# Kernel tuning notes

Hardware: AMD Instinct MI355X
Metric: run time of the kernel (lower is better)

## Reference

```python
"""Hybrid bidirectional encoder trunk with parallel head groups (Hymba-style).

Each of DEPTH layers: x += 1/2 SwiGLU(RMSNorm(x)); x += W_out concat[mLSTM | DiffAttn | NeighbourhoodAttn | S5](W_in RMSNorm(x)); x += 1/2 SwiGLU(RMSNorm(x)). A final RMSNorm closes the trunk.
Inputs : x_prompt (BATCH, SEQ, D_MODEL), x_sample (DEC_BATCH, DEC_SEQ, D_MODEL), weights stacked over DEPTH.
Outputs: (y_prompt (BATCH, SEQ, D_MODEL), y_sample (DEC_BATCH, DEC_SEQ, D_MODEL)).
"""
import math
import jax, jax.numpy as jnp
from jax import lax
import numpy as np

D_MODEL = 2048
BATCH = 2
SEQ = 8192
DEPTH = 2
DEC_BATCH = 8
DEC_SEQ = 4096

GRID_W = 64
MIX_W = D_MODEL
GROUP_W = MIX_W // 4
D_FF = 5632
NORM_EPS = 1e-6

MLSTM_HEADS = 4
MLSTM_DH = GROUP_W // MLSTM_HEADS
MLSTM_CHUNK = 64
MLSTM_CONV = 5
MLSTM_GATES = 4 * MLSTM_HEADS

DIFF_HEADS = 4
DIFF_DH = GROUP_W // (2 * DIFF_HEADS)
Q_BLOCK = 128
ROPE_THETA = 10000.0

NA_HEADS = 8
NA_DH = GROUP_W // NA_HEADS
NA_WIN_ROWS = 8
NA_WIN_W = 16

S5_GROUP_CH = 16
S5_GROUPS = GROUP_W // S5_GROUP_CH
S5_STATE = 64

SPLIT_SIZES = (GROUP_W, GROUP_W, GROUP_W, GROUP_W, MLSTM_GATES, GROUP_W, GROUP_W, GROUP_W, GROUP_W, GROUP_W, GROUP_W, GROUP_W)
IN_W = 11 * GROUP_W + MLSTM_GATES


def rmsnorm(x, g):
    xf = x.astype(jnp.float32)
    y = xf * lax.rsqrt(jnp.mean(xf * xf, axis=-1, keepdims=True) + NORM_EPS)
    return (y * g.astype(jnp.float32)).astype(x.dtype)


def swiglu(x, wg, wu, wd):
    return (jax.nn.silu(x @ wg) * (x @ wu)) @ wd


def rope_tables(T):
    inv = 1.0 / (ROPE_THETA ** (jnp.arange(0, DIFF_DH, 2, dtype=jnp.float32) / DIFF_DH))
    ang = jnp.arange(T, dtype=jnp.float32)[:, None] * inv[None, :]
    return jnp.cos(ang), jnp.sin(ang)


def apply_rope(x, cos, sin):
    half = DIFF_DH // 2
    xf = x.astype(jnp.float32)
    x1, x2 = xf[..., :half], xf[..., half:]
    c = cos[None, :, None, None, :]
    s = sin[None, :, None, None, :]
    return jnp.concatenate([x1 * c - x2 * s, x2 * c + x1 * s], axis=-1).astype(x.dtype)


def centred_dwconv(x, w, b):
    K = w.shape[0]
    pad = K // 2
    T = x.shape[1]
    xp = jnp.pad(x, ((0, 0), (pad, pad), (0, 0)))
    acc = xp[:, 0:T] * w[0]
    for j in range(1, K):
        acc = acc + xp[:, j:j + T] * w[j]
    return acc + b


def mlstm_direction(q, k, v, ig, fg):
    """Chunkwise-parallel stabilised mLSTM, one direction.
    q, k, v: (B, H, T, d) float32 (k pre-scaled by d^-1/2); ig, fg: (B, H, T) gate pre-activations."""
    Bsz, H, T, d = q.shape
    L = MLSTM_CHUNK
    nc = T // L
    qc = q.reshape(Bsz, H, nc, L, d)
    kc = k.reshape(Bsz, H, nc, L, d)
    vc = v.reshape(Bsz, H, nc, L, d)
    ic = ig.reshape(Bsz, H, nc, L)
    b = jnp.cumsum(jax.nn.log_sigmoid(fg).reshape(Bsz, H, nc, L), axis=-1)
    g = b[..., -1]
    a = g[..., None] - b + ic

    def step(carry, xs):
        C, n, m = carry
        k_j, v_j, a_j, g_j = xs
        m_new = jnp.maximum(g_j + m, jnp.max(a_j, axis=-1))
        decay = jnp.exp(g_j + m - m_new)
        w = jnp.exp(a_j - m_new[..., None])
        C_new = decay[..., None, None] * C + jnp.einsum('bhl,bhld,bhle->bhde', w, k_j, v_j)
        n_new = decay[..., None] * n + jnp.einsum('bhl,bhld->bhd', w, k_j)
        return (C_new, n_new, m_new), (C, n, m)

    init = (jnp.zeros((Bsz, H, d, d), jnp.float32), jnp.zeros((Bsz, H, d), jnp.float32), jnp.zeros((Bsz, H), jnp.float32))
    xs = (jnp.moveaxis(kc, 2, 0), jnp.moveaxis(vc, 2, 0), jnp.moveaxis(a, 2, 0), jnp.moveaxis(g, 2, 0))
    _, (C_prev, n_prev, m_prev) = lax.scan(step, init, xs)
    C_prev = jnp.moveaxis(C_prev, 0, 2)
    n_prev = jnp.moveaxis(n_prev, 0, 2)
    m_prev = jnp.moveaxis(m_prev, 0, 2)

    inter = b + m_prev[..., None]
    mask = jnp.tril(jnp.ones((L, L), dtype=bool))
    dlog = jnp.where(mask, b[..., :, None] - b[..., None, :] + ic[..., None, :], -jnp.inf)
    m_t = jnp.maximum(inter, jnp.max(dlog, axis=-1))
    S = jnp.einsum('bhnld,bhnsd->bhnls', qc, kc) * jnp.exp(dlog - m_t[..., None])
    s_inter = jnp.exp(inter - m_t)
    num = s_inter[..., None] * jnp.einsum('bhnld,bhnde->bhnle', qc, C_prev) + jnp.einsum('bhnls,bhnse->bhnle', S, vc)
    den = jnp.abs(s_inter * jnp.einsum('bhnld,bhnd->bhnl', qc, n_prev) + jnp.sum(S, axis=-1))
    den = jnp.maximum(den, jnp.exp(-m_t))
    return (num / den[..., None]).reshape(Bsz, H, T, d)


def mlstm_mixer(q, k, v, o, gates, conv_w, conv_b, gate_bias, norm_g):
    Bsz, T, _ = q.shape
    qk = jax.nn.silu(centred_dwconv(jnp.concatenate([q, k], axis=-1), conv_w, conv_b))
    q, k = qk[..., :GROUP_W], qk[..., GROUP_W:]

    def heads(t):
        return t.astype(jnp.float32).reshape(Bsz, T, MLSTM_HEADS, MLSTM_DH).transpose(0, 2, 1, 3)

    qh, kh, vh = heads(q), heads(k) * (MLSTM_DH ** -0.5), heads(v)
    gt = (gates.astype(jnp.float32) + gate_bias.astype(jnp.float32)).transpose(0, 2, 1)
    ig_f, fg_f, ig_b, fg_b = jnp.split(gt, 4, axis=1)
    h_f = mlstm_direction(qh, kh, vh, ig_f, fg_f)
    fl = lambda t: jnp.flip(t, axis=2)
    h_b = fl(mlstm_direction(fl(qh), fl(kh), fl(vh), fl(ig_b), fl(fg_b)))
    h = (h_f + h_b).transpose(0, 2, 1, 3)
    h = h * lax.rsqrt(jnp.mean(h * h, axis=-1, keepdims=True) + NORM_EPS)
    h = h * norm_g.astype(jnp.float32).reshape(MLSTM_HEADS, MLSTM_DH)
    h = h.reshape(Bsz, T, GROUP_W)
    return (h * jax.nn.sigmoid(o.astype(jnp.float32))).astype(o.dtype)


def diff_attention(q, k, v, lam_params, norm_g, cos, sin, layer_idx):
    Bsz, T, _ = q.shape
    qh = apply_rope(q.reshape(Bsz, T, DIFF_HEADS, 2, DIFF_DH), cos, sin)
    kh = apply_rope(k.reshape(Bsz, T, DIFF_HEADS, 2, DIFF_DH), cos, sin)
    vh = v.reshape(Bsz, T, DIFF_HEADS, 2 * DIFF_DH)
    lam_init = 0.8 - 0.6 * math.exp(-0.3 * layer_idx)
    lp = lam_params.astype(jnp.float32)
    lam = jnp.exp(jnp.sum(lp[0] * lp[1])) - jnp.exp(jnp.sum(lp[2] * lp[3])) + lam_init
    scale = DIFF_DH ** -0.5
    nb = T // Q_BLOCK
    qb = jnp.moveaxis(qh.reshape(Bsz, nb, Q_BLOCK, DIFF_HEADS, 2, DIFF_DH), 1, 0)

    def block(q_blk):
        s = jnp.einsum('bqhid,bkhid->bhiqk', q_blk, kh).astype(jnp.float32) * scale
        p = jax.nn.softmax(s, axis=-1)
        w = p[:, :, 0] - lam * p[:, :, 1]
        return jnp.einsum('bhqk,bkhe->bqhe', w.astype(vh.dtype), vh)

    out = lax.map(block, qb)
    out = jnp.moveaxis(out, 0, 1).reshape(Bsz, T, DIFF_HEADS, 2 * DIFF_DH)
    out = rmsnorm(out, norm_g) * (1.0 - lam_init)
    return out.reshape(Bsz, T, GROUP_W)


def neighbourhood_attention(q, k, v, rpb):
    Bsz, T, _ = q.shape
    rows = T // GRID_W
    kr = min(NA_WIN_ROWS, rows)
    qg = q.reshape(Bsz, rows, GRID_W, NA_HEADS, NA_DH)
    kg = k.reshape(Bsz, rows, GRID_W, NA_HEADS, NA_DH)
    vg = v.reshape(Bsz, rows, GRID_W, NA_HEADS, NA_DH)
    r_idx = jnp.arange(rows)
    row_start = jnp.clip(r_idx - kr // 2, 0, rows - kr)
    c_idx = jnp.arange(GRID_W)
    col_start = jnp.clip(c_idx - NA_WIN_W // 2, 0, GRID_W - NA_WIN_W)
    col_idx = col_start[:, None] + jnp.arange(NA_WIN_W)[None, :]
    col_off = col_idx - c_idx[:, None] + (NA_WIN_W - 1)
    col_bias = rpb.astype(jnp.float32)[:, :, col_off]
    scale = NA_DH ** -0.5

    def row_block(args):
        r, rs, q_r = args
        k_rows = lax.dynamic_slice_in_dim(kg, rs, kr, axis=1)
        v_rows = lax.dynamic_slice_in_dim(vg, rs, kr, axis=1)
        k_sel = k_rows[:, :, col_idx]
        v_sel = v_rows[:, :, col_idx]
        row_off = rs + jnp.arange(kr) - r + (NA_WIN_ROWS - 1)
        bias = col_bias[:, row_off].transpose(0, 2, 1, 3)
        s = jnp.einsum('bchd,bkcwhd->bhckw', q_r, k_sel).astype(jnp.float32) * scale + bias[None]
        p = jax.nn.softmax(s.reshape(Bsz, NA_HEADS, GRID_W, kr * NA_WIN_W), axis=-1)
        p = p.reshape(Bsz, NA_HEADS, GRID_W, kr, NA_WIN_W)
        return jnp.einsum('bhckw,bkcwhd->bchd', p.astype(v_sel.dtype), v_sel)

    out = lax.map(row_block, (r_idx, row_start, jnp.moveaxis(qg, 1, 0)))
    return jnp.moveaxis(out, 0, 1).reshape(Bsz, T, GROUP_W)


def ssm_combine(e1, e2):
    a1, b1 = e1
    a2, b2 = e2
    return a2 * a1, a2 * b1 + b2


def s5_mixer(u, lam_re, lam_im, log_step, b_re, b_im, c_re, c_im, d_skip, glu_w, glu_b):
    Bsz, T, _ = u.shape
    f32 = jnp.float32
    u_t = jnp.moveaxis(u.astype(f32).reshape(Bsz, T, S5_GROUPS, S5_GROUP_CH), 1, 0)
    u_c = u_t.astype(jnp.complex64)
    b_mat = lax.complex(b_re.astype(f32), b_im.astype(f32))
    c_mat = lax.complex(c_re.astype(f32), c_im.astype(f32))

    def run(direction, seq):
        lam = lax.complex(lam_re[direction].astype(f32), lam_im[direction].astype(f32))
        step = jnp.exp(log_step[direction].astype(f32))[:, None]
        lam_bar = jnp.exp(lam * step)
        b_bar = ((lam_bar - 1.0) / lam)[..., None] * b_mat
        bu = jnp.einsum('tbgc,gpc->tbgp', seq, b_bar)
        a = jnp.broadcast_to(lam_bar[None, None], (T, 1, S5_GROUPS, S5_STATE))
        _, states = lax.associative_scan(ssm_combine, (a, bu), axis=0)
        return states

    s = run(0, u_c) + jnp.flip(run(1, jnp.flip(u_c, axis=0)), axis=0)
    y = jnp.einsum('tbgp,gcp->tbgc', s, c_mat).real + d_skip.astype(f32) * u_t
    y = jnp.moveaxis(y, 0, 1).reshape(Bsz, T, GROUP_W)
    z = jax.nn.gelu(y)
    out = z * jax.nn.sigmoid(z @ glu_w.astype(f32) + glu_b.astype(f32))
    return out.astype(u.dtype)


def encoder_trunk(x, w):
    T = x.shape[1]
    cos, sin = rope_tables(T)
    split_points = [int(p) for p in np.cumsum(SPLIT_SIZES)[:-1]]
    for l in range(DEPTH):
        x = x + 0.5 * swiglu(rmsnorm(x, w['ffn1_norm'][l]), w['ffn1_w_gate'][l], w['ffn1_w_up'][l], w['ffn1_w_down'][l])
        h = rmsnorm(x, w['mix_norm'][l])
        proj = h @ w['w_in'][l]
        mq, mk, mv, mo, mg, dq, dk, dv, nq, nk, nv, su = jnp.split(proj, split_points, axis=-1)
        y_a = mlstm_mixer(mq, mk, mv, mo, mg, w['mlstm_conv_w'][l], w['mlstm_conv_b'][l], w['mlstm_gate_bias'][l], w['mlstm_norm'][l])
        y_b = diff_attention(dq, dk, dv, w['diff_lambda'][l], w['diff_norm'][l], cos, sin, l)
        y_c = neighbourhood_attention(nq, nk, nv, w['na_rpb'][l])
        y_d = s5_mixer(su, w['s5_lambda_re'][l], w['s5_lambda_im'][l], w['s5_log_step'][l], w['s5_b_re'][l], w['s5_b_im'][l], w['s5_c_re'][l], w['s5_c_im'][l], w['s5_d'][l], w['s5_glu_w'][l], w['s5_glu_b'][l])
        mixed = jnp.concatenate([y_a, y_b.astype(x.dtype), y_c.astype(x.dtype), y_d], axis=-1)
        x = x + mixed @ w['w_out'][l]
        x = x + 0.5 * swiglu(rmsnorm(x, w['ffn2_norm'][l]), w['ffn2_w_gate'][l], w['ffn2_w_up'][l], w['ffn2_w_down'][l])
    return rmsnorm(x, w['final_norm'])


def setup_inputs(seed: int = 0) -> dict:
    key = jax.random.key(seed)
    ks = jax.random.split(key, 40)
    f32 = jnp.float32
    nrm = lambda k, shape, scale: jax.random.normal(k, shape, f32) * scale
    gain = lambda k, shape: 1.0 + 0.02 * jax.random.normal(k, shape, f32)
    ib = nrm(ks[10], (DEPTH, 2, MLSTM_HEADS), 0.1)
    fb = jnp.linspace(3.0, 6.0, MLSTM_HEADS, dtype=f32)[None, None, :] + nrm(ks[11], (DEPTH, 2, MLSTM_HEADS), 0.1)
    mlstm_gate_bias = jnp.concatenate([ib[:, 0], fb[:, 0], ib[:, 1], fb[:, 1]], axis=-1)
    s5_lambda_im = math.pi * jnp.arange(S5_STATE, dtype=f32) + nrm(ks[16], (DEPTH, 2, S5_GROUPS, S5_STATE), 0.01)
    return {
        'x_prompt': nrm(ks[0], (BATCH, SEQ, D_MODEL), 1.0),
        'x_sample': nrm(ks[1], (DEC_BATCH, DEC_SEQ, D_MODEL), 1.0),
        'ffn1_norm': gain(ks[2], (DEPTH, D_MODEL)),
        'ffn1_w_gate': nrm(ks[3], (DEPTH, D_MODEL, D_FF), D_MODEL ** -0.5),
        'ffn1_w_up': nrm(ks[4], (DEPTH, D_MODEL, D_FF), D_MODEL ** -0.5),
        'ffn1_w_down': nrm(ks[5], (DEPTH, D_FF, D_MODEL), D_FF ** -0.5),
        'mix_norm': gain(ks[6], (DEPTH, D_MODEL)),
        'w_in': nrm(ks[7], (DEPTH, D_MODEL, IN_W), D_MODEL ** -0.5),
        'mlstm_conv_w': nrm(ks[8], (DEPTH, MLSTM_CONV, 2 * GROUP_W), MLSTM_CONV ** -0.5),
        'mlstm_conv_b': nrm(ks[9], (DEPTH, 2 * GROUP_W), 0.02),
        'mlstm_gate_bias': mlstm_gate_bias,
        'mlstm_norm': gain(ks[12], (DEPTH, GROUP_W)),
        'diff_lambda': nrm(ks[13], (DEPTH, 4, DIFF_DH), 0.1),
        'diff_norm': gain(ks[14], (DEPTH, 2 * DIFF_DH)),
        'na_rpb': nrm(ks[15], (DEPTH, NA_HEADS, 2 * NA_WIN_ROWS - 1, 2 * NA_WIN_W - 1), 0.02),
        's5_lambda_re': -0.5 + nrm(ks[17], (DEPTH, 2, S5_GROUPS, S5_STATE), 0.01),
        's5_lambda_im': s5_lambda_im,
        's5_log_step': jax.random.uniform(ks[18], (DEPTH, 2, S5_GROUPS), f32, math.log(1e-3), math.log(1e-1)),
        's5_b_re': nrm(ks[19], (DEPTH, S5_GROUPS, S5_STATE, S5_GROUP_CH), (2 * S5_GROUP_CH) ** -0.5),
        's5_b_im': nrm(ks[20], (DEPTH, S5_GROUPS, S5_STATE, S5_GROUP_CH), (2 * S5_GROUP_CH) ** -0.5),
        's5_c_re': nrm(ks[21], (DEPTH, S5_GROUPS, S5_GROUP_CH, S5_STATE), (2 * S5_STATE) ** -0.5),
        's5_c_im': nrm(ks[22], (DEPTH, S5_GROUPS, S5_GROUP_CH, S5_STATE), (2 * S5_STATE) ** -0.5),
        's5_d': nrm(ks[23], (DEPTH, S5_GROUPS, S5_GROUP_CH), 1.0),
        's5_glu_w': nrm(ks[24], (DEPTH, GROUP_W, GROUP_W), GROUP_W ** -0.5),
        's5_glu_b': nrm(ks[25], (DEPTH, GROUP_W), 0.02),
        'w_out': nrm(ks[26], (DEPTH, MIX_W, D_MODEL), MIX_W ** -0.5),
        'ffn2_norm': gain(ks[27], (DEPTH, D_MODEL)),
        'ffn2_w_gate': nrm(ks[28], (DEPTH, D_MODEL, D_FF), D_MODEL ** -0.5),
        'ffn2_w_up': nrm(ks[29], (DEPTH, D_MODEL, D_FF), D_MODEL ** -0.5),
        'ffn2_w_down': nrm(ks[30], (DEPTH, D_FF, D_MODEL), D_FF ** -0.5),
        'final_norm': gain(ks[31], (D_MODEL,)),
    }


def reference(x_prompt, x_sample, ffn1_norm, ffn1_w_gate, ffn1_w_up, ffn1_w_down, mix_norm, w_in, mlstm_conv_w, mlstm_conv_b, mlstm_gate_bias, mlstm_norm, diff_lambda, diff_norm, na_rpb, s5_lambda_re, s5_lambda_im, s5_log_step, s5_b_re, s5_b_im, s5_c_re, s5_c_im, s5_d, s5_glu_w, s5_glu_b, w_out, ffn2_norm, ffn2_w_gate, ffn2_w_up, ffn2_w_down, final_norm):
    weights = dict(ffn1_norm=ffn1_norm, ffn1_w_gate=ffn1_w_gate, ffn1_w_up=ffn1_w_up, ffn1_w_down=ffn1_w_down,
                   mix_norm=mix_norm, w_in=w_in, mlstm_conv_w=mlstm_conv_w, mlstm_conv_b=mlstm_conv_b,
                   mlstm_gate_bias=mlstm_gate_bias, mlstm_norm=mlstm_norm, diff_lambda=diff_lambda, diff_norm=diff_norm,
                   na_rpb=na_rpb, s5_lambda_re=s5_lambda_re, s5_lambda_im=s5_lambda_im, s5_log_step=s5_log_step,
                   s5_b_re=s5_b_re, s5_b_im=s5_b_im, s5_c_re=s5_c_re, s5_c_im=s5_c_im, s5_d=s5_d,
                   s5_glu_w=s5_glu_w, s5_glu_b=s5_glu_b, w_out=w_out, ffn2_norm=ffn2_norm, ffn2_w_gate=ffn2_w_gate,
                   ffn2_w_up=ffn2_w_up, ffn2_w_down=ffn2_w_down, final_norm=final_norm)
    y_prompt = encoder_trunk(x_prompt, weights)
    y_sample = encoder_trunk(x_sample, weights)
    return (y_prompt, y_sample)
```

## Files before the change

kernel.hip:

```cpp
#include <hip/hip_runtime.h>
#include <cstdio>
#include <cstdint>

#define GAS __attribute__((address_space(1)))
#define LAS __attribute__((address_space(3)))
typedef unsigned short bf16_t;
typedef short bf16x8 __attribute__((ext_vector_type(8)));
typedef float f32x4 __attribute__((ext_vector_type(4)));
typedef float f32x2 __attribute__((ext_vector_type(2)));
typedef float f32x16 __attribute__((ext_vector_type(16)));
typedef unsigned u32x4 __attribute__((ext_vector_type(4)));
typedef unsigned u32x2 __attribute__((ext_vector_type(2)));

constexpr int DM = 2048, DFF = 5632, DEPTH = 2, GWID = 512;
constexpr int T_P = 8192, B_P = 2, T_S = 4096, B_S = 8;
constexpr int M_P = B_P * T_P, M_S = B_S * T_S, MTOT = M_P + M_S;
constexpr float NORM_EPS = 1e-6f;
constexpr int NWAVES = 8;

constexpr size_t MiB = 1u << 20;
constexpr size_t WS_CTL = 0, CTL_ZERO_BYTES = 32 * 1024;
constexpr size_t WS_ROPE = 1 * MiB;
constexpr size_t WS_W = 4 * MiB;
constexpr size_t W_GU1 = WS_W, W_D1 = W_GU1 + 44 * MiB, W_GU2 = W_D1 + 22 * MiB, W_D2 = W_GU2 + 44 * MiB;
constexpr size_t W_IN = W_D2 + 22 * MiB, W_OUT = W_IN + 23 * MiB, W_GLU = W_OUT + 8 * MiB, W_S5MR = W_GLU + 1 * MiB, W_S5P = W_S5MR + 24 * MiB, W_END = W_S5P + 8 * MiB;
constexpr size_t WS_XN = 200 * MiB;
constexpr size_t WS_BIG = 392 * MiB;
constexpr size_t WS_SPARE = 920 * MiB;
constexpr size_t WS_END = 1016 * MiB;
static_assert(W_END <= WS_XN, "weights fit");
constexpr int CW_BAR = 4096;
static_assert((CW_BAR + 3456) * 4 <= (int)CTL_ZERO_BYTES, "barrier words inside the per-call memset");

constexpr int RING_BYTES = 131072;
constexpr int LDSCTL_OFF = RING_BYTES, MISC_OFF = LDSCTL_OFF + 320;
constexpr int LDS_BYTES = 147456;

#define RLX_AGENT __ATOMIC_RELAXED, __HIP_MEMORY_SCOPE_AGENT
#define LDS_WAIT() asm volatile("s_waitcnt lgkmcnt(0)" ::: "memory")
#define VM_WAIT() asm volatile("s_waitcnt vmcnt(0)" ::: "memory")
__device__ __forceinline__ unsigned f2bf(float f) { unsigned u = __builtin_bit_cast(unsigned, f); return (u + 0x7fffu + ((u >> 16) & 1u)) >> 16; }
__device__ __forceinline__ unsigned pk2(float lo, float hi) { return f2bf(lo) | (f2bf(hi) << 16); }
__device__ __forceinline__ float bf2f(unsigned short b) { return __builtin_bit_cast(float, (unsigned)b << 16); }
__device__ __forceinline__ unsigned cvt_pk_bf16(float lo, float hi) { unsigned r; asm volatile("v_cvt_pk_bf16_f32 %0, %1, %2" : "=v"(r) : "v"(lo), "v"(hi)); return r; }
__device__ __forceinline__ float wave_sum(float v) {
#pragma unroll
    for (int o = 1; o < 64; o <<= 1) v += __shfl_xor(v, o);
    return v;
}
__device__ __forceinline__ int opaque_tid(int wave) { int l_; asm volatile("v_mbcnt_lo_u32_b32 %0, -1, 0\n\tv_mbcnt_hi_u32_b32 %0, -1, %0" : "=v"(l_)); return wave * 64 + l_; }
__device__ __forceinline__ float fast_silu(float g) { return g * __builtin_amdgcn_rcpf(1.f + __expf(-g)); }

namespace pg8 {
constexpr int BM = 256, BK = 64, HALF = 128, HTB = HALF * BK * 2, STAGE_BYTES = 8 * HTB, NXCD = 8, WGM = 8;
__host__ __device__ __forceinline__ int lds_byte(int r, int c) { const int st = (r >> 4) * 2 + (c >> 5), rr = r & 15, cc = c & 31, ob = rr * 64 + cc * 2; return st * 1024 + (ob ^ (((ob >> 9) & 1) << 5)); }
__host__ __device__ __forceinline__ void stage_rc(int b, int& R, int& C) { const int st = b / 1024, sb = b % 1024, swz = sb ^ (((sb >> 9) & 1) << 5); R = (st >> 1) * 16 + swz / 64; C = (st & 1) * 32 + (swz % 64) / 2; }
__host__ __device__ __forceinline__ int perm32(int rho) { const int n = rho >> 4, i = rho & 15; return 8 * (i >> 2) + 4 * n + (i & 3); }

struct Unit { int pm, pn; };
struct Gemm { const bf16_t* A; const bf16_t* Bt; int K, lda, ldb; };

struct StaticOrder {
    int nM, nN, nwg, G, c, wgm, rev;
    __host__ __device__ void init(int nM_, int nN_, int G_, int c_, int wgm_ = WGM, int rev_ = 0) { nM = nM_; nN = nN_; nwg = nM * nN; G = G_; c = c_; wgm = wgm_; rev = rev_; }
    __host__ __device__ bool next(int i, Unit& u) const {
        const long L = (long)i * G + c; if (L >= nwg) return false;
        int wgid = rev ? nwg - 1 - (int)L : (int)L;
        const int nig = wgm * nN, gid = wgid / nig, fm = gid * wgm, gsz = (nM - fm) < wgm ? (nM - fm) : wgm;
        u.pm = fm + ((wgid % nig) % gsz); u.pn = (wgid % nig) / gsz; return true;
    }
    __device__ __forceinline__ void a_ready(const Unit&) const {}
    __device__ __forceinline__ void done(const Unit&) const {}
};

template <class Epi, class Sched, bool ALIGN_EPI = false, bool SP2 = false>
__device__ __forceinline__ void gemm_phase(LAS unsigned char* lds, const Gemm g, const Sched& S, const Epi& E, const int wave0) {
    const int tid = opaque_tid(wave0), wid = wave0, lane = tid & 63, wr = wid >> 2, wc = wid & 3, fr = lane & 15, fq = lane >> 4;
    const int K = g.K, nt = K / BK;
    unsigned voffA[2], voffB[2];
#pragma unroll
    for (int i = 0; i < 2; ++i) { int R, C; stage_rc(tid * 16 + i * 8192, R, C); const int Rb = Epi::PERM ? ((R & ~31) + perm32(R & 31)) : R;
        voffA[i] = (unsigned)(R * g.lda + C) * 2u; voffB[i] = (unsigned)(Rb * g.ldb + C) * 2u; }
    const size_t kstep = (size_t)(BK * 2);
    const size_t hstepA = (size_t)HALF * g.lda * 2, hstepB = (size_t)HALF * g.ldb * 2;
    const size_t tstepA = 2 * hstepA, tstepB = 2 * hstepB;
    const unsigned ldsw = (unsigned)wid * 1024u;
    const int aoff = lds_byte(wr * 64 + fr, fq * 8), boff = lds_byte(wc * 32 + fr, fq * 8);
#define PG8_SA(b, h) (((b) * 2 + (h)) * HTB)
#define PG8_SB(b, h) ((4 + (b) * 2 + (h)) * HTB)
#define PG8_STAGE(bufoff, gbase, voff) do { _Pragma("unroll") for (int _i = 0; _i < 2; ++_i) \
        __builtin_amdgcn_global_load_lds((const unsigned*)((const char*)(gbase) + (voff)[_i]), (LAS unsigned*)(lds + (bufoff) + ldsw + _i * 8192), 16, 0, 0); } while (0)
#define PG8_LDA(dst, b, h) do { _Pragma("unroll") for (int m = 0; m < 4; ++m) _Pragma("unroll") for (int k = 0; k < 2; ++k) dst[m][k] = *(const LAS bf16x8*)(lds + PG8_SA(b, h) + aoff + m * 2048 + k * 1024); } while (0)
#define PG8_LDB(dst, b, h) do { _Pragma("unroll") for (int n = 0; n < 2; ++n) _Pragma("unroll") for (int k = 0; k < 2; ++k) dst[n][k] = *(const LAS bf16x8*)(lds + PG8_SB(b, h) + boff + n * 2048 + k * 1024); } while (0)
#define PG8_MMA(ai, bj, At, Bt) do { __builtin_amdgcn_s_setprio(1); _Pragma("unroll") for (int m = 0; m < 4; ++m) _Pragma("unroll") for (int n = 0; n < 2; ++n) _Pragma("unroll") for (int k = 0; k < 2; ++k) \
        acc[ai][bj][m][n] = __builtin_amdgcn_mfma_f32_16x16x32_bf16(Bt[n][k], At[m][k], acc[ai][bj][m][n], 0, 0, 0); __builtin_amdgcn_s_setprio(0); } while (0)
#define PG8_WAIT_V(n) asm volatile("s_waitcnt vmcnt(" #n ")" ::: "memory")
#define PG8_WAIT_L(n) asm volatile("s_waitcnt lgkmcnt(" #n ")" ::: "memory")
#define PG8_BAR __builtin_amdgcn_s_barrier()
#define PG8_SCHED __builtin_amdgcn_sched_barrier(0)
    Unit cur, nxt; int ui = 0;
    if (!S.next(0, cur)) return;
    f32x4 acc[2][2][4][2];
#pragma unroll
    for (int a = 0; a < 2; ++a)
#pragma unroll
        for (int b = 0; b < 2; ++b)
#pragma unroll
            for (int m = 0; m < 4; ++m)
#pragma unroll
                for (int n = 0; n < 2; ++n) acc[a][b][m][n] = (f32x4){0.f, 0.f, 0.f, 0.f};
    bf16x8 At[4][2], B0[2][2], B1[2][2];
    const char* cA = (const char*)g.A + (size_t)cur.pm * tstepA; const char* cB = (const char*)g.Bt + (size_t)cur.pn * tstepB;
    S.a_ready(cur);
    if constexpr (SP2) {
        PG8_STAGE(PG8_SB(0, 0), cB, voffB); PG8_STAGE(PG8_SB(0, 1), cB + hstepB, voffB); PG8_STAGE(PG8_SA(0, 0), cA, voffA); PG8_STAGE(PG8_SA(0, 1), cA + hstepA, voffA);
        if (wr == 1) PG8_BAR;
        PG8_WAIT_V(2); PG8_BAR;
        PG8_STAGE(PG8_SB(1, 0), cB + kstep, voffB); PG8_STAGE(PG8_SA(1, 0), cA + kstep, voffA); PG8_STAGE(PG8_SB(1, 1), cB + hstepB + kstep, voffB);
        PG8_WAIT_V(6); PG8_BAR;
    } else {
        PG8_STAGE(PG8_SB(0, 0), cB, voffB); PG8_STAGE(PG8_SA(0, 0), cA, voffA); PG8_STAGE(PG8_SB(0, 1), cB + hstepB, voffB); PG8_STAGE(PG8_SA(0, 1), cA + hstepA, voffA);
        if (wr == 1) PG8_BAR;
        PG8_WAIT_V(4); PG8_BAR;
        PG8_STAGE(PG8_SB(1, 0), cB + kstep, voffB); PG8_STAGE(PG8_SA(1, 0), cA + kstep, voffA); PG8_STAGE(PG8_SB(1, 1), cB + hstepB + kstep, voffB);
        PG8_WAIT_V(6); PG8_BAR;
    }
    for (;;) {
        const bool has_next = S.next(ui + 1, nxt);
        const char* nA = has_next ? (const char*)g.A + (size_t)nxt.pm * tstepA : cA; const char* nB = has_next ? (const char*)g.Bt + (size_t)nxt.pn * tstepB : cB;
        for (int t = 0; t < nt; t += 2) {
            const bool last = (t == nt - 2);
            const char* a1 = cA + (size_t)(t + 1) * kstep;
            const char* a2 = last ? nA : cA + (size_t)(t + 2) * kstep; const char* b2 = last ? nB : cB + (size_t)(t + 2) * kstep;
            const char* a3 = a2 + kstep; const char* b3 = b2 + kstep;
            if (last && has_next) S.a_ready(nxt);
            if constexpr (SP2) {
            PG8_LDB(B0, 0, 0); PG8_LDB(B1, 0, 1); PG8_SCHED; PG8_LDA(At, 0, 0); PG8_STAGE(PG8_SA(1, 1), a1 + hstepA, voffA);
            PG8_WAIT_V(8); PG8_WAIT_L(0); PG8_BAR; PG8_MMA(0, 0, At, B0); PG8_MMA(0, 1, At, B1); PG8_BAR; PG8_SCHED;
            PG8_LDA(At, 0, 1); PG8_STAGE(PG8_SB(0, 0), b2, voffB); PG8_STAGE(PG8_SB(0, 1), b2 + hstepB, voffB); PG8_STAGE(PG8_SA(0, 0), a2, voffA);
            PG8_WAIT_V(8); PG8_WAIT_L(0); PG8_BAR; PG8_MMA(1, 0, At, B0); PG8_MMA(1, 1, At, B1); PG8_BAR; PG8_SCHED;
            PG8_LDB(B0, 1, 0); PG8_LDB(B1, 1, 1); PG8_SCHED; PG8_LDA(At, 1, 0); PG8_STAGE(PG8_SA(0, 1), a2 + hstepA, voffA);
            PG8_WAIT_V(8); PG8_WAIT_L(0); PG8_BAR; PG8_MMA(0, 0, At, B0); PG8_MMA(0, 1, At, B1); PG8_BAR; PG8_SCHED;
            PG8_LDA(At, 1, 1); PG8_STAGE(PG8_SB(1, 0), b3, voffB); PG8_STAGE(PG8_SB(1, 1), b3 + hstepB, voffB); PG8_STAGE(PG8_SA(1, 0), a3, voffA);
            PG8_WAIT_V(8); PG8_WAIT_L(0); PG8_BAR; PG8_MMA(1, 0, At, B0); PG8_MMA(1, 1, At, B1); PG8_BAR; PG8_SCHED;
            } else {
            PG8_LDB(B0, 0, 0); PG8_SCHED; PG8_LDA(At, 0, 0); PG8_STAGE(PG8_SA(1, 1), a1 + hstepA, voffA);
            PG8_WAIT_L(8); PG8_BAR; PG8_WAIT_L(0); PG8_MMA(0, 0, At, B0); PG8_BAR; PG8_SCHED;
            PG8_LDB(B1, 0, 1); PG8_STAGE(PG8_SB(0, 0), b2, voffB);
            PG8_BAR; PG8_WAIT_L(0); PG8_MMA(0, 1, At, B1); PG8_BAR;
            PG8_LDA(At, 0, 1); PG8_STAGE(PG8_SA(0, 0), a2, voffA);
            PG8_BAR; PG8_WAIT_L(0); PG8_MMA(1, 0, At, B0); PG8_BAR; PG8_SCHED;
            PG8_STAGE(PG8_SB(0, 1), b2 + hstepB, voffB);
            PG8_WAIT_V(6); PG8_BAR; PG8_MMA(1, 1, At, B1); PG8_BAR;
            PG8_LDB(B0, 1, 0); PG8_SCHED; PG8_LDA(At, 1, 0); PG8_STAGE(PG8_SA(0, 1), a2 + hstepA, voffA);
            PG8_WAIT_L(8); PG8_BAR; PG8_WAIT_L(0); PG8_MMA(0, 0, At, B0); PG8_BAR; PG8_SCHED;
            PG8_LDB(B1, 1, 1); PG8_STAGE(PG8_SB(1, 0), b3, voffB);
            PG8_BAR; PG8_WAIT_L(0); PG8_MMA(0, 1, At, B1); PG8_BAR;
            PG8_LDA(At, 1, 1); PG8_STAGE(PG8_SA(1, 0), a3, voffA);
            PG8_BAR; PG8_WAIT_L(0); PG8_MMA(1, 0, At, B0); PG8_BAR; PG8_SCHED;
            PG8_STAGE(PG8_SB(1, 1), b3 + hstepB, voffB);
            PG8_WAIT_V(6); PG8_BAR; PG8_MMA(1, 1, At, B1); PG8_BAR;
            }
        }
        if constexpr (ALIGN_EPI) { if (wr == 0) PG8_BAR; }
        E(acc, cur, wr, wc, fr, fq); S.done(cur);
        if (!has_next) break;
#pragma unroll
        for (int a = 0; a < 2; ++a)
#pragma unroll
            for (int b = 0; b < 2; ++b)
#pragma unroll
                for (int m = 0; m < 4; ++m)
#pragma unroll
                    for (int n = 0; n < 2; ++n) acc[a][b][m][n] = (f32x4){0.f, 0.f, 0.f, 0.f};
        cur = nxt; cA = nA; cB = nB; ++ui;
        if constexpr (ALIGN_EPI) { if (wr == 1) PG8_BAR; }
    }
    PG8_WAIT_V(0);
    if constexpr (!ALIGN_EPI) { if (wr == 0) PG8_BAR; }
    PG8_BAR;
#undef PG8_SA
#undef PG8_SB
#undef PG8_STAGE
#undef PG8_LDA
#undef PG8_LDB
#undef PG8_MMA
#undef PG8_WAIT_V
#undef PG8_WAIT_L
#undef PG8_BAR
#undef PG8_SCHED
}

struct EpiSwiglu {
    static constexpr bool PERM = true;
    bf16_t* H; int ldh;
    __device__ __forceinline__ void operator()(const f32x4 (&acc)[2][2][4][2], const Unit& u, int wr, int wc, int fr, int fq) const {
        const int row0 = u.pm * BM + wr * 64 + fr, col0 = u.pn * HALF + wc * 32 + 8 * fq;
#pragma unroll
        for (int ai = 0; ai < 2; ++ai)
#pragma unroll
            for (int m = 0; m < 4; ++m) {
                bf16_t* rowp = H + (size_t)(row0 + ai * HALF + m * 16) * ldh + col0;
                const f32x4 g0 = acc[ai][0][m][0], g1 = acc[ai][0][m][1], u0 = acc[ai][1][m][0], u1 = acc[ai][1][m][1];
                u32x4 w;
                w.x = cvt_pk_bf16(fast_silu(g0[0]) * u0[0], fast_silu(g0[1]) * u0[1]); w.y = cvt_pk_bf16(fast_silu(g0[2]) * u0[2], fast_silu(g0[3]) * u0[3]);
                w.z = cvt_pk_bf16(fast_silu(g1[0]) * u1[0], fast_silu(g1[1]) * u1[1]); w.w = cvt_pk_bf16(fast_silu(g1[2]) * u1[2], fast_silu(g1[3]) * u1[3]);
                *(u32x4*)rowp = w;
            }
    }
};
struct EpiDelta {
    static constexpr bool PERM = true;
    bf16_t* D; int ldd; float s;
    __device__ __forceinline__ void operator()(const f32x4 (&acc)[2][2][4][2], const Unit& u, int wr, int wc, int fr, int fq) const {
        const int row0 = u.pm * BM + wr * 64 + fr, col0 = u.pn * BM + wc * 32 + 8 * fq;
#pragma unroll
        for (int ai = 0; ai < 2; ++ai)
#pragma unroll
            for (int m = 0; m < 4; ++m) { bf16_t* rowp = D + (size_t)(row0 + ai * HALF + m * 16) * ldd + col0;
#pragma unroll
                for (int bj = 0; bj < 2; ++bj) { const f32x4 v0 = acc[ai][bj][m][0] * s, v1 = acc[ai][bj][m][1] * s;
                    u32x4 w; w.x = cvt_pk_bf16(v0[0], v0[1]); w.y = cvt_pk_bf16(v0[2], v0[3]); w.z = cvt_pk_bf16(v1[0], v1[1]); w.w = cvt_pk_bf16(v1[2], v1[3]);
                    *(u32x4*)(rowp + bj * HALF) = w; } }
    }
};
struct EpiResid {
    static constexpr bool PERM = true;
    float* X; int ldx; float s;
    __device__ __forceinline__ void operator()(const f32x4 (&acc)[2][2][4][2], const Unit& u, int wr, int wc, int fr, int fq) const {
        const int row0 = u.pm * BM + wr * 64 + fr, col0 = u.pn * BM + wc * 32 + 8 * fq;
#pragma unroll
        for (int ai = 0; ai < 2; ++ai)
#pragma unroll
            for (int m = 0; m < 4; ++m) {
                float* rowp = X + (size_t)(row0 + ai * HALF + m * 16) * ldx + col0;
#pragma unroll
                for (int bj = 0; bj < 2; ++bj) {
                    f32x4 a = *(const f32x4*)(rowp + bj * HALF), b = *(const f32x4*)(rowp + bj * HALF + 4);
                    a = a + acc[ai][bj][m][0] * s; b = b + acc[ai][bj][m][1] * s;
                    *(f32x4*)(rowp + bj * HALF) = a; *(f32x4*)(rowp + bj * HALF + 4) = b;
                }
            }
    }
};
}

#define XB_TMO      128
#define XB_XCNT(j)  (256  + 64 * (j))
#define XB_XSUB(j)  (1280 + 64 * (j))
#define XB_XGEN(j)  (2304 + 64 * (j))
#define XB_TOP      3328
#define XB_TOPGEN   3392
#define XCD_BAR_WORDS 3456
#define XB_SPIN_CAP (1u << 18)
__device__ __forceinline__ unsigned xb_ld(unsigned* p)              { return __hip_atomic_load(p, __ATOMIC_RELAXED, __HIP_MEMORY_SCOPE_AGENT); }
__device__ __forceinline__ unsigned xb_add(unsigned* p, unsigned v) { return __hip_atomic_fetch_add(p, v, __ATOMIC_RELAXED, __HIP_MEMORY_SCOPE_AGENT); }
__device__ __forceinline__ unsigned xb_xcc_id() { return (unsigned)__builtin_amdgcn_s_getreg((3 << 11) | 20) & 0xFu; }
#define XB_SPIN(cond, bar) do { unsigned _sp = 0; while (cond) { __builtin_amdgcn_s_sleep(1); \
    if ((++_sp & 255u) == 0u) { if (xb_ld(&(bar)[XB_TMO])) break; if (_sp > XB_SPIN_CAP) { atomicAdd(&(bar)[XB_TMO], 1u); break; } } } } while (0)
struct XcdBarrier { unsigned* bar; unsigned x; volatile LAS unsigned* st; };
__device__ __forceinline__ XcdBarrier xcd_barrier_post(unsigned* bar, volatile LAS unsigned* st) {
    XcdBarrier b; b.bar = bar; b.x = xb_xcc_id(); b.st = st;
    if (threadIdx.x == 0) (void)xb_add(&bar[XB_XCNT(b.x)], 1u);
    return b;
}
__device__ __forceinline__ void xcd_barrier_complete(unsigned* bar, unsigned x, unsigned& nloc, unsigned& nx) {
    const unsigned G = gridDim.x * gridDim.y * gridDim.z;
    unsigned sum, cnt, mine, sp = 0u;
    for (;;) {
        sum = 0u; cnt = 0u; mine = 0u;
#pragma unroll
        for (unsigned j = 0; j < 16; ++j) { const unsigned c = xb_ld(&bar[XB_XCNT(j)]); sum += c; cnt += (c > 0u) ? 1u : 0u; mine = (j == x) ? c : mine; }
        if (sum == G) break;
        __builtin_amdgcn_s_sleep(1);
        if ((++sp & 255u) == 0u) { if (xb_ld(&bar[XB_TMO])) break; if (sp > XB_SPIN_CAP) { atomicAdd(&bar[XB_TMO], 1u); break; } }
    }
    nloc = mine > 0u ? mine : 1u; nx = cnt > 0u ? cnt : 1u;
}
__device__ __forceinline__ void xcd_barrier(const XcdBarrier& b, const int wave) {
    asm volatile("s_waitcnt vmcnt(0)" ::: "memory");
    __syncthreads();
    if (opaque_tid(wave) == 0) {
        unsigned* bar = b.bar;
        __builtin_amdgcn_s_waitcnt(0);
        unsigned nloc = b.st[0], nx = b.st[1];
        if (nloc == 0u) { xcd_barrier_complete(bar, b.x, nloc, nx); b.st[0] = nloc; b.st[1] = nx; }
        const unsigned old = xb_add(&bar[XB_XSUB(b.x)], 1u);
        const unsigned gen = old / nloc;
        if (old + 1u == (gen + 1u) * nloc) {
            __builtin_amdgcn_fence(__ATOMIC_RELEASE, "agent");
            asm volatile("s_waitcnt vmcnt(0)" ::: "memory");
            const unsigned og = xb_add(&bar[XB_TOP], 1u);
            const unsigned tg = og / nx;
            if (og + 1u == (tg + 1u) * nx) xb_add(&bar[XB_TOPGEN], 1u);
            else XB_SPIN(xb_ld(&bar[XB_TOPGEN]) == tg, bar);
            __builtin_amdgcn_fence(__ATOMIC_ACQUIRE, "agent");
            xb_add(&bar[XB_XGEN(b.x)], 1u);
            asm volatile("s_waitcnt vmcnt(0)" ::: "memory");
        } else {
            XB_SPIN(xb_ld(&bar[XB_XGEN(b.x)]) == gen, bar);
            __builtin_amdgcn_fence(__ATOMIC_ACQUIRE, "agent");
            asm volatile("s_waitcnt vmcnt(0)" ::: "memory");
        }
    }
    __syncthreads();
}

struct Frame {
    LAS unsigned char* lds;
    volatile LAS unsigned* MISC;
    int tid, lane, wave, vcu, G;
};
#define PHASE_FRAME(F0) Frame F = (F0); { const int t_ = opaque_tid(F.wave); F.tid = t_; F.lane = t_ & 63; }

__device__ __forceinline__ void tr_item(const float* W, int ldw, bf16_t* WT, int ldt, int k0, int s0, int d0, int nvalid, LAS float* scr, int lane, bool perm = false) {
    if (!perm && nvalid == 32) {
        const int r8 = lane >> 3, n4 = (lane & 7) * 4;
        f32x4 v[8];
#pragma unroll
        for (int i = 0; i < 8; ++i) v[i] = *(const f32x4*)(W + (size_t)(k0 + 8 * i + r8) * ldw + s0 + n4);
#pragma unroll
        for (int i = 0; i < 8; ++i) { LAS float* p = scr + (8 * i + r8) * 33 + n4; p[0] = v[i].x; p[1] = v[i].y; p[2] = v[i].z; p[3] = v[i].w; }
    } else {
        const int c32 = lane & 31, sc = perm ? s0 + (c32 >> 1) + 32 * (c32 & 1) : s0 + c32;
#pragma unroll 8
        for (int i = 0; i < 32; ++i) { const int kk = 2 * i + (lane >> 5); scr[kk * 33 + c32] = (c32 < nvalid) ? W[(size_t)(k0 + kk) * ldw + sc] : 0.f; }
    }
    LDS_WAIT(); asm volatile("" ::: "memory");
    const int c = lane & 7;
#pragma unroll
    for (int j = 0; j < 4; ++j) { const int n = (lane >> 3) + 8 * j; const LAS float* s = scr + (8 * c) * 33 + n;
        u32x4 o; o.x = pk2(s[0 * 33], s[1 * 33]); o.y = pk2(s[2 * 33], s[3 * 33]); o.z = pk2(s[4 * 33], s[5 * 33]); o.w = pk2(s[6 * 33], s[7 * 33]);
        *(u32x4*)(WT + (size_t)(d0 + n) * ldt + k0 + 8 * c) = o; }
    LDS_WAIT(); asm volatile("" ::: "memory");
}

typedef _Float16 f16x4 __attribute__((ext_vector_type(4)));
__device__ __forceinline__ void rms_phase(const Frame& F0, const float* srcP, const float* srcS, const _Float16* srcH, const bf16_t* deltaLo, const bf16_t* deltaHi, const float* g, bf16_t* dst, _Float16* xout) {
    PHASE_FRAME(F0);
    const int gw = F.vcu * NWAVES + F.wave, NGW = F.G * NWAVES;
    f32x4 gv[8];
#pragma unroll
    for (int j = 0; j < 8; ++j) gv[j] = *(const f32x4*)(g + 4 * F.lane + 256 * j);
    for (int m = gw; m < MTOT; m += NGW) {
        f32x4 v[8]; float s = 0.f;
        if (srcH) {
#pragma unroll
            for (int j = 0; j < 8; ++j) { const f16x4 h = *(const f16x4*)(srcH + (size_t)m * DM + 4 * F.lane + 256 * j); v[j] = (f32x4){(float)h.x, (float)h.y, (float)h.z, (float)h.w}; }
        } else {
            const float* xrow = (m < M_P) ? srcP + (size_t)m * DM : srcS + (size_t)(m - M_P) * DM;
#pragma unroll
            for (int j = 0; j < 8; ++j) v[j] = *(const f32x4*)(xrow + 4 * F.lane + 256 * j);
        }
        if (deltaLo) {
            const bf16_t* delta = m < MTOT / 2 ? deltaLo : deltaHi;
#pragma unroll
            for (int j = 0; j < 8; ++j) { const u32x2 d = *(const u32x2*)(delta + (size_t)m * DM + 4 * F.lane + 256 * j);
                v[j].x += __builtin_bit_cast(float, d.x << 16); v[j].y += __builtin_bit_cast(float, d.x & 0xffff0000u); v[j].z += __builtin_bit_cast(float, d.y << 16); v[j].w += __builtin_bit_cast(float, d.y & 0xffff0000u); }
        }
#pragma unroll
        for (int j = 0; j < 8; ++j) s += (v[j].x * v[j].x + v[j].y * v[j].y) + (v[j].z * v[j].z + v[j].w * v[j].w);
        const float r = 1.f / sqrtf(wave_sum(s) * (1.f / DM) + NORM_EPS);
        bf16_t* orow = dst + (size_t)m * DM;
#pragma unroll
        for (int j = 0; j < 8; ++j) {
            if (xout) *(f16x4*)(xout + (size_t)m * DM + 4 * F.lane + 256 * j) = (f16x4){(_Float16)v[j].x, (_Float16)v[j].y, (_Float16)v[j].z, (_Float16)v[j].w};
            const f32x4 y = v[j] * r * gv[j];
            u32x2 o; o.x = pk2(y.x, y.y); o.y = pk2(y.z, y.w);
            *(u32x2*)(orow + 4 * F.lane + 256 * j) = o;
        }
    }
}
__device__ __forceinline__ void final_norm_rows(const Frame& F0, float* OUT, const _Float16* XH, const bf16_t* delta, const float* g, int m0, int m1, int src_base) {
    PHASE_FRAME(F0);
    const int gw = F.vcu * NWAVES + F.wave, NGW = F.G * NWAVES;
    for (int m = m0 + gw; m < m1; m += NGW) {
        f32x4 v[8]; float s = 0.f;
#pragma unroll
        for (int j = 0; j < 8; ++j) { const f16x4 h = *(const f16x4*)(XH + (size_t)(m - src_base) * DM + 4 * F.lane + 256 * j); const u32x2 d = *(const u32x2*)(delta + (size_t)m * DM + 4 * F.lane + 256 * j);
            v[j].x = (float)h.x + __builtin_bit_cast(float, d.x << 16); v[j].y = (float)h.y + __builtin_bit_cast(float, d.x & 0xffff0000u);
            v[j].z = (float)h.z + __builtin_bit_cast(float, d.y << 16); v[j].w = (float)h.w + __builtin_bit_cast(float, d.y & 0xffff0000u);
            s += (v[j].x * v[j].x + v[j].y * v[j].y) + (v[j].z * v[j].z + v[j].w * v[j].w); }
        const float r = 1.f / sqrtf(wave_sum(s) * (1.f / DM) + NORM_EPS);
#pragma unroll
        for (int j = 0; j < 8; ++j) *(f32x4*)(OUT + (size_t)m * DM + 4 * F.lane + 256 * j) = v[j] * r * (*(const f32x4*)(g + 4 * F.lane + 256 * j));
    }
}

__device__ __forceinline__ void convert_ffn_weights(const Frame& F0, const float* wg, const float* wu, const float* wd, bf16_t* GU, bf16_t* D) {
    PHASE_FRAME(F0);
    LAS float* scr = (LAS float*)(F.lds + F.wave * 16384);
    const int gw = F.vcu * NWAVES + F.wave, NGW = F.G * NWAVES;
    constexpr int NB_FF = DFF / 32, KB_DM = DM / 64, I_G = KB_DM * NB_FF;
    constexpr int NB_DM = DM / 32, KB_FF = DFF / 64, I_D = KB_FF * NB_DM;
    for (int it = gw; it < 2 * I_G + I_D; it += NGW) {
        if (it < 2 * I_G) {
            const int up = it >= I_G, r = it - up * I_G, kb = r / NB_FF, nb = r % NB_FF, n0 = nb * 32;
            const int d0 = 256 * (n0 >> 7) + (n0 & 127) + up * 128;
            tr_item(up ? wu : wg, DFF, GU, DM, kb * 64, n0, d0, 32, scr, F.lane);
        } else {
            const int r = it - 2 * I_G, kb = r / NB_DM, nb = r % NB_DM;
            tr_item(wd, DM, D, DFF, kb * 64, nb * 32, nb * 32, 32, scr, F.lane);
        }
    }
}

constexpr int MH = MTOT / 2;
constexpr int IN_W = 5648, IN_WP = 5888, PRJ_LD = 5120;
constexpr int PC_MQ = 0, PC_MK = 512, PC_MV = 1024, PC_MO = 1536, PC_DQ = 2048, PC_DK = 2560, PC_DV = 3072, PC_NQ = 3584, PC_NK = 4096, PC_NV = 4608;
constexpr int S5L = 32, S5NCH = MH / S5L, S5K = 16 * S5L + 256;
constexpr size_t MX_PROJ = WS_BIG, MX_UG = MX_PROJ + 240 * MiB, MX_QKC = MX_UG + 36 * MiB, MX_CST = MX_QKC + 48 * MiB, MX_E = MX_CST + 96 * MiB, MX_Z = MX_E + 24 * MiB;
constexpr size_t MX_GATES = MX_Z + 24 * MiB, MX_NST = MX_GATES + 2 * MiB, MX_MSC = MX_NST + 2 * MiB, MX_END = MX_MSC + 4 * MiB;
static_assert(MX_END <= WS_END, "mixer buffers fit in BIG");
constexpr float QSCALE = 0.125f * 1.4426950408889634f;

__device__ __forceinline__ int tpos(int half, int row) { return (half == 0 && row < 16384) ? (row & 8191) : (row & 4095); }

typedef short v4i16_t __attribute__((ext_vector_type(4)));
__device__ __forceinline__ unsigned off_a(unsigned row, unsigned ch) { return 2048u * (row >> 3) + 512u * (ch >> 2) + 64u * (row & 7) + 16u * ((ch & 3) ^ ((row >> 2) & 3)); }
struct FragBase { unsigned r0, r1, t0, t1; };
__device__ __forceinline__ FragBase make_fragbase(int lane) {
    const unsigned r32 = lane & 31, h = lane >> 5, blk = (lane >> 4) & 1, q = (lane & 15) >> 2, p = lane & 3;
    FragBase fb;
    fb.r0 = 2048u * (r32 >> 3) + 64u * (r32 & 7) + 16u * (((0u + h) & 3) ^ ((r32 >> 2) & 3));
    fb.r1 = 2048u * (r32 >> 3) + 64u * (r32 & 7) + 16u * (((2u + h) & 3) ^ ((r32 >> 2) & 3));
    fb.t0 = 2048u * h + 64u * q + 16u * ((2u * blk + (p >> 1)) ^ ((2u * h) & 3)) + 8u * (p & 1);
    fb.t1 = 2048u * h + 256u + 64u * q + 16u * ((2u * blk + (p >> 1)) ^ ((2u * h + 1u) & 3)) + 8u * (p & 1);
    return fb;
}
__device__ __forceinline__ bf16x8 rowfrag(const LAS unsigned char* tile, int rb, int s, const FragBase& fb) {
    return *(const LAS bf16x8*)(tile + rb * 8192 + (s >> 1) * 512 + ((s & 1) ? fb.r1 : fb.r0));
}
__device__ __forceinline__ bf16x8 trfrag(const LAS unsigned char* tile, int c, int ks, const FragBase& fb) {
    const v4i16_t lo = __builtin_amdgcn_ds_read_tr16_b64_v4i16((LAS v4i16_t*)(tile + ks * 4096 + c * 512 + fb.t0));
    const v4i16_t hi = __builtin_amdgcn_ds_read_tr16_b64_v4i16((LAS v4i16_t*)(tile + ks * 4096 + c * 512 + fb.t1));
    return (bf16x8){lo[0], lo[1], lo[2], lo[3], hi[0], hi[1], hi[2], hi[3]};
}
__device__ __forceinline__ float max3f(float a, float b, float c) { float r; asm("v_max3_f32 %0, %1, %2, %3" : "=v"(r) : "v"(a), "v"(b), "v"(c)); return r; }
#define SBAR() __builtin_amdgcn_sched_barrier(0)
__device__ __forceinline__ int crow(int r, int hi) { return (r & 3) + 8 * (r >> 2) + 4 * hi; }
#define MFMA32(a, b, c) __builtin_amdgcn_mfma_f32_32x32x16_bf16((a), (b), (c), 0, 0, 0)
__device__ __forceinline__ float swap_max(float v) { auto rr = __builtin_amdgcn_permlane32_swap(__float_as_uint(v), __float_as_uint(v), false, false); return fmaxf(__uint_as_float(rr[0]), __uint_as_float(rr[1])); }
__device__ __forceinline__ float swap_add(float v) { auto rr = __builtin_amdgcn_permlane32_swap(__float_as_uint(v), __float_as_uint(v), false, false); return __uint_as_float(rr[0]) + __uint_as_float(rr[1]); }
#define PK4(P, BASE, OUT) do { unsigned a0_ = cvt_pk_bf16(P[BASE + 0], P[BASE + 1]), a1_ = cvt_pk_bf16(P[BASE + 2], P[BASE + 3]); \
    unsigned b0_ = cvt_pk_bf16(P[BASE + 4], P[BASE + 5]), b1_ = cvt_pk_bf16(P[BASE + 6], P[BASE + 7]); \
    auto r0_ = __builtin_amdgcn_permlane32_swap(a0_, b0_, false, false); auto r1_ = __builtin_amdgcn_permlane32_swap(a1_, b1_, false, false); \
    u32x4 w_ = {r0_[0], r1_[0], r0_[1], r1_[1]}; OUT = __builtin_bit_cast(bf16x8, w_); } while (0)

namespace pg8 {
struct EpiInProj {
    static constexpr bool PERM = true;
    bf16_t* P; bf16_t* UG; float* GT; const float* gbias; const float* rope; int half;
    __device__ __forceinline__ void operator()(const f32x4 (&acc)[2][2][4][2], const Unit& u, int wr, int wc, int fr, int fq) const {
        const int row0 = u.pm * BM + wr * 64 + fr;
        if (u.pn >= 8 && u.pn < 12) {
            const float sc = u.pn < 10 ? QSCALE : 1.f;
#pragma unroll
            for (int ai = 0; ai < 2; ++ai)
#pragma unroll
                for (int m = 0; m < 4; ++m) { const int row = row0 + ai * HALF + m * 16; bf16_t* rowp = P + (size_t)row * PRJ_LD + u.pn * BM + wc * 32 + 8 * fq;
                    const float* tb = rope + ((size_t)tpos(half, row) * 32 + (((wc * 32 + 8 * fq) & 63) >> 1)) * 2;
                    const f32x4 cs0 = *(const f32x4*)tb, cs1 = *(const f32x4*)(tb + 4);
#pragma unroll
                    for (int bj = 0; bj < 2; ++bj) { const f32x4 v0 = acc[ai][bj][m][0], v1 = acc[ai][bj][m][1];
                        u32x4 w;
                        w.x = cvt_pk_bf16((v0[0] * cs0[0] - v0[1] * cs0[1]) * sc, (v0[1] * cs0[0] + v0[0] * cs0[1]) * sc);
                        w.y = cvt_pk_bf16((v0[2] * cs0[2] - v0[3] * cs0[3]) * sc, (v0[3] * cs0[2] + v0[2] * cs0[3]) * sc);
                        w.z = cvt_pk_bf16((v1[0] * cs1[0] - v1[1] * cs1[1]) * sc, (v1[1] * cs1[0] + v1[0] * cs1[1]) * sc);
                        w.w = cvt_pk_bf16((v1[2] * cs1[2] - v1[3] * cs1[3]) * sc, (v1[3] * cs1[2] + v1[2] * cs1[3]) * sc);
                        *(u32x4*)(rowp + bj * HALF) = w; } }
        } else if (u.pn < 20) {
            const int col0 = u.pn * BM + wc * 32 + 8 * fq;
#pragma unroll
            for (int ai = 0; ai < 2; ++ai)
#pragma unroll
                for (int m = 0; m < 4; ++m) { bf16_t* rowp = P + (size_t)(row0 + ai * HALF + m * 16) * PRJ_LD + col0;
#pragma unroll
                    for (int bj = 0; bj < 2; ++bj) { const f32x4 v0 = acc[ai][bj][m][0], v1 = acc[ai][bj][m][1];
                        u32x4 w; w.x = cvt_pk_bf16(v0[0], v0[1]); w.y = cvt_pk_bf16(v0[2], v0[3]); w.z = cvt_pk_bf16(v1[0], v1[1]); w.w = cvt_pk_bf16(v1[2], v1[3]);
                        *(u32x4*)(rowp + bj * HALF) = w; } }
        } else if (u.pn < 22) {
#pragma unroll
            for (int ai = 0; ai < 2; ++ai)
#pragma unroll
                for (int m = 0; m < 4; ++m) { const int row = row0 + ai * HALF + m * 16, chunk = row / S5L, i = row % S5L;
#pragma unroll
                    for (int bj = 0; bj < 2; ++bj) { const int col = (u.pn - 20) * BM + bj * HALF + wc * 32 + 8 * fq, g = col >> 4, c0 = col & 15;
                        const f32x4 v0 = acc[ai][bj][m][0], v1 = acc[ai][bj][m][1];
                        u32x4 w; w.x = cvt_pk_bf16(v0[0], v0[1]); w.y = cvt_pk_bf16(v0[2], v0[3]); w.z = cvt_pk_bf16(v1[0], v1[1]); w.w = cvt_pk_bf16(v1[2], v1[3]);
                        *(u32x4*)(UG + ((size_t)g * S5NCH + chunk) * S5K + i * 16 + c0) = w; } }
        } else {
            if (wc == 0 && fq < 2) {
                const f32x4 b0 = *(const f32x4*)(gbias + 8 * fq), b1 = *(const f32x4*)(gbias + 8 * fq + 4);
#pragma unroll
                for (int ai = 0; ai < 2; ++ai)
#pragma unroll
                    for (int m = 0; m < 4; ++m) { float* gp = GT + (size_t)(row0 + ai * HALF + m * 16) * 16 + 8 * fq;
                        *(f32x4*)gp = acc[ai][0][m][0] + b0; *(f32x4*)(gp + 4) = acc[ai][0][m][1] + b1; }
            }
        }
    }
};
}

__device__ __forceinline__ void convert_mixer_weights(const Frame& F0, const float* win, const float* wout, const float* glu, bf16_t* WIN, bf16_t* WOUT, bf16_t* GLU) {
    PHASE_FRAME(F0);
    LAS float* scr = (LAS float*)(F.lds + F.wave * 16384);
    const int gw = F.vcu * NWAVES + F.wave, NGW = F.G * NWAVES;
    constexpr int I_IN = (DM / 64) * (IN_WP / 32), I_OUT = (DM / 64) * (DM / 32), I_GLU = (GWID / 64) * (GWID / 32);
    for (int it = gw; it < I_IN + I_OUT + I_GLU; it += NGW) {
        if (it < I_IN) {
            const int kb = it / (IN_WP / 32), db = it % (IN_WP / 32), d0 = db * 32;
            int s0, nv; bool perm = false;
            if (d0 < 2048) { s0 = d0; nv = 32; } else if (d0 < 3072) { s0 = (d0 & ~63) + 16 + ((d0 >> 5) & 1) * 16; nv = 32; perm = true; }
            else if (d0 < 5632) { s0 = d0 + 16; nv = 32; } else if (d0 == 5632) { s0 = 2048; nv = 16; } else { s0 = 0; nv = 0; }
            tr_item(win, IN_W, WIN, DM, kb * 64, s0, d0, nv, scr, F.lane, perm);
        } else if (it < I_IN + I_OUT) {
            const int r = it - I_IN, kb = r / (DM / 32), nb = r % (DM / 32);
            tr_item(wout, DM, WOUT, DM, kb * 64, nb * 32, nb * 32, 32, scr, F.lane);
        } else {
            const int r = it - I_IN - I_OUT, kb = r / (GWID / 32), nb = r % (GWID / 32);
            tr_item(glu, GWID, GLU, GWID, kb * 64, nb * 32, nb * 32, 32, scr, F.lane);
        }
    }
}

__device__ __forceinline__ void rope_table_phase(const Frame& F0, float* tab) {
    PHASE_FRAME(F0);
    const int gt = F.vcu * (NWAVES * 64) + F.tid, NT = F.G * NWAVES * 64;
    for (int idx = gt; idx < 8192 * 32; idx += NT) {
        const int t = idx >> 5, i = idx & 31;
        const float inv = powf(10000.f, -(float)(2 * i) / 64.f);
        float s, c; sincosf((float)t * inv, &s, &c);
        tab[2 * idx] = c; tab[2 * idx + 1] = s;
    }
}
__device__ __forceinline__ void rope_apply_phase(const Frame& F0, int half, bf16_t* PR, const float* tab) {
    PHASE_FRAME(F0);
    const long gt = (long)F.vcu * (NWAVES * 64) + F.tid, NT = (long)F.G * NWAVES * 64;
    for (long it = gt; it < (long)MH * 64; it += NT) {
        const int row = (int)(it >> 6), x = (int)(it & 63), vec = x >> 2, ig = x & 3;
        bf16_t* p = PR + (size_t)row * PRJ_LD + PC_DQ + vec * 64 + ig * 8;
        const u32x4 a = *(const u32x4*)p, b = *(const u32x4*)(p + 32);
        const float* tb = tab + ((size_t)tpos(half, row) * 32 + ig * 8) * 2;
        const float sc = vec < 8 ? QSCALE : 1.f;
        u32x4 oa, ob;
#pragma unroll
        for (int e = 0; e < 4; ++e) {
            const f32x4 cs = *(const f32x4*)(tb + 4 * e);
            const float x1a = __builtin_bit_cast(float, a[e] << 16), x1b = __builtin_bit_cast(float, a[e] & 0xffff0000u);
            const float x2a = __builtin_bit_cast(float, b[e] << 16), x2b = __builtin_bit_cast(float, b[e] & 0xffff0000u);
            oa[e] = pk2((x1a * cs[0] - x2a * cs[1]) * sc, (x1b * cs[2] - x2b * cs[3]) * sc);
            ob[e] = pk2((x2a * cs[0] + x1a * cs[1]) * sc, (x2b * cs[2] + x1b * cs[3]) * sc);
        }
        *(u32x4*)p = oa; *(u32x4*)(p + 32) = ob;
    }
}

__device__ __forceinline__ void diffattn_phase(const Frame& F, int half, int layer, const bf16_t* PR, bf16_t* MIXh, const float* lamp, const float* normg) {
    const int tid = opaque_tid(F.wave), lane = tid & 63, wave = F.wave;
    const int map = wave >> 2, qw = wave & 3, r32 = lane & 31, hi = lane >> 5;
    const FragBase fb = make_fragbase(lane);
    LAS unsigned char* lds = F.lds;
    float d01 = 0.f, d23 = 0.f;
    for (int i = 0; i < 64; ++i) { d01 += lamp[i] * lamp[64 + i]; d23 += lamp[128 + i] * lamp[192 + i]; }
    const float lam_init = 0.8f - 0.6f * expf(-0.3f * (float)layer);
    const float lam = expf(d01) - expf(d23) + lam_init, oscale = 1.f - lam_init;
    LAS unsigned char* KB = lds; LAS unsigned char* VB = lds + 32768;
    LAS float* wsf = (LAS float*)(lds + 69632 + wave * 256);
    LAS float* OS = (LAS float*)lds;
    const int srow = tid >> 4, sch = tid & 15;
    const unsigned so0 = off_a(srow, sch), so1 = off_a(srow + 32, sch);
    for (int ui = 0; ; ++ui) {
        int row0, T, head, qb;
        if (gridDim.x == 256) {
            if (ui >= 3) break;
            const int x = blockIdx.x & 7, r = blockIdx.x >> 3;
            if (half == 0) { if (ui < 2) { row0 = (x >> 2) * 8192; T = 8192; head = x & 3; qb = r + 32 * ui; } else { row0 = 16384 + (x >> 2) * 4096; T = 4096; head = x & 3; qb = r; } }
            else { const int p = x + 8 * ui; row0 = (p >> 2) * 4096; T = 4096; head = p & 3; qb = r; }
        } else {
            const int u = blockIdx.x + ui * gridDim.x; if (u >= 768) break;
            if (half == 0) { if (u < 512) { row0 = (u >> 8) * 8192; T = 8192; head = (u >> 6) & 3; qb = u & 63; } else { const int v = u - 512; row0 = 16384 + (v >> 7) * 4096; T = 4096; head = (v >> 5) & 3; qb = v & 31; } }
            else { row0 = (u >> 7) * 4096; T = 4096; head = (u >> 5) & 3; qb = u & 31; }
        }
        const int NT = T / 64;
        const bf16_t* Kg = PR + (size_t)row0 * PRJ_LD + PC_DK + head * 128;
        const bf16_t* Vg = PR + (size_t)row0 * PRJ_LD + PC_DV + head * 128;
        const int qrow = row0 + qb * 128 + qw * 32 + r32;
        bf16x8 qf[4];
#pragma unroll
        for (int kk = 0; kk < 4; ++kk) qf[kk] = *(const bf16x8*)(PR + (size_t)qrow * PRJ_LD + PC_DQ + head * 128 + map * 64 + kk * 16 + hi * 8);
        u32x4 sk0, sk1, sv0, sv1, tk0, tk1, tv0, tv1;
#define DA_LOAD(j) do { const size_t ro_ = (size_t)((j) * 64 + srow) * PRJ_LD + sch * 8; sk0 = *(const u32x4*)(Kg + ro_); sk1 = *(const u32x4*)(Kg + ro_ + 32 * PRJ_LD); \
        sv0 = *(const u32x4*)(Vg + ro_); sv1 = *(const u32x4*)(Vg + ro_ + 32 * PRJ_LD); } while (0)
#define DA_LOAD2(j) do { const size_t ro_ = (size_t)((j) * 64 + srow) * PRJ_LD + sch * 8; tk0 = *(const u32x4*)(Kg + ro_); tk1 = *(const u32x4*)(Kg + ro_ + 32 * PRJ_LD); \
        tv0 = *(const u32x4*)(Vg + ro_); tv1 = *(const u32x4*)(Vg + ro_ + 32 * PRJ_LD); } while (0)
#define DA_WRITE(b) do { *(LAS u32x4*)(KB + (b) * 16384 + so0) = sk0; *(LAS u32x4*)(KB + (b) * 16384 + so1) = sk1; \
        *(LAS u32x4*)(VB + (b) * 16384 + so0) = sv0; *(LAS u32x4*)(VB + (b) * 16384 + so1) = sv1; } while (0)
#define DA_WRITE2(b) do { *(LAS u32x4*)(KB + (b) * 16384 + so0) = tk0; *(LAS u32x4*)(KB + (b) * 16384 + so1) = tk1; \
        *(LAS u32x4*)(VB + (b) * 16384 + so0) = tv0; *(LAS u32x4*)(VB + (b) * 16384 + so1) = tv1; } while (0)
        DA_LOAD(0); DA_WRITE(0); DA_LOAD2(1); __syncthreads();
        constexpr float DTHR = 10.f;
        float m_run = 0.f;
        f32x16 o[4], lacc, negm;
#pragma unroll
        for (int r = 0; r < 16; ++r) { lacc[r] = 0.f; negm[r] = 0.f; }
#pragma unroll
        for (int d = 0; d < 4; ++d)
#pragma unroll
            for (int r = 0; r < 16; ++r) o[d][r] = 0.f;
        const bf16x8 ones = {0x3F80, 0x3F80, 0x3F80, 0x3F80, 0x3F80, 0x3F80, 0x3F80, 0x3F80};
        for (int j = 0; j < NT; j += 2) {
          { const int b = 0;
            if (j + 2 < NT) DA_LOAD(j + 2);
            const LAS unsigned char* Kt = KB + b * 16384; const LAS unsigned char* Vt = VB + b * 16384;
            f32x16 p0, p1;
            {
                bf16x8 ka[4], kb[4];
#pragma unroll
                for (int kk = 0; kk < 4; ++kk) { ka[kk] = rowfrag(Kt + map * 1024, 0, kk, fb); kb[kk] = rowfrag(Kt + map * 1024, 1, kk, fb); }
                SBAR();
                p0 = MFMA32(ka[0], qf[0], negm); p1 = MFMA32(kb[0], qf[0], negm);
#pragma unroll
                for (int kk = 1; kk < 4; ++kk) { p0 = MFMA32(ka[kk], qf[kk], p0); p1 = MFMA32(kb[kk], qf[kk], p1); }
            }
            bf16x8 vA[4], vB[4];
#pragma unroll
            for (int d = 0; d < 4; ++d) vA[d] = trfrag(Vt, d, 0, fb);
            float pmax = max3f(p0[0], p1[0], p0[1]);
            pmax = max3f(pmax, p1[1], p0[2]);
#pragma unroll
            for (int r = 2; r < 15; ++r) pmax = max3f(pmax, p1[r], p0[r + 1]);
            pmax = fmaxf(pmax, p1[15]);
            pmax = swap_max(pmax);
            if (__builtin_expect(!__all(pmax <= DTHR) || j == 0, 0)) {
                const float dlt = j == 0 ? pmax : fmaxf(pmax, 0.f), alpha = j == 0 ? 1.f : __builtin_amdgcn_exp2f(-dlt);
                m_run += dlt;
#pragma unroll
                for (int r = 0; r < 16; ++r) { p0[r] -= dlt; p1[r] -= dlt; negm[r] = -m_run; }
                if (hi == 0) wsf[r32] = alpha;
#pragma unroll
                for (int r = 0; r < 16; ++r) { const float al = wsf[crow(r, hi)]; lacc[r] *= al;
#pragma unroll
                    for (int d = 0; d < 4; ++d) o[d][r] *= al; }
            }
#pragma unroll
            for (int r = 0; r < 16; ++r) { p0[r] = __builtin_amdgcn_exp2f(p0[r]); p1[r] = __builtin_amdgcn_exp2f(p1[r]); }
            bf16x8 pa[4];
            PK4(p0, 0, pa[0]); PK4(p0, 8, pa[1]); PK4(p1, 0, pa[2]); PK4(p1, 8, pa[3]);
#define DA_PV_STEP(KS, VC, VN) do { if ((KS) < 3) { _Pragma("unroll") for (int d = 0; d < 4; ++d) VN[d] = trfrag(Vt, d, (KS) + 1, fb); } SBAR(); \
                lacc = MFMA32(pa[KS], ones, lacc); _Pragma("unroll") for (int d = 0; d < 4; ++d) o[d] = MFMA32(pa[KS], VC[d], o[d]); SBAR(); } while (0)
            DA_PV_STEP(0, vA, vB); DA_PV_STEP(1, vB, vA); DA_PV_STEP(2, vA, vB); DA_PV_STEP(3, vB, vA);
#undef DA_PV_STEP
            DA_WRITE2(1);
            __syncthreads();
          }
          { const int b = 1;
            if (j + 3 < NT) DA_LOAD2(j + 3);
            const LAS unsigned char* Kt = KB + b * 16384; const LAS unsigned char* Vt = VB + b * 16384;
            f32x16 p0, p1;
            {
                bf16x8 ka[4], kb[4];
#pragma unroll
                for (int kk = 0; kk < 4; ++kk) { ka[kk] = rowfrag(Kt + map * 1024, 0, kk, fb); kb[kk] = rowfrag(Kt + map * 1024, 1, kk, fb); }
                SBAR();
                p0 = MFMA32(ka[0], qf[0], negm); p1 = MFMA32(kb[0], qf[0], negm);
#pragma unroll
                for (int kk = 1; kk < 4; ++kk) { p0 = MFMA32(ka[kk], qf[kk], p0); p1 = MFMA32(kb[kk], qf[kk], p1); }
            }
            bf16x8 vA[4], vB[4];
#pragma unroll
            for (int d = 0; d < 4; ++d) vA[d] = trfrag(Vt, d, 0, fb);
            float pmax = max3f(p0[0], p1[0], p0[1]);
            pmax = max3f(pmax, p1[1], p0[2]);
#pragma unroll
            for (int r = 2; r < 15; ++r) pmax = max3f(pmax, p1[r], p0[r + 1]);
            pmax = fmaxf(pmax, p1[15]);
            pmax = swap_max(pmax);
            if (__builtin_expect(!__all(pmax <= DTHR) || false, 0)) {
                const float dlt = false ? pmax : fmaxf(pmax, 0.f), alpha = false ? 1.f : __builtin_amdgcn_exp2f(-dlt);
                m_run += dlt;
#pragma unroll
                for (int r = 0; r < 16; ++r) { p0[r] -= dlt; p1[r] -= dlt; negm[r] = -m_run; }
                if (hi == 0) wsf[r32] = alpha;
#pragma unroll
                for (int r = 0; r < 16; ++r) { const float al = wsf[crow(r, hi)]; lacc[r] *= al;
#pragma unroll
                    for (int d = 0; d < 4; ++d) o[d][r] *= al; }
            }
#pragma unroll
            for (int r = 0; r < 16; ++r) { p0[r] = __builtin_amdgcn_exp2f(p0[r]); p1[r] = __builtin_amdgcn_exp2f(p1[r]); }
            bf16x8 pa[4];
            PK4(p0, 0, pa[0]); PK4(p0, 8, pa[1]); PK4(p1, 0, pa[2]); PK4(p1, 8, pa[3]);
#define DA_PV_STEP(KS, VC, VN) do { if ((KS) < 3) { _Pragma("unroll") for (int d = 0; d < 4; ++d) VN[d] = trfrag(Vt, d, (KS) + 1, fb); } SBAR(); \
                lacc = MFMA32(pa[KS], ones, lacc); _Pragma("unroll") for (int d = 0; d < 4; ++d) o[d] = MFMA32(pa[KS], VC[d], o[d]); SBAR(); } while (0)
            DA_PV_STEP(0, vA, vB); DA_PV_STEP(1, vB, vA); DA_PV_STEP(2, vA, vB); DA_PV_STEP(3, vB, vA);
#undef DA_PV_STEP
            if (j + 2 < NT) DA_WRITE(0);
            __syncthreads();
          }
        }
        float rl[16];
#pragma unroll
        for (int r = 0; r < 16; ++r) rl[r] = 1.f / lacc[r];
        if (map == 1) {
#pragma unroll
            for (int d = 0; d < 4; ++d)
#pragma unroll
                for (int r = 0; r < 16; ++r) OS[(qw * 32 + crow(r, hi)) * 132 + d * 32 + r32] = -lam * o[d][r] * rl[r];
        }
        __syncthreads();
        if (map == 0) {
#pragma unroll
            for (int d = 0; d < 4; ++d)
#pragma unroll
                for (int r = 0; r < 16; ++r) OS[(qw * 32 + crow(r, hi)) * 132 + d * 32 + r32] += o[d][r] * rl[r];
        }
        __syncthreads();
        const float g0 = normg[lane], g1 = normg[64 + lane];
        for (int i = 0; i < 16; ++i) {
            const int row = wave * 16 + i;
            const float v0 = OS[row * 132 + lane], v1 = OS[row * 132 + 64 + lane];
            const float rs = 1.f / sqrtf(wave_sum(v0 * v0 + v1 * v1) * (1.f / 128.f) + NORM_EPS) * oscale;
            bf16_t* orow = MIXh + (size_t)(row0 + qb * 128 + row) * DM + 512 + head * 128;
            orow[lane] = (bf16_t)f2bf(v0 * rs * g0); orow[64 + lane] = (bf16_t)f2bf(v1 * rs * g1);
        }
        __syncthreads();
#undef DA_LOAD
#undef DA_WRITE
#undef DA_LOAD2
#undef DA_WRITE2
    }
}

constexpr int ML_NCH = MH / 64;
constexpr int MSC_B = 0, MSC_ICB = 8 * MH, MSC_PMX = 16 * MH, MSC_WL = 24 * MH, MSC_G = 32 * MH, MSC_AMAX = MSC_G + 8 * ML_NCH, MSC_MPREV = MSC_AMAX + 8 * ML_NCH;
static_assert((size_t)(MSC_MPREV + 8 * ML_NCH) * 4 <= 4 * MiB, "MSC fits");
__device__ __forceinline__ void unpack8(const u32x4 v, float (&f)[8]) {
#pragma unroll
    for (int e = 0; e < 4; ++e) { f[2 * e] = __builtin_bit_cast(float, v[e] << 16); f[2 * e + 1] = __builtin_bit_cast(float, v[e] & 0xffff0000u); }
}
__device__ __forceinline__ void mlstm_conv_phase(const Frame& F0, int half, const bf16_t* PR, bf16_t* QKC, const float* cw, const float* cb) {
    PHASE_FRAME(F0);
    const long gt = (long)F.vcu * (NWAVES * 64) + F.tid, NT = (long)F.G * NWAVES * 64;
    for (long it = gt; it < (long)(MH / 16) * 128; it += NT) {
        const int cg = (int)(it & 127), tb = (int)(it >> 7), c0 = cg * 8;
        float w[5][8], bias[8];
#pragma unroll
        for (int j = 0; j < 5; ++j) { const f32x4 a = *(const f32x4*)(cw + j * 1024 + c0), b = *(const f32x4*)(cw + j * 1024 + c0 + 4);
            w[j][0] = a[0]; w[j][1] = a[1]; w[j][2] = a[2]; w[j][3] = a[3]; w[j][4] = b[0]; w[j][5] = b[1]; w[j][6] = b[2]; w[j][7] = b[3]; }
        { const f32x4 a = *(const f32x4*)(cb + c0), b = *(const f32x4*)(cb + c0 + 4); bias[0] = a[0]; bias[1] = a[1]; bias[2] = a[2]; bias[3] = a[3]; bias[4] = b[0]; bias[5] = b[1]; bias[6] = b[2]; bias[7] = b[3]; }
        const float osc = cg >= 64 ? 0.08838834764831845f : 1.f;
        const int rowb = tb * 16, posb = tpos(half, rowb), T = (half == 0 && rowb < 16384) ? 8192 : 4096;
        u32x4 rr[20];
#pragma unroll
        for (int q = 0; q < 20; ++q) { const int pp = posb + q - 2;
            rr[q] = (pp >= 0 && pp < T) ? *(const u32x4*)(PR + (size_t)(rowb + q - 2) * PRJ_LD + c0) : (u32x4){0u, 0u, 0u, 0u}; }
#pragma unroll
        for (int i = 0; i < 16; ++i) {
            float acc[8];
#pragma unroll
            for (int e = 0; e < 8; ++e) acc[e] = bias[e];
#pragma unroll
            for (int j = 0; j < 5; ++j) { float x[8]; unpack8(rr[i + j], x);
#pragma unroll
                for (int e = 0; e < 8; ++e) acc[e] += w[j][e] * x[e]; }
            u32x4 o;
#pragma unroll
            for (int e = 0; e < 4; ++e) o[e] = pk2(fast_silu(acc[2 * e]) * osc, fast_silu(acc[2 * e + 1]) * osc);
            *(u32x4*)(QKC + (size_t)(rowb + i) * 1024 + c0) = o;
        }
    }
}
__device__ __forceinline__ float log_sigmoid(float x) { return fminf(x, 0.f) - log1pf(expf(-fabsf(x))); }
__device__ __forceinline__ void mlstm_scalar_phase(const Frame& F0, const float* GT, float* MSC) {
    PHASE_FRAME(F0);
    const int gw = F.vcu * NWAVES + F.wave, NGW = F.G * NWAVES, lane = F.lane;
    for (int it = gw; it < ML_NCH * 8; it += NGW) {
        const int jc = it >> 3, hd = it & 7, h = hd >> 1, dir = hd & 1, row = jc * 64 + lane;
        const float ic = GT[(size_t)row * 16 + dir * 8 + h], fg = GT[(size_t)row * 16 + dir * 8 + 4 + h];
        const float lf = log_sigmoid(fg);
        float b = lf;
#pragma unroll
        for (int o = 1; o < 64; o <<= 1) { const float t = dir == 0 ? __shfl_up(b, o) : __shfl_down(b, o); if (dir == 0 ? (lane >= o) : (lane + o < 64)) b += t; }
        const float g = dir == 0 ? __shfl(b, 63) : __shfl(b, 0);
        const float a = g - b + ic;
        float amax = a;
#pragma unroll
        for (int o = 1; o < 64; o <<= 1) amax = fmaxf(amax, __shfl_xor(amax, o));
        const float icb = ic - b;
        float pm = icb;
#pragma unroll
        for (int o = 1; o < 64; o <<= 1) { const float t = dir == 0 ? __shfl_up(pm, o) : __shfl_down(pm, o); if (dir == 0 ? (lane >= o) : (lane + o < 64)) pm = fmaxf(pm, t); }
        MSC[MSC_B + hd * MH + row] = b; MSC[MSC_ICB + hd * MH + row] = icb; MSC[MSC_PMX + hd * MH + row] = pm; MSC[MSC_WL + hd * MH + row] = expf(a - amax);
        if (lane == 0) { MSC[MSC_G + hd * ML_NCH + jc] = g; MSC[MSC_AMAX + hd * ML_NCH + jc] = amax; }
    }
}
__device__ __forceinline__ void mlstm_state_phase(const Frame& F0, const bf16_t* PR, const bf16_t* QKC, const float* MSC, bf16_t* CST, float* NST) {
    PHASE_FRAME(F0);
    const int tid = F.tid, lane = F.lane, wave = F.wave, r32 = lane & 31, hi = lane >> 5;
    LAS unsigned char* Vt = F.lds; LAS unsigned char* Kt = F.lds + 16384;
    const int srow = tid >> 4, sch = tid & 15;
    const unsigned so0 = off_a(srow, sch), so1 = off_a(srow + 32, sch);
    const int eb = wave >> 1, db0 = 2 * (wave & 1);
    const FragBase fb = make_fragbase(lane);
    for (int u = blockIdx.x; u < ML_NCH * 4; u += gridDim.x) {
        const int jc = u >> 2, h = u & 3, row0 = jc * 64;
        *(LAS u32x4*)(Vt + so0) = *(const u32x4*)(PR + (size_t)(row0 + srow) * PRJ_LD + PC_MV + h * 128 + sch * 8);
        *(LAS u32x4*)(Vt + so1) = *(const u32x4*)(PR + (size_t)(row0 + srow + 32) * PRJ_LD + PC_MV + h * 128 + sch * 8);
        const u32x4 k0 = *(const u32x4*)(QKC + (size_t)(row0 + srow) * 1024 + 512 + h * 128 + sch * 8);
        const u32x4 k1 = *(const u32x4*)(QKC + (size_t)(row0 + srow + 32) * 1024 + 512 + h * 128 + sch * 8);
        for (int dir = 0; dir < 2; ++dir) {
            const int hd = h * 2 + dir, unit = u * 2 + dir;
            const float w0 = MSC[MSC_WL + hd * MH + row0 + srow], w1 = MSC[MSC_WL + hd * MH + row0 + srow + 32];
            { float x[8]; unpack8(k0, x); u32x4 o;
#pragma unroll
              for (int e = 0; e < 4; ++e) o[e] = pk2(x[2 * e] * w0, x[2 * e + 1] * w0);
              *(LAS u32x4*)(Kt + so0) = o; }
            { float x[8]; unpack8(k1, x); u32x4 o;
#pragma unroll
              for (int e = 0; e < 4; ++e) o[e] = pk2(x[2 * e] * w1, x[2 * e + 1] * w1);
              *(LAS u32x4*)(Kt + so1) = o; }
            __syncthreads();
            f32x16 acc0, acc1;
#pragma unroll
            for (int r = 0; r < 16; ++r) { acc0[r] = 0.f; acc1[r] = 0.f; }
#pragma unroll
            for (int ks = 0; ks < 4; ++ks) {
                const bf16x8 a = trfrag(Vt + eb * 512, 0, ks, fb), b0 = trfrag(Kt + db0 * 512, 0, ks, fb), b1 = trfrag(Kt + db0 * 512, 1, ks, fb);
                acc0 = MFMA32(a, b0, acc0); acc1 = MFMA32(a, b1, acc1);
            }
            bf16_t* cs = CST + (size_t)unit * 16384;
#pragma unroll
            for (int r = 0; r < 16; ++r) { const int e = 32 * eb + crow(r, hi);
                cs[e * 128 + 32 * db0 + r32] = (bf16_t)f2bf(acc0[r]); cs[e * 128 + 32 * (db0 + 1) + r32] = (bf16_t)f2bf(acc1[r]); }
            if (tid < 128) {
                float sum = 0.f;
                for (int l = 0; l < 64; ++l) sum += bf2f(*(const LAS unsigned short*)(Kt + off_a(l, tid >> 3) + (tid & 7) * 2));
                NST[(size_t)unit * 128 + tid] = sum;
            }
            __syncthreads();
        }
    }
}
__device__ __forceinline__ void mlstm_scan_phase(const Frame& F0, int half, float* MSC, bf16_t* CST, float* NST) {
    PHASE_FRAME(F0);
    const int gw = F.vcu * NWAVES + F.wave, NGW = F.G * NWAVES, lane = F.lane;
    const int nchain = (half == 0 ? 4 : 6) * 8;
    for (int it = gw; it < nchain * 33; it += NGW) {
        const int chain = it / 33, wi = it % 33, s = chain >> 3, hd = chain & 7, h = hd >> 1, dir = hd & 1;
        const int row0 = half == 0 ? (s < 2 ? s * 8192 : 16384 + (s - 2) * 4096) : s * 4096, T = (half == 0 && s < 2) ? 8192 : 4096;
        const int c0 = row0 / 64, nc = T / 64;
        float m = 0.f;
        if (wi < 32) {
            const int grp = wi * 64 + lane;
            float C[8];
#pragma unroll
            for (int e = 0; e < 8; ++e) C[e] = 0.f;
            for (int j0 = 0; j0 < nc; j0 += 16) {
                u32x4 U[16];
#pragma unroll
                for (int q = 0; q < 16; ++q) { const int jc = dir == 0 ? c0 + j0 + q : c0 + nc - 1 - (j0 + q); U[q] = *(const u32x4*)(CST + ((size_t)(jc * 4 + h) * 2 + dir) * 16384 + grp * 8); }
#pragma unroll
                for (int q = 0; q < 16; ++q) {
                    const int jc = dir == 0 ? c0 + j0 + q : c0 + nc - 1 - (j0 + q);
                    const float g = MSC[MSC_G + hd * ML_NCH + jc], am = MSC[MSC_AMAX + hd * ML_NCH + jc];
                    const float mn = fmaxf(g + m, am), dec = expf(g + m - mn), inc = expf(am - mn);
                    if (wi == 0 && lane == 0) MSC[MSC_MPREV + hd * ML_NCH + jc] = m;
                    m = mn;
                    u32x4 o;
#pragma unroll
                    for (int e = 0; e < 4; ++e) o[e] = pk2(C[2 * e], C[2 * e + 1]);
                    *(u32x4*)(CST + ((size_t)(jc * 4 + h) * 2 + dir) * 16384 + grp * 8) = o;
                    float x[8]; unpack8(U[q], x);
#pragma unroll
                    for (int e = 0; e < 8; ++e) C[e] = dec * C[e] + inc * x[e];
                }
            }
        } else {
            float n0 = 0.f, n1 = 0.f;
            for (int j = 0; j < nc; ++j) {
                const int jc = dir == 0 ? c0 + j : c0 + nc - 1 - j;
                const float g = MSC[MSC_G + hd * ML_NCH + jc], am = MSC[MSC_AMAX + hd * ML_NCH + jc];
                const float mn = fmaxf(g + m, am), dec = expf(g + m - mn), inc = expf(am - mn);
                m = mn;
                float* np = NST + ((size_t)(jc * 4 + h) * 2 + dir) * 128 + lane * 2;
                const f32x2 uu = *(const f32x2*)np;
                *(f32x2*)np = (f32x2){n0, n1};
                n0 = dec * n0 + inc * uu[0]; n1 = dec * n1 + inc * uu[1];
            }
        }
    }
}
__device__ __forceinline__ void mlstm_out_phase(const Frame& F0, const bf16_t* PR, const bf16_t* QKC, const float* MSC, const bf16_t* CST, const float* NST, const float* normg, bf16_t* MIXh) {
    PHASE_FRAME(F0);
    const int tid = F.tid, lane = F.lane, wave = F.wave, r32 = lane & 31, hi = lane >> 5;
    LAS unsigned char* Qt = F.lds; LAS unsigned char* Kt = F.lds + 16384; LAS unsigned char* Vt = F.lds + 32768; LAS unsigned char* CT0 = F.lds + 49152;
    LAS float* HS = (LAS float*)F.lds;
    LAS float* SC = (LAS float*)(F.lds + 114688);
    LAS float* wsx = (LAS float*)(F.lds + 118784 + wave * 512);
    const int lb = wave & 1, eb = wave >> 1, l = 32 * lb + r32;
    const FragBase fb = make_fragbase(lane);
    const int NU = ML_NCH * 4;
    u32x4 gq0, gq1, gk0, gk1, gv0, gv1, gc0[4], gc1[4]; float gs0, gs1; unsigned go[8];
#define MO_GATES(uu) do { const int jc_ = (uu) >> 2, h_ = (uu) & 3, l_ = opaque_tid(wave) & 63; \
        _Pragma("unroll") for (int i = 0; i < 8; ++i) go[i] = *(const unsigned*)(PR + (size_t)(jc_ * 64 + wave * 8 + i) * PRJ_LD + PC_MO + h_ * 128 + 2 * l_); } while (0)
#define MO_LOADS(uu) do { const int jc_ = (uu) >> 2, h_ = (uu) & 3, t_ = opaque_tid(wave), srow = t_ >> 4, sch = t_ & 15; const size_t r0_ = (size_t)(jc_ * 64 + srow), r1_ = r0_ + 32; \
        gq0 = *(const u32x4*)(QKC + r0_ * 1024 + h_ * 128 + sch * 8);       gq1 = *(const u32x4*)(QKC + r1_ * 1024 + h_ * 128 + sch * 8); \
        gk0 = *(const u32x4*)(QKC + r0_ * 1024 + 512 + h_ * 128 + sch * 8); gk1 = *(const u32x4*)(QKC + r1_ * 1024 + 512 + h_ * 128 + sch * 8); \
        gv0 = *(const u32x4*)(PR + r0_ * PRJ_LD + PC_MV + h_ * 128 + sch * 8); gv1 = *(const u32x4*)(PR + r1_ * PRJ_LD + PC_MV + h_ * 128 + sch * 8); \
        { const bf16_t* cs_ = CST + (size_t)(uu) * 2 * 16384; \
          _Pragma("unroll") for (int i = 0; i < 4; ++i) { const int id = t_ + 512 * i; gc0[i] = *(const u32x4*)(cs_ + id * 8); gc1[i] = *(const u32x4*)(cs_ + 16384 + id * 8); } } \
        { const int d_ = t_ / 320, j_ = t_ % 320, hd_ = h_ * 2 + d_; \
          gs0 = j_ < 64 ? MSC[MSC_B + hd_ * MH + jc_ * 64 + j_] : j_ < 128 ? MSC[MSC_ICB + hd_ * MH + jc_ * 64 + j_ - 64] : j_ < 192 ? MSC[MSC_PMX + hd_ * MH + jc_ * 64 + j_ - 128] : NST[((size_t)(uu) * 2 + d_) * 128 + j_ - 192]; } \
        if (t_ < 128) gs1 = NST[((size_t)(uu) * 2 + 1) * 128 + t_]; } while (0)
#define MO_WRITE() do { const int t_ = opaque_tid(wave), srow = t_ >> 4, sch = t_ & 15; const unsigned so0 = off_a(srow, sch), so1 = off_a(srow + 32, sch); \
        *(LAS u32x4*)(Qt + so0) = gq0; *(LAS u32x4*)(Qt + so1) = gq1; *(LAS u32x4*)(Kt + so0) = gk0; *(LAS u32x4*)(Kt + so1) = gk1; *(LAS u32x4*)(Vt + so0) = gv0; *(LAS u32x4*)(Vt + so1) = gv1; \
        _Pragma("unroll") for (int i = 0; i < 4; ++i) { const int id = t_ + 512 * i, e = id >> 4, ch = id & 15; *(LAS u32x4*)(CT0 + off_a(e, ch)) = gc0[i]; *(LAS u32x4*)(CT0 + 32768 + off_a(e, ch)) = gc1[i]; } \
        SC[t_] = gs0; if (t_ < 128) SC[512 + t_] = gs1; } while (0)
    int u = blockIdx.x;
    if (u < NU) { MO_LOADS(u); MO_GATES(u); }
    for (; u < NU; u += gridDim.x) {
        const int jc = u >> 2, h = u & 3, row0 = jc * 64;
        MO_WRITE();
        const float m_prev0 = MSC[MSC_MPREV + (h * 2) * ML_NCH + jc], m_prev1 = MSC[MSC_MPREV + (h * 2 + 1) * ML_NCH + jc];
        __syncthreads();
        if (u + (int)gridDim.x < NU) MO_LOADS(u + (int)gridDim.x);
        f32x16 hsum;
#pragma unroll
        for (int r = 0; r < 16; ++r) hsum[r] = 0.f;
#pragma unroll 1
        for (int dir = 0; dir < 2; ++dir) {
            const LAS unsigned char* CT = CT0 + dir * 32768;
            const LAS float* SCb = SC + dir * 320; const LAS float* SCi = SCb + 64; const LAS float* SCp = SCb + 128; const LAS float* SCn = SCb + 192;
            const float m_prev = dir == 0 ? m_prev0 : m_prev1;
            f32x16 s0, s1;
#pragma unroll
            for (int r = 0; r < 16; ++r) { s0[r] = 0.f; s1[r] = 0.f; }
#pragma unroll
            for (int ks = 0; ks < 8; ++ks) { const bf16x8 bq = rowfrag(Qt + lb * 8192, 0, ks, fb); s0 = MFMA32(rowfrag(Kt, 0, ks, fb), bq, s0); s1 = MFMA32(rowfrag(Kt, 1, ks, fb), bq, s1); }
            int l_ = l; asm volatile("" : "+v"(l_));
            const float b_l = SCb[l], m_t = b_l + fmaxf(m_prev, SCp[l]), sint = __expf(b_l + m_prev - m_t), bm = b_l - m_t;
            float rs = 0.f;
#pragma unroll
            for (int r = 0; r < 16; ++r) {
                const int sa = crow(r, hi), sb = 32 + sa;
                const bool va = dir == 0 ? (sa <= l_) : (sa >= l_), vb = dir == 0 ? (sb <= l_) : (sb >= l_);
                const float ia = SCi[sa], ib = SCi[sb];
                s0[r] *= __expf(va ? bm + ia : -1e30f); s1[r] *= __expf(vb ? bm + ib : -1e30f);
                rs += s0[r] + s1[r];
            }
            rs = swap_add(rs);
            float qn = 0.f;
#pragma unroll
            for (int c = 0; c < 8; ++c) { float x[8]; unpack8(*(const LAS u32x4*)(Qt + off_a(l, 8 * hi + c)), x);
#pragma unroll
                for (int e = 0; e < 8; ++e) qn += x[e] * SCn[64 * hi + 8 * c + e]; }
            qn = swap_add(qn);
            const float den = fmaxf(fabsf(sint * qn + rs), __expf(-m_t)), dinv = 1.f / den;
            if (hi == 0) { wsx[r32] = sint * dinv; wsx[32 + r32] = dinv; }
            bf16x8 pa[4];
            PK4(s0, 0, pa[0]); PK4(s0, 8, pa[1]); PK4(s1, 0, pa[2]); PK4(s1, 8, pa[3]);
            f32x16 ao, ai;
#pragma unroll
            for (int r = 0; r < 16; ++r) { ao[r] = 0.f; ai[r] = 0.f; }
#pragma unroll
            for (int ks = 0; ks < 4; ++ks) ao = MFMA32(pa[ks], trfrag(Vt + eb * 512, 0, ks, fb), ao);
#pragma unroll
            for (int ks = 0; ks < 8; ++ks) ai = MFMA32(rowfrag(Qt + lb * 8192, 0, ks, fb), rowfrag(CT + eb * 8192, 0, ks, fb), ai);
#pragma unroll
            for (int r = 0; r < 16; ++r) { const int lr = crow(r, hi); hsum[r] += ai[r] * wsx[lr] + ao[r] * wsx[32 + lr]; }
        }
        __syncthreads();
#pragma unroll
        for (int r = 0; r < 16; ++r) HS[(32 * lb + crow(r, hi)) * 132 + 32 * eb + r32] = hsum[r];
        __syncthreads();
        { const f32x2 gg = *(const f32x2*)(normg + h * 128 + 2 * lane);
#pragma unroll
          for (int i = 0; i < 8; ++i) {
            const int row = wave * 8 + i;
            const f32x2 v = *(const LAS f32x2*)(HS + row * 132 + 2 * lane);
            const float rr = 1.f / sqrtf(wave_sum(v.x * v.x + v.y * v.y) * (1.f / 128.f) + NORM_EPS);
            const float o0 = __builtin_bit_cast(float, go[i] << 16), o1 = __builtin_bit_cast(float, go[i] & 0xffff0000u);
            *(unsigned*)(MIXh + (size_t)(row0 + row) * DM + h * 128 + 2 * lane) = pk2(v.x * rr * gg.x / (1.f + __expf(-o0)), v.y * rr * gg.y / (1.f + __expf(-o1)));
          } }
        __syncthreads();
        if (u + (int)gridDim.x < NU) MO_GATES(u + (int)gridDim.x);
    }
#undef MO_LOADS
#undef MO_WRITE
#undef MO_GATES
}

constexpr size_t W_LBL = W_GLU + 512 * 1024;
__device__ __forceinline__ void s5_build_phase(const Frame& F0, int layer, const float* const* in, bf16_t* MR, bf16_t* PM, float* LBL) {
    PHASE_FRAME(F0);
    const int tid = F.tid;
    LAS float* PWr = (LAS float*)F.lds; LAS float* PWi = PWr + 2 * 34 * 64;
    LAS float* BBr = PWi + 2 * 34 * 64; LAS float* BBi = BBr + 2 * 64 * 16;
    LAS float* CCr = BBi + 2 * 64 * 16; LAS float* CCi = CCr + 16 * 64;
    LAS float* KT = CCi + 16 * 64;
    for (int ug = blockIdx.x; ug < 256; ug += gridDim.x) {
        const int g = ug >> 3, part = ug & 7;
        const float* lre = in[15] + (size_t)layer * 2 * 32 * 64; const float* lim = in[16] + (size_t)layer * 2 * 32 * 64; const float* lst = in[17] + layer * 2 * 32;
        const float* bre = in[18] + ((size_t)layer * 32 + g) * 64 * 16; const float* bim = in[19] + ((size_t)layer * 32 + g) * 64 * 16;
        const float* cre = in[20] + ((size_t)layer * 32 + g) * 16 * 64; const float* cim = in[21] + ((size_t)layer * 32 + g) * 16 * 64;
        const float* dsk = in[22] + ((size_t)layer * 32 + g) * 16;
        for (int idx = tid; idx < 2 * 34 * 64; idx += NWAVES * 64) {
            const int dir = idx / (34 * 64), tau = (idx / 64) % 34, p = idx & 63;
            const float st = expf(lst[dir * 32 + g]), x = lre[(dir * 32 + g) * 64 + p] * st * (float)tau, y = lim[(dir * 32 + g) * 64 + p] * st * (float)tau;
            float sn, cs; sincosf(y, &sn, &cs); const float ex = expf(x);
            PWr[idx] = ex * cs; PWi[idx] = ex * sn;
        }
        for (int idx = tid; idx < 2 * 64 * 16; idx += NWAVES * 64) {
            const int dir = idx >> 10, p = (idx >> 4) & 63, c = idx & 15;
            const float lr = lre[(dir * 32 + g) * 64 + p], li = lim[(dir * 32 + g) * 64 + p], st = expf(lst[dir * 32 + g]), x = lr * st, y = li * st;
            float sn, cs; sincosf(y, &sn, &cs); float sh, ch; sincosf(0.5f * y, &sh, &ch);
            const float er = expm1f(x) * cs - 2.f * sh * sh, ei = expf(x) * sn;
            const float dn = 1.f / (lr * lr + li * li), qr = (er * lr + ei * li) * dn, qi = (ei * lr - er * li) * dn;
            const float br = bre[p * 16 + c], bi = bim[p * 16 + c];
            BBr[idx] = qr * br - qi * bi; BBi[idx] = qr * bi + qi * br;
        }
        for (int idx = tid; idx < 16 * 64; idx += NWAVES * 64) { CCr[idx] = cre[idx]; CCi[idx] = cim[idx]; }
        __syncthreads();
        for (int idx = tid; idx < 2 * 32 * 16; idx += NWAVES * 64) {
            const int dir = idx >> 9, tau = (idx >> 4) & 31, c = idx & 15;
            f32x4 a0 = {0.f, 0.f, 0.f, 0.f}, a1 = a0, a2 = a0, a3 = a0;
            for (int p = 0; p < 64; ++p) {
                const float pr = PWr[(dir * 34 + tau) * 64 + p], pi = PWi[(dir * 34 + tau) * 64 + p], cr = CCr[c * 64 + p], ci = CCi[c * 64 + p];
                const float wr = cr * pr - ci * pi, wi = cr * pi + ci * pr;
                const LAS f32x4* br = (const LAS f32x4*)(BBr + (dir * 64 + p) * 16); const LAS f32x4* bi = (const LAS f32x4*)(BBi + (dir * 64 + p) * 16);
                a0 += br[0] * wr - bi[0] * wi; a1 += br[1] * wr - bi[1] * wi; a2 += br[2] * wr - bi[2] * wi; a3 += br[3] * wr - bi[3] * wi;
            }
            LAS f32x4* kt = (LAS f32x4*)(KT + ((dir * 32 + tau) * 16 + c) * 16);
            kt[0] = a0; kt[1] = a1; kt[2] = a2; kt[3] = a3;
        }
        __syncthreads();
        bf16_t* mr = MR + (size_t)g * 512 * S5K;
        for (int idx = tid; idx < 64 * (S5K / 2); idx += NWAVES * 64) {
            const int row = part * 64 + idx / (S5K / 2), col = (idx % (S5K / 2)) * 2, i = row >> 4, c = row & 15;
            float v[2];
#pragma unroll
            for (int e = 0; e < 2; ++e) {
                const int cc = col + e;
                if (cc < 512) {
                    const int k = cc >> 4, c2 = cc & 15; float a = 0.f;
                    if (k <= i) a += KT[((0 * 32 + (i - k)) * 16 + c) * 16 + c2];
                    if (k >= i) a += KT[((1 * 32 + (k - i)) * 16 + c) * 16 + c2];
                    if (k == i && c == c2) a += dsk[c];
                    v[e] = a;
                } else {
                    const int x = cc - 512, dir = x >> 7, p = (x >> 1) & 63, ri = x & 1, tau = dir == 0 ? i + 1 : S5L - i;
                    const float pr = PWr[(dir * 34 + tau) * 64 + p], pi = PWi[(dir * 34 + tau) * 64 + p], cr = CCr[c * 64 + p], ci = CCi[c * 64 + p];
                    v[e] = ri == 0 ? (cr * pr - ci * pi) : -(cr * pi + ci * pr);
                }
            }
            *(unsigned*)(mr + (size_t)row * S5K + col) = pk2(v[0], v[1]);
        }
        bf16_t* pm = PM + (size_t)g * 256 * 512;
        for (int idx = tid; idx < 32 * 256; idx += NWAVES * 64) {
            const int n = part * 32 + (idx >> 8), col = (idx & 255) * 2, dir = n >> 7, p = (n >> 1) & 63, ri = n & 1;
            float v[2];
#pragma unroll
            for (int e = 0; e < 2; ++e) {
                const int cc = col + e, k = cc >> 4, c2 = cc & 15, tau = dir == 0 ? S5L - 1 - k : k;
                const float pr = PWr[(dir * 34 + tau) * 64 + p], pi = PWi[(dir * 34 + tau) * 64 + p], br = BBr[(dir * 64 + p) * 16 + c2], bi = BBi[(dir * 64 + p) * 16 + c2];
                v[e] = ri == 0 ? (pr * br - pi * bi) : (pr * bi + pi * br);
            }
            *(unsigned*)(pm + (size_t)n * 512 + col) = pk2(v[0], v[1]);
        }
        if (part == 0 && tid < 128) { const int dir = tid >> 6, p = tid & 63; LBL[((g * 2 + dir) * 64 + p) * 2] = PWr[(dir * 34 + S5L) * 64 + p]; LBL[((g * 2 + dir) * 64 + p) * 2 + 1] = PWi[(dir * 34 + S5L) * 64 + p]; }
        __syncthreads();
    }
}
namespace pg8 {
struct S5OrderA { int G, c;
    __device__ bool next(int i, Unit& u) const { const int L = i * G + c; if (L >= 96) return false; const int g = L / 3; u.pm = L; u.pn = g; return true; }
    __device__ __forceinline__ void a_ready(const Unit&) const {} __device__ __forceinline__ void done(const Unit&) const {} };
struct S5OrderB { int G, c;
    __device__ bool next(int i, Unit& u) const { const int L = i * G + c; if (L >= 192) return false; const int g = L / 6, r = L % 6; u.pm = g * 3 + r % 3; u.pn = g * 2 + r / 3; return true; }
    __device__ __forceinline__ void a_ready(const Unit&) const {} __device__ __forceinline__ void done(const Unit&) const {} };
struct EpiS5E {
    static constexpr bool PERM = true; float* E;
    __device__ __forceinline__ void operator()(const f32x4 (&acc)[2][2][4][2], const Unit& u, int wr, int wc, int fr, int fq) const {
        const int row0 = u.pm * BM + wr * 64 + fr, col0 = wc * 32 + 8 * fq;
#pragma unroll
        for (int ai = 0; ai < 2; ++ai)
#pragma unroll
            for (int m = 0; m < 4; ++m) { float* rowp = E + (size_t)(row0 + ai * HALF + m * 16) * 256 + col0;
#pragma unroll
                for (int bj = 0; bj < 2; ++bj) { *(f32x4*)(rowp + bj * HALF) = acc[ai][bj][m][0]; *(f32x4*)(rowp + bj * HALF + 4) = acc[ai][bj][m][1]; } }
    }
};
__device__ __forceinline__ float gelu_tanh(float x) { const float t = 1.5957691216057308f * (x + 0.044715f * x * x * x); return x * __builtin_amdgcn_rcpf(1.f + __expf(-t)); }
struct EpiS5Z {
    static constexpr bool PERM = true; bf16_t* Z;
    __device__ __forceinline__ void operator()(const f32x4 (&acc)[2][2][4][2], const Unit& u, int wr, int wc, int fr, int fq) const {
        const int g = u.pn >> 1, row0 = u.pm * BM + wr * 64 + fr - g * S5NCH;
#pragma unroll
        for (int ai = 0; ai < 2; ++ai)
#pragma unroll
            for (int m = 0; m < 4; ++m) { const int chunk = row0 + ai * HALF + m * 16;
#pragma unroll
                for (int bj = 0; bj < 2; ++bj) { const int col = (u.pn & 1) * BM + bj * HALF + wc * 32 + 8 * fq, i = col >> 4, c0 = col & 15;
                    const f32x4 v0 = acc[ai][bj][m][0], v1 = acc[ai][bj][m][1];
                    u32x4 w; w.x = cvt_pk_bf16(gelu_tanh(v0[0]), gelu_tanh(v0[1])); w.y = cvt_pk_bf16(gelu_tanh(v0[2]), gelu_tanh(v0[3]));
                    w.z = cvt_pk_bf16(gelu_tanh(v1[0]), gelu_tanh(v1[1])); w.w = cvt_pk_bf16(gelu_tanh(v1[2]), gelu_tanh(v1[3]));
                    *(u32x4*)(Z + (size_t)(chunk * S5L + i) * GWID + 16 * g + c0) = w; } }
    }
};
struct EpiGlu {
    static constexpr bool PERM = true; const bf16_t* Z; const float* bias; bf16_t* O;
    __device__ __forceinline__ void operator()(const f32x4 (&acc)[2][2][4][2], const Unit& u, int wr, int wc, int fr, int fq) const {
        const int row0 = u.pm * BM + wr * 64 + fr, col0 = u.pn * BM + wc * 32 + 8 * fq;
#pragma unroll
        for (int ai = 0; ai < 2; ++ai)
#pragma unroll
            for (int m = 0; m < 4; ++m) { const size_t row = (size_t)(row0 + ai * HALF + m * 16);
#pragma unroll
                for (int bj = 0; bj < 2; ++bj) { const int col = col0 + bj * HALF;
                    const u32x4 zz = *(const u32x4*)(Z + row * GWID + col);
                    const f32x4 b0 = *(const f32x4*)(bias + col), b1 = *(const f32x4*)(bias + col + 4);
                    const f32x4 v0 = acc[ai][bj][m][0] + b0, v1 = acc[ai][bj][m][1] + b1;
                    float z[8];
#pragma unroll
                    for (int e = 0; e < 4; ++e) { z[2 * e] = __builtin_bit_cast(float, zz[e] << 16); z[2 * e + 1] = __builtin_bit_cast(float, zz[e] & 0xffff0000u); }
                    u32x4 w;
                    w.x = cvt_pk_bf16(z[0] * __builtin_amdgcn_rcpf(1.f + __expf(-v0[0])), z[1] * __builtin_amdgcn_rcpf(1.f + __expf(-v0[1])));
                    w.y = cvt_pk_bf16(z[2] * __builtin_amdgcn_rcpf(1.f + __expf(-v0[2])), z[3] * __builtin_amdgcn_rcpf(1.f + __expf(-v0[3])));
                    w.z = cvt_pk_bf16(z[4] * __builtin_amdgcn_rcpf(1.f + __expf(-v1[0])), z[5] * __builtin_amdgcn_rcpf(1.f + __expf(-v1[1])));
                    w.w = cvt_pk_bf16(z[6] * __builtin_amdgcn_rcpf(1.f + __expf(-v1[2])), z[7] * __builtin_amdgcn_rcpf(1.f + __expf(-v1[3])));
                    *(u32x4*)(O + row * DM + 1536 + col) = w; } }
    }
};
}
__device__ __forceinline__ void s5_scan_phase(const Frame& F0, int half, const float* E, const float* LBL, bf16_t* UG) {
    PHASE_FRAME(F0);
    const int gt = F.vcu * (NWAVES * 64) + F.tid, NT = F.G * NWAVES * 64;
    const int nseq = half == 0 ? 4 : 6;
    for (int it = gt; it < nseq * 4096; it += NT) {
        const int s = it >> 12, g = (it >> 7) & 31, dir = (it >> 6) & 1, p = it & 63;
        const int row0 = half == 0 ? (s < 2 ? s * 8192 : 16384 + (s - 2) * 4096) : s * 4096, T = (half == 0 && s < 2) ? 8192 : 4096;
        const int c0 = row0 / S5L, ncs = T / S5L;
        const float ar = LBL[((g * 2 + dir) * 64 + p) * 2], ai = LBL[((g * 2 + dir) * 64 + p) * 2 + 1];
        float sr = 0.f, si = 0.f;
        for (int j0 = 0; j0 < ncs; j0 += 32) {
            f32x2 ev[32];
#pragma unroll
            for (int q = 0; q < 32; ++q) { const int ch = dir == 0 ? c0 + j0 + q : c0 + ncs - 1 - (j0 + q); ev[q] = *(const f32x2*)(E + ((size_t)g * S5NCH + ch) * 256 + dir * 128 + 2 * p); }
#pragma unroll
            for (int q = 0; q < 32; ++q) { const int ch = dir == 0 ? c0 + j0 + q : c0 + ncs - 1 - (j0 + q);
                *(unsigned*)(UG + ((size_t)g * S5NCH + ch) * S5K + 512 + dir * 128 + 2 * p) = pk2(sr, si);
                const float nr = ar * sr - ai * si + ev[q][0], ni = ar * si + ai * sr + ev[q][1]; sr = nr; si = ni; }
        }
    }
}

__device__ __forceinline__ void na_phase(const Frame& F0, int half, const bf16_t* PR, const float* rpb, bf16_t* MIXh) {
    PHASE_FRAME(F0);
    const int tid = F.tid, lane = F.lane, wave = F.wave, r32 = lane & 31, hi = lane >> 5;
    LAS unsigned char* Qt = F.lds; LAS unsigned char* Kt = F.lds + 32768; LAS unsigned char* Vt = F.lds + 65536;
    LAS float* RP = (LAS float*)(F.lds + 98304);
    LAS float* wsx = (LAS float*)(F.lds + 114688 + wave * 256);
    const int hl = wave >> 1, qb = wave & 1, qc = 32 * qb + r32, cs = min(max(qc - 8, 0), 48);
    const FragBase fb = make_fragbase(lane);
    constexpr float QS2 = 0.125f * 1.4426950408889634f, LOG2E = 1.4426950408889634f;
    { const int t1 = opaque_tid(wave); for (int i = t1; i < 8 * 465; i += NWAVES * 64) RP[i] = rpb[i]; }
    for (int u = F.vcu; u < (MH / 64) * 2; u += gridDim.x) {
        const int gr = u >> 1, hq = u & 1;
        int row0, r, rows;
        if (half == 0) { if (gr < 256) { row0 = (gr >> 7) * 8192; r = gr & 127; rows = 128; } else { const int g2 = gr - 256; row0 = 16384 + (g2 >> 6) * 4096; r = g2 & 63; rows = 64; } }
        else { row0 = (gr >> 6) * 4096; r = gr & 63; rows = 64; }
        const int rs = min(max(r - 4, 0), rows - 8);
        { const int t2 = opaque_tid(wave);
#pragma unroll
        for (int i = 0; i < 4; ++i) { const int id = t2 + 512 * i, row = id >> 5, c32 = id & 31;
            *(LAS u32x4*)(Qt + (c32 >> 4) * 16384 + off_a(row, c32 & 15)) = *(const u32x4*)(PR + (size_t)(row0 + r * 64 + row) * PRJ_LD + PC_NQ + hq * 256 + c32 * 8); }
        }
        u32x4 kA[4], vA[4], kB[4], vB[4];
#define NA_LOAD(KS, VS, kr) do { _Pragma("unroll") for (int i = 0; i < 4; ++i) { const int id = tid + 512 * i, row = id >> 5, c32 = id & 31; \
            const bf16_t* gp = PR + (size_t)(row0 + (rs + (kr)) * 64 + row) * PRJ_LD + hq * 256 + c32 * 8; KS[i] = *(const u32x4*)(gp + PC_NK); VS[i] = *(const u32x4*)(gp + PC_NV); } } while (0)
#define NA_WRITE(KS, VS) do { _Pragma("unroll") for (int i = 0; i < 4; ++i) { const int id = tid + 512 * i, row = id >> 5, c32 = id & 31; const unsigned o_ = (c32 >> 4) * 16384 + off_a(row, c32 & 15); \
            *(LAS u32x4*)(Kt + o_) = KS[i]; *(LAS u32x4*)(Vt + o_) = VS[i]; } } while (0)
        NA_LOAD(kA, vA, 0); NA_LOAD(kB, vB, 1);
        float m_run = -1e30f, l_run = 0.f;
        f32x16 o[2];
#pragma unroll
        for (int r_ = 0; r_ < 16; ++r_) { o[0][r_] = 0.f; o[1][r_] = 0.f; }
        bf16x8 qf[4];
#pragma unroll 1
        for (int kr = 0; kr < 8; kr += 2) {
            NA_WRITE(kA, vA);
            __syncthreads();
            if (kr == 0) {
#pragma unroll
                for (int kk = 0; kk < 4; ++kk) qf[kk] = rowfrag(Qt + (hl >> 1) * 16384 + qb * 8192 + (hl & 1) * 1024, 0, kk, fb);
            }
            if (kr + 2 < 8) NA_LOAD(kA, vA, kr + 2);
            {
            const LAS unsigned char* Kh = Kt + (hl >> 1) * 16384 + (hl & 1) * 1024; const LAS unsigned char* Vh = Vt + (hl >> 1) * 16384 + (hl & 1) * 1024;
            f32x16 p0, p1;
#pragma unroll
            for (int r_ = 0; r_ < 16; ++r_) { p0[r_] = 0.f; p1[r_] = 0.f; }
#pragma unroll
            for (int kk = 0; kk < 4; ++kk) { p0 = MFMA32(rowfrag(Kh, 0, kk, fb), qf[kk], p0); p1 = MFMA32(rowfrag(Kh, 1, kk, fb), qf[kk], p1); }
            const LAS float* rp = RP + (hq * 4 + hl) * 465 + (rs + (kr) - r + 7) * 31;
            int bq_ = 15 - qc; asm volatile("" : "+v"(bq_));
            int cs_ = cs; asm volatile("" : "+v"(cs_));
            float pmax = -1e30f;
#pragma unroll
            for (int r_ = 0; r_ < 16; ++r_) {
                const int ka = crow(r_, hi), kb = 32 + ka;
                const bool va = (unsigned)(ka - cs_) < 16u, vb = (unsigned)(kb - cs_) < 16u;
                const float ba = rp[min(max(ka + bq_, 0), 30)], bb = rp[min(max(kb + bq_, 0), 30)];
                p0[r_] = va ? p0[r_] * QS2 + ba * LOG2E : -1e30f; p1[r_] = vb ? p1[r_] * QS2 + bb * LOG2E : -1e30f;
                pmax = fmaxf(pmax, fmaxf(p0[r_], p1[r_]));
            }
            pmax = swap_max(pmax);
            const float mn = fmaxf(m_run, pmax), alpha = __builtin_amdgcn_exp2f(m_run - mn); m_run = mn;
            float ps = 0.f;
#pragma unroll
            for (int r_ = 0; r_ < 16; ++r_) { p0[r_] = __builtin_amdgcn_exp2f(p0[r_] - mn); p1[r_] = __builtin_amdgcn_exp2f(p1[r_] - mn); ps += p0[r_] + p1[r_]; }
            ps = swap_add(ps); l_run = l_run * alpha + ps;
            if (hi == 0) wsx[r32] = alpha;
#pragma unroll
            for (int r_ = 0; r_ < 16; ++r_) { const float al = wsx[crow(r_, hi)]; o[0][r_] *= al; o[1][r_] *= al; }
            bf16x8 pa[4];
            PK4(p0, 0, pa[0]); PK4(p0, 8, pa[1]); PK4(p1, 0, pa[2]); PK4(p1, 8, pa[3]);
#pragma unroll
            for (int d = 0; d < 2; ++d)
#pragma unroll
                for (int ks = 0; ks < 4; ++ks) o[d] = MFMA32(pa[ks], trfrag(Vh, d, ks, fb), o[d]);
            }
            __syncthreads();
            NA_WRITE(kB, vB);
            __syncthreads();
            if (kr + 3 < 8) NA_LOAD(kB, vB, kr + 3);
            {
            const LAS unsigned char* Kh = Kt + (hl >> 1) * 16384 + (hl & 1) * 1024; const LAS unsigned char* Vh = Vt + (hl >> 1) * 16384 + (hl & 1) * 1024;
            f32x16 p0, p1;
#pragma unroll
            for (int r_ = 0; r_ < 16; ++r_) { p0[r_] = 0.f; p1[r_] = 0.f; }
#pragma unroll
            for (int kk = 0; kk < 4; ++kk) { p0 = MFMA32(rowfrag(Kh, 0, kk, fb), qf[kk], p0); p1 = MFMA32(rowfrag(Kh, 1, kk, fb), qf[kk], p1); }
            const LAS float* rp = RP + (hq * 4 + hl) * 465 + (rs + (kr + 1) - r + 7) * 31;
            int bq_ = 15 - qc; asm volatile("" : "+v"(bq_));
            int cs_ = cs; asm volatile("" : "+v"(cs_));
            float pmax = -1e30f;
#pragma unroll
            for (int r_ = 0; r_ < 16; ++r_) {
                const int ka = crow(r_, hi), kb = 32 + ka;
                const bool va = (unsigned)(ka - cs_) < 16u, vb = (unsigned)(kb - cs_) < 16u;
                const float ba = rp[min(max(ka + bq_, 0), 30)], bb = rp[min(max(kb + bq_, 0), 30)];
                p0[r_] = va ? p0[r_] * QS2 + ba * LOG2E : -1e30f; p1[r_] = vb ? p1[r_] * QS2 + bb * LOG2E : -1e30f;
                pmax = fmaxf(pmax, fmaxf(p0[r_], p1[r_]));
            }
            pmax = swap_max(pmax);
            const float mn = fmaxf(m_run, pmax), alpha = __builtin_amdgcn_exp2f(m_run - mn); m_run = mn;
            float ps = 0.f;
#pragma unroll
            for (int r_ = 0; r_ < 16; ++r_) { p0[r_] = __builtin_amdgcn_exp2f(p0[r_] - mn); p1[r_] = __builtin_amdgcn_exp2f(p1[r_] - mn); ps += p0[r_] + p1[r_]; }
            ps = swap_add(ps); l_run = l_run * alpha + ps;
            if (hi == 0) wsx[r32] = alpha;
#pragma unroll
            for (int r_ = 0; r_ < 16; ++r_) { const float al = wsx[crow(r_, hi)]; o[0][r_] *= al; o[1][r_] *= al; }
            bf16x8 pa[4];
            PK4(p0, 0, pa[0]); PK4(p0, 8, pa[1]); PK4(p1, 0, pa[2]); PK4(p1, 8, pa[3]);
#pragma unroll
            for (int d = 0; d < 2; ++d)
#pragma unroll
                for (int ks = 0; ks < 4; ++ks) o[d] = MFMA32(pa[ks], trfrag(Vh, d, ks, fb), o[d]);
            }
            __syncthreads();
        }
        if (hi == 0) wsx[32 + r32] = l_run;
        const int head = hq * 4 + hl;
#pragma unroll
        for (int r_ = 0; r_ < 16; ++r_) { const int q = 32 * qb + crow(r_, hi); const float rl = 1.f / wsx[32 + crow(r_, hi)];
            bf16_t* op = MIXh + (size_t)(row0 + r * 64 + q) * DM + 1024 + head * 64;
            op[r32] = (bf16_t)f2bf(o[0][r_] * rl); op[32 + r32] = (bf16_t)f2bf(o[1][r_] * rl); }
#undef NA_LOAD
#undef NA_WRITE
    }
}

__device__ __forceinline__ void zero_mixed_cols(const Frame& F0, bf16_t* MIXh, int c0) {
    PHASE_FRAME(F0);
    const long gt = (long)F.vcu * (NWAVES * 64) + F.tid, NT = (long)F.G * NWAVES * 64;
    for (long it = gt; it < (long)MH * 64; it += NT) { const int row = (int)(it >> 6), ch = (int)(it & 63);
        *(u32x4*)(MIXh + (size_t)row * DM + c0 + ch * 8) = (u32x4){0u, 0u, 0u, 0u}; }
}

#ifndef EN_DIFF
#define EN_DIFF 1
#endif
#ifndef EN_MLSTM
#define EN_MLSTM 1
#endif
#ifndef EN_NA
#define EN_NA 1
#endif
#ifndef EN_S5
#define EN_S5 1
#endif
struct Args { const float* in[31]; float* out; unsigned char* ws; int ph_lo, ph_hi; };
constexpr size_t SZ_WGATE = (size_t)DM * DFF, SZ_WDOWN = (size_t)DFF * DM;

__global__ void __launch_bounds__(NWAVES * 64, 2) mk_fwd(Args args) {
    extern __shared__ __attribute__((aligned(16))) unsigned char lds_raw[];
    Frame F;
    F.lds = (LAS unsigned char*)lds_raw;
    F.MISC = (volatile LAS unsigned*)(F.lds + MISC_OFF);
    F.tid = threadIdx.x; F.lane = F.tid & 63; F.wave = __builtin_amdgcn_readfirstlane(F.tid >> 6);
    F.G = gridDim.x; { const int bx = blockIdx.x; F.vcu = (F.G % 8 == 0) ? (bx % 8) * (F.G / 8) + bx / 8 : bx; }
    unsigned char* ws = args.ws;
    unsigned* ctl = (unsigned*)(ws + WS_CTL);
    for (int u = F.tid; u < (LDS_BYTES - LDSCTL_OFF) / 4; u += NWAVES * 64) ((LAS unsigned*)(F.lds + LDSCTL_OFF))[u] = 0u;
    __syncthreads();
    XcdBarrier bar = xcd_barrier_post(ctl + CW_BAR, F.MISC + 8);
    const int lo = args.ph_lo, hi = args.ph_hi;
    int ph = 0;
#define IN_PH() (lo <= ph && ph < hi)
#define END_PH() do { if (lo <= ph && ph + 1 < hi) xcd_barrier(bar, F.wave); ++ph; } while (0)

    float* X = args.out;
    _Float16* XH = (_Float16*)((unsigned char*)args.out + (size_t)MTOT * DM * 2);
    bf16_t* XN = (bf16_t*)(ws + WS_XN);
    bf16_t* HB = (bf16_t*)(ws + WS_BIG);
    bf16_t* PROJ = (bf16_t*)(ws + MX_PROJ);
    bf16_t* UG = (bf16_t*)(ws + MX_UG);
    float* GATES = (float*)(ws + MX_GATES);
    float* ROPE = (float*)(ws + WS_ROPE);
    float* S5E = (float*)(ws + MX_E); bf16_t* S5Z = (bf16_t*)(ws + MX_Z);
    bf16_t* QKC = (bf16_t*)(ws + MX_QKC); bf16_t* CST = (bf16_t*)(ws + MX_CST); float* NST = (float*)(ws + MX_NST); float* MSC = (float*)(ws + MX_MSC);

{ constexpr int layer = 0;
        if (IN_PH()) {
{ constexpr int rep = 0;
            convert_ffn_weights(F, args.in[3] + layer * SZ_WGATE, args.in[4] + layer * SZ_WGATE, args.in[5] + layer * SZ_WDOWN, (bf16_t*)(ws + W_GU1), (bf16_t*)(ws + W_D1));
            convert_ffn_weights(F, args.in[27] + layer * SZ_WGATE, args.in[28] + layer * SZ_WGATE, args.in[29] + layer * SZ_WDOWN, (bf16_t*)(ws + W_GU2), (bf16_t*)(ws + W_D2));
            convert_mixer_weights(F, args.in[7] + (size_t)layer * DM * IN_W, args.in[25] + (size_t)layer * DM * DM, args.in[23] + (size_t)layer * GWID * GWID,
                                  (bf16_t*)(ws + W_IN), (bf16_t*)(ws + W_OUT), (bf16_t*)(ws + W_GLU));
}
            if (layer == 0) rope_table_phase(F, ROPE);
            __syncthreads();
{ constexpr int rep = 0;
            if (EN_S5) s5_build_phase(F, layer, args.in, (bf16_t*)(ws + W_S5MR), (bf16_t*)(ws + W_S5P), (float*)(ws + W_LBL));
}
        }
        END_PH();
{ constexpr int f = 0;
            if (IN_PH()) {
{ constexpr int rep = 0;
                const float* g = (f == 0 ? args.in[2] : args.in[26]) + layer * DM;
                if (layer == 0 && f == 0) rms_phase(F, args.in[0], args.in[1], nullptr, nullptr, nullptr, g, XN, nullptr);
                else if (f == 0) rms_phase(F, nullptr, nullptr, XH, XN, XN, g, XN, XH);
                else rms_phase(F, nullptr, nullptr, XH, (const bf16_t*)(ws + WS_SPARE), HB, g, XN, XH);
}
            }
            END_PH();
            if (IN_PH()) {
{ constexpr int rep = 0;
                pg8::Gemm g{XN, (const bf16_t*)(ws + (f == 0 ? W_GU1 : W_GU2)), DM, DM, DM};
                pg8::StaticOrder S; S.init(MTOT / 256, 2 * DFF / 256, F.G, (int)blockIdx.x, 32);
                pg8::EpiSwiglu E{HB, DFF};
                pg8::gemm_phase<pg8::EpiSwiglu, pg8::StaticOrder, true, true>(F.lds, g, S, E, F.wave);
}
            }
            END_PH();
            if (IN_PH()) {
{ constexpr int rep = 0;
                pg8::Gemm g{HB, (const bf16_t*)(ws + (f == 0 ? W_D1 : W_D2)), DFF, DFF, DFF};
                pg8::StaticOrder S; S.init(MTOT / 256, DM / 256, F.G, (int)blockIdx.x, 4, 0);
                pg8::EpiDelta E{XN, DM, 0.5f};
                pg8::gemm_phase<pg8::EpiDelta, pg8::StaticOrder, true, true>(F.lds, g, S, E, F.wave);
}
            }
            END_PH();
            if (f == 0) {
                if (IN_PH()) { if (layer == 0) rms_phase(F, args.in[0], args.in[1], nullptr, XN, XN, args.in[6] + layer * DM, XN, XH);
                    else rms_phase(F, nullptr, nullptr, XH, XN, XN, args.in[6] + layer * DM, XN, XH); }
                END_PH();
{ constexpr int half = 0;
                    bf16_t* MIXh = XN + (size_t)half * MH * DM;
                    if (IN_PH()) {
{ constexpr int rep = 0;
                        pg8::Gemm g{XN + (size_t)half * MH * DM, (const bf16_t*)(ws + W_IN), DM, DM, DM};
                        pg8::StaticOrder S; S.init(MH / 256, IN_WP / 256, F.G, (int)blockIdx.x, 32);
                        pg8::EpiInProj E{PROJ, UG, GATES, args.in[10] + layer * 16, ROPE, half};
                        pg8::gemm_phase<pg8::EpiInProj, pg8::StaticOrder, true, true>(F.lds, g, S, E, F.wave);
}
                    }
                    END_PH();
                    if (IN_PH()) {
{ constexpr int rep = 0;
                        if (EN_MLSTM) { mlstm_conv_phase(F, half, PROJ, QKC, args.in[8] + layer * 5 * 1024, args.in[9] + layer * 1024); mlstm_scalar_phase(F, GATES, MSC); }
}
                        if (!EN_MLSTM) zero_mixed_cols(F, MIXh, 0);
                        if (!EN_DIFF) zero_mixed_cols(F, MIXh, 512);
                        if (!EN_NA) zero_mixed_cols(F, MIXh, 1024);
                        if (!EN_S5) zero_mixed_cols(F, MIXh, 1536);
                        if (EN_S5) { __syncthreads();
                            pg8::Gemm g{UG, (const bf16_t*)(ws + W_S5P), 512, S5K, 512}; pg8::S5OrderA S{F.G, (int)blockIdx.x}; pg8::EpiS5E E{S5E};
                            pg8::gemm_phase<pg8::EpiS5E, pg8::S5OrderA, true, true>(F.lds, g, S, E, F.wave); }
                    }
                    END_PH();
                    if (IN_PH()) {
{ constexpr int rep = 0;
                        if (EN_S5) s5_scan_phase(F, half, S5E, (const float*)(ws + W_LBL), UG);
}
{ constexpr int rep = 0;
                        if (EN_NA) { na_phase(F, half, PROJ, args.in[14] + (size_t)layer * 8 * 465, MIXh); __syncthreads(); }
}
{ constexpr int rep = 0;
                        if (EN_MLSTM) mlstm_state_phase(F, PROJ, QKC, MSC, CST, NST);
}
                    }
                    END_PH();
                    if (IN_PH()) {
                        if (EN_MLSTM) mlstm_scan_phase(F, half, MSC, CST, NST);
{ constexpr int rep = 0;
                        if (EN_S5) { pg8::Gemm g{UG, (const bf16_t*)(ws + W_S5MR), S5K, S5K, S5K}; pg8::S5OrderB S{F.G, (int)blockIdx.x}; pg8::EpiS5Z E{S5Z};
                            pg8::gemm_phase<pg8::EpiS5Z, pg8::S5OrderB, true, true>(F.lds, g, S, E, F.wave); __syncthreads(); }
}
{ constexpr int rep = 0;
                        if (EN_DIFF) diffattn_phase(F, half, layer, PROJ, MIXh, args.in[12] + layer * 256, args.in[13] + layer * 128);
}
                    }
                    END_PH();
                    if (IN_PH()) {
{ constexpr int rep = 0;
                        if (EN_MLSTM) mlstm_out_phase(F, PROJ, QKC, MSC, CST, NST, args.in[11] + layer * GWID, MIXh);
}
                        if (EN_S5) { __syncthreads();
                            pg8::Gemm g{S5Z, (const bf16_t*)(ws + W_GLU), GWID, GWID, GWID}; pg8::StaticOrder S; S.init(MH / 256, GWID / 256, F.G, (int)blockIdx.x);
                            pg8::EpiGlu E{S5Z, args.in[24] + layer * GWID, MIXh};
                            pg8::gemm_phase<pg8::EpiGlu, pg8::StaticOrder, true, true>(F.lds, g, S, E, F.wave); }
                    }
                    END_PH();
                    if (IN_PH()) {
{ constexpr int rep = 0;
                        pg8::Gemm g{MIXh, (const bf16_t*)(ws + W_OUT), DM, DM, DM};
                        pg8::StaticOrder S; S.init(MH / 256, DM / 256, F.G, (int)blockIdx.x, 32);
                        pg8::EpiDelta E{half == 0 ? (bf16_t*)(ws + WS_SPARE) : HB + (size_t)MH * DM, DM, 1.0f};
                        pg8::gemm_phase<pg8::EpiDelta, pg8::StaticOrder, true, true>(F.lds, g, S, E, F.wave);
}
                    }
                    END_PH();
}
{ constexpr int half = 1;
                    bf16_t* MIXh = XN + (size_t)half * MH * DM;
                    if (IN_PH()) {
{ constexpr int rep = 0;
                        pg8::Gemm g{XN + (size_t)half * MH * DM, (const bf16_t*)(ws + W_IN), DM, DM, DM};
                        pg8::StaticOrder S; S.init(MH / 256, IN_WP / 256, F.G, (int)blockIdx.x, 32);
                        pg8::EpiInProj E{PROJ, UG, GATES, args.in[10] + layer * 16, ROPE, half};
                        pg8::gemm_phase<pg8::EpiInProj, pg8::StaticOrder, true, true>(F.lds, g, S, E, F.wave);
}
                    }
                    END_PH();
                    if (IN_PH()) {
{ constexpr int rep = 0;
                        if (EN_MLSTM) { mlstm_conv_phase(F, half, PROJ, QKC, args.in[8] + layer * 5 * 1024, args.in[9] + layer * 1024); mlstm_scalar_phase(F, GATES, MSC); }
}
                        if (!EN_MLSTM) zero_mixed_cols(F, MIXh, 0);
                        if (!EN_DIFF) zero_mixed_cols(F, MIXh, 512);
                        if (!EN_NA) zero_mixed_cols(F, MIXh, 1024);
                        if (!EN_S5) zero_mixed_cols(F, MIXh, 1536);
                        if (EN_S5) { __syncthreads();
                            pg8::Gemm g{UG, (const bf16_t*)(ws + W_S5P), 512, S5K, 512}; pg8::S5OrderA S{F.G, (int)blockIdx.x}; pg8::EpiS5E E{S5E};
                            pg8::gemm_phase<pg8::EpiS5E, pg8::S5OrderA, true, true>(F.lds, g, S, E, F.wave); }
                    }
                    END_PH();
                    if (IN_PH()) {
{ constexpr int rep = 0;
                        if (EN_S5) s5_scan_phase(F, half, S5E, (const float*)(ws + W_LBL), UG);
}
{ constexpr int rep = 0;
                        if (EN_NA) { na_phase(F, half, PROJ, args.in[14] + (size_t)layer * 8 * 465, MIXh); __syncthreads(); }
}
{ constexpr int rep = 0;
                        if (EN_MLSTM) mlstm_state_phase(F, PROJ, QKC, MSC, CST, NST);
}
                    }
                    END_PH();
                    if (IN_PH()) {
                        if (EN_MLSTM) mlstm_scan_phase(F, half, MSC, CST, NST);
{ constexpr int rep = 0;
                        if (EN_S5) { pg8::Gemm g{UG, (const bf16_t*)(ws + W_S5MR), S5K, S5K, S5K}; pg8::S5OrderB S{F.G, (int)blockIdx.x}; pg8::EpiS5Z E{S5Z};
                            pg8::gemm_phase<pg8::EpiS5Z, pg8::S5OrderB, true, true>(F.lds, g, S, E, F.wave); __syncthreads(); }
}
{ constexpr int rep = 0;
                        if (EN_DIFF) diffattn_phase(F, half, layer, PROJ, MIXh, args.in[12] + layer * 256, args.in[13] + layer * 128);
}
                    }
                    END_PH();
                    if (IN_PH()) {
{ constexpr int rep = 0;
                        if (EN_MLSTM) mlstm_out_phase(F, PROJ, QKC, MSC, CST, NST, args.in[11] + layer * GWID, MIXh);
}
                        if (EN_S5) { __syncthreads();
                            pg8::Gemm g{S5Z, (const bf16_t*)(ws + W_GLU), GWID, GWID, GWID}; pg8::StaticOrder S; S.init(MH / 256, GWID / 256, F.G, (int)blockIdx.x);
                            pg8::EpiGlu E{S5Z, args.in[24] + layer * GWID, MIXh};
                            pg8::gemm_phase<pg8::EpiGlu, pg8::StaticOrder, true, true>(F.lds, g, S, E, F.wave); }
                    }
                    END_PH();
                    if (IN_PH()) {
{ constexpr int rep = 0;
                        pg8::Gemm g{MIXh, (const bf16_t*)(ws + W_OUT), DM, DM, DM};
                        pg8::StaticOrder S; S.init(MH / 256, DM / 256, F.G, (int)blockIdx.x, 32);
                        pg8::EpiDelta E{half == 0 ? (bf16_t*)(ws + WS_SPARE) : HB + (size_t)MH * DM, DM, 1.0f};
                        pg8::gemm_phase<pg8::EpiDelta, pg8::StaticOrder, true, true>(F.lds, g, S, E, F.wave);
}
                    }
                    END_PH();
}
            }
}
{ constexpr int f = 1;
            if (IN_PH()) {
{ constexpr int rep = 0;
                const float* g = (f == 0 ? args.in[2] : args.in[26]) + layer * DM;
                if (layer == 0 && f == 0) rms_phase(F, args.in[0], args.in[1], nullptr, nullptr, nullptr, g, XN, nullptr);
                else if (f == 0) rms_phase(F, nullptr, nullptr, XH, XN, XN, g, XN, XH);
                else rms_phase(F, nullptr, nullptr, XH, (const bf16_t*)(ws + WS_SPARE), HB, g, XN, XH);
}
            }
            END_PH();
            if (IN_PH()) {
{ constexpr int rep = 0;
                pg8::Gemm g{XN, (const bf16_t*)(ws + (f == 0 ? W_GU1 : W_GU2)), DM, DM, DM};
                pg8::StaticOrder S; S.init(MTOT / 256, 2 * DFF / 256, F.G, (int)blockIdx.x, 32);
                pg8::EpiSwiglu E{HB, DFF};
                pg8::gemm_phase<pg8::EpiSwiglu, pg8::StaticOrder, true, true>(F.lds, g, S, E, F.wave);
}
            }
            END_PH();
            if (IN_PH()) {
{ constexpr int rep = 0;
                pg8::Gemm g{HB, (const bf16_t*)(ws + (f == 0 ? W_D1 : W_D2)), DFF, DFF, DFF};
                pg8::StaticOrder S; S.init(MTOT / 256, DM / 256, F.G, (int)blockIdx.x, 4, 0);
                pg8::EpiDelta E{XN, DM, 0.5f};
                pg8::gemm_phase<pg8::EpiDelta, pg8::StaticOrder, true, true>(F.lds, g, S, E, F.wave);
}
            }
            END_PH();
            if (f == 0) {
                if (IN_PH()) { if (layer == 0) rms_phase(F, args.in[0], args.in[1], nullptr, XN, XN, args.in[6] + layer * DM, XN, XH);
                    else rms_phase(F, nullptr, nullptr, XH, XN, XN, args.in[6] + layer * DM, XN, XH); }
                END_PH();
{ constexpr int half = 0;
                    bf16_t* MIXh = XN + (size_t)half * MH * DM;
                    if (IN_PH()) {
{ constexpr int rep = 0;
                        pg8::Gemm g{XN + (size_t)half * MH * DM, (const bf16_t*)(ws + W_IN), DM, DM, DM};
                        pg8::StaticOrder S; S.init(MH / 256, IN_WP / 256, F.G, (int)blockIdx.x, 32);
                        pg8::EpiInProj E{PROJ, UG, GATES, args.in[10] + layer * 16, ROPE, half};
                        pg8::gemm_phase<pg8::EpiInProj, pg8::StaticOrder, true, true>(F.lds, g, S, E, F.wave);
}
                    }
                    END_PH();
                    if (IN_PH()) {
{ constexpr int rep = 0;
                        if (EN_MLSTM) { mlstm_conv_phase(F, half, PROJ, QKC, args.in[8] + layer * 5 * 1024, args.in[9] + layer * 1024); mlstm_scalar_phase(F, GATES, MSC); }
}
                        if (!EN_MLSTM) zero_mixed_cols(F, MIXh, 0);
                        if (!EN_DIFF) zero_mixed_cols(F, MIXh, 512);
                        if (!EN_NA) zero_mixed_cols(F, MIXh, 1024);
                        if (!EN_S5) zero_mixed_cols(F, MIXh, 1536);
                        if (EN_S5) { __syncthreads();
                            pg8::Gemm g{UG, (const bf16_t*)(ws + W_S5P), 512, S5K, 512}; pg8::S5OrderA S{F.G, (int)blockIdx.x}; pg8::EpiS5E E{S5E};
                            pg8::gemm_phase<pg8::EpiS5E, pg8::S5OrderA, true, true>(F.lds, g, S, E, F.wave); }
                    }
                    END_PH();
                    if (IN_PH()) {
{ constexpr int rep = 0;
                        if (EN_S5) s5_scan_phase(F, half, S5E, (const float*)(ws + W_LBL), UG);
}
{ constexpr int rep = 0;
                        if (EN_NA) { na_phase(F, half, PROJ, args.in[14] + (size_t)layer * 8 * 465, MIXh); __syncthreads(); }
}
{ constexpr int rep = 0;
                        if (EN_MLSTM) mlstm_state_phase(F, PROJ, QKC, MSC, CST, NST);
}
                    }
                    END_PH();
                    if (IN_PH()) {
                        if (EN_MLSTM) mlstm_scan_phase(F, half, MSC, CST, NST);
{ constexpr int rep = 0;
                        if (EN_S5) { pg8::Gemm g{UG, (const bf16_t*)(ws + W_S5MR), S5K, S5K, S5K}; pg8::S5OrderB S{F.G, (int)blockIdx.x}; pg8::EpiS5Z E{S5Z};
                            pg8::gemm_phase<pg8::EpiS5Z, pg8::S5OrderB, true, true>(F.lds, g, S, E, F.wave); __syncthreads(); }
}
{ constexpr int rep = 0;
                        if (EN_DIFF) diffattn_phase(F, half, layer, PROJ, MIXh, args.in[12] + layer * 256, args.in[13] + layer * 128);
}
                    }
                    END_PH();
                    if (IN_PH()) {
{ constexpr int rep = 0;
                        if (EN_MLSTM) mlstm_out_phase(F, PROJ, QKC, MSC, CST, NST, args.in[11] + layer * GWID, MIXh);
}
                        if (EN_S5) { __syncthreads();
                            pg8::Gemm g{S5Z, (const bf16_t*)(ws + W_GLU), GWID, GWID, GWID}; pg8::StaticOrder S; S.init(MH / 256, GWID / 256, F.G, (int)blockIdx.x);
                            pg8::EpiGlu E{S5Z, args.in[24] + layer * GWID, MIXh};
                            pg8::gemm_phase<pg8::EpiGlu, pg8::StaticOrder, true, true>(F.lds, g, S, E, F.wave); }
                    }
                    END_PH();
                    if (IN_PH()) {
{ constexpr int rep = 0;
                        pg8::Gemm g{MIXh, (const bf16_t*)(ws + W_OUT), DM, DM, DM};
                        pg8::StaticOrder S; S.init(MH / 256, DM / 256, F.G, (int)blockIdx.x, 32);
                        pg8::EpiDelta E{half == 0 ? (bf16_t*)(ws + WS_SPARE) : HB + (size_t)MH * DM, DM, 1.0f};
                        pg8::gemm_phase<pg8::EpiDelta, pg8::StaticOrder, true, true>(F.lds, g, S, E, F.wave);
}
                    }
                    END_PH();
}
{ constexpr int half = 1;
                    bf16_t* MIXh = XN + (size_t)half * MH * DM;
                    if (IN_PH()) {
{ constexpr int rep = 0;
                        pg8::Gemm g{XN + (size_t)half * MH * DM, (const bf16_t*)(ws + W_IN), DM, DM, DM};
                        pg8::StaticOrder S; S.init(MH / 256, IN_WP / 256, F.G, (int)blockIdx.x, 32);
                        pg8::EpiInProj E{PROJ, UG, GATES, args.in[10] + layer * 16, ROPE, half};
                        pg8::gemm_phase<pg8::EpiInProj, pg8::StaticOrder, true, true>(F.lds, g, S, E, F.wave);
}
                    }
                    END_PH();
                    if (IN_PH()) {
{ constexpr int rep = 0;
                        if (EN_MLSTM) { mlstm_conv_phase(F, half, PROJ, QKC, args.in[8] + layer * 5 * 1024, args.in[9] + layer * 1024); mlstm_scalar_phase(F, GATES, MSC); }
}
                        if (!EN_MLSTM) zero_mixed_cols(F, MIXh, 0);
                        if (!EN_DIFF) zero_mixed_cols(F, MIXh, 512);
                        if (!EN_NA) zero_mixed_cols(F, MIXh, 1024);
                        if (!EN_S5) zero_mixed_cols(F, MIXh, 1536);
                        if (EN_S5) { __syncthreads();
                            pg8::Gemm g{UG, (const bf16_t*)(ws + W_S5P), 512, S5K, 512}; pg8::S5OrderA S{F.G, (int)blockIdx.x}; pg8::EpiS5E E{S5E};
                            pg8::gemm_phase<pg8::EpiS5E, pg8::S5OrderA, true, true>(F.lds, g, S, E, F.wave); }
                    }
                    END_PH();
                    if (IN_PH()) {
{ constexpr int rep = 0;
                        if (EN_S5) s5_scan_phase(F, half, S5E, (const float*)(ws + W_LBL), UG);
}
{ constexpr int rep = 0;
                        if (EN_NA) { na_phase(F, half, PROJ, args.in[14] + (size_t)layer * 8 * 465, MIXh); __syncthreads(); }
}
{ constexpr int rep = 0;
                        if (EN_MLSTM) mlstm_state_phase(F, PROJ, QKC, MSC, CST, NST);
}
                    }
                    END_PH();
                    if (IN_PH()) {
                        if (EN_MLSTM) mlstm_scan_phase(F, half, MSC, CST, NST);
{ constexpr int rep = 0;
                        if (EN_S5) { pg8::Gemm g{UG, (const bf16_t*)(ws + W_S5MR), S5K, S5K, S5K}; pg8::S5OrderB S{F.G, (int)blockIdx.x}; pg8::EpiS5Z E{S5Z};
                            pg8::gemm_phase<pg8::EpiS5Z, pg8::S5OrderB, true, true>(F.lds, g, S, E, F.wave); __syncthreads(); }
}
{ constexpr int rep = 0;
                        if (EN_DIFF) diffattn_phase(F, half, layer, PROJ, MIXh, args.in[12] + layer * 256, args.in[13] + layer * 128);
}
                    }
                    END_PH();
                    if (IN_PH()) {
{ constexpr int rep = 0;
                        if (EN_MLSTM) mlstm_out_phase(F, PROJ, QKC, MSC, CST, NST, args.in[11] + layer * GWID, MIXh);
}
                        if (EN_S5) { __syncthreads();
                            pg8::Gemm g{S5Z, (const bf16_t*)(ws + W_GLU), GWID, GWID, GWID}; pg8::StaticOrder S; S.init(MH / 256, GWID / 256, F.G, (int)blockIdx.x);
                            pg8::EpiGlu E{S5Z, args.in[24] + layer * GWID, MIXh};
                            pg8::gemm_phase<pg8::EpiGlu, pg8::StaticOrder, true, true>(F.lds, g, S, E, F.wave); }
                    }
                    END_PH();
                    if (IN_PH()) {
{ constexpr int rep = 0;
                        pg8::Gemm g{MIXh, (const bf16_t*)(ws + W_OUT), DM, DM, DM};
                        pg8::StaticOrder S; S.init(MH / 256, DM / 256, F.G, (int)blockIdx.x, 32);
                        pg8::EpiDelta E{half == 0 ? (bf16_t*)(ws + WS_SPARE) : HB + (size_t)MH * DM, DM, 1.0f};
                        pg8::gemm_phase<pg8::EpiDelta, pg8::StaticOrder, true, true>(F.lds, g, S, E, F.wave);
}
                    }
                    END_PH();
}
            }
}
}
{ constexpr int layer = 1;
        if (IN_PH()) {
{ constexpr int rep = 0;
            convert_ffn_weights(F, args.in[3] + layer * SZ_WGATE, args.in[4] + layer * SZ_WGATE, args.in[5] + layer * SZ_WDOWN, (bf16_t*)(ws + W_GU1), (bf16_t*)(ws + W_D1));
            convert_ffn_weights(F, args.in[27] + layer * SZ_WGATE, args.in[28] + layer * SZ_WGATE, args.in[29] + layer * SZ_WDOWN, (bf16_t*)(ws + W_GU2), (bf16_t*)(ws + W_D2));
            convert_mixer_weights(F, args.in[7] + (size_t)layer * DM * IN_W, args.in[25] + (size_t)layer * DM * DM, args.in[23] + (size_t)layer * GWID * GWID,
                                  (bf16_t*)(ws + W_IN), (bf16_t*)(ws + W_OUT), (bf16_t*)(ws + W_GLU));
}
            if (layer == 0) rope_table_phase(F, ROPE);
            __syncthreads();
{ constexpr int rep = 0;
            if (EN_S5) s5_build_phase(F, layer, args.in, (bf16_t*)(ws + W_S5MR), (bf16_t*)(ws + W_S5P), (float*)(ws + W_LBL));
}
        }
        END_PH();
{ constexpr int f = 0;
            if (IN_PH()) {
{ constexpr int rep = 0;
                const float* g = (f == 0 ? args.in[2] : args.in[26]) + layer * DM;
                if (layer == 0 && f == 0) rms_phase(F, args.in[0], args.in[1], nullptr, nullptr, nullptr, g, XN, nullptr);
                else if (f == 0) rms_phase(F, nullptr, nullptr, XH, XN, XN, g, XN, XH);
                else rms_phase(F, nullptr, nullptr, XH, (const bf16_t*)(ws + WS_SPARE), HB, g, XN, XH);
}
            }
            END_PH();
            if (IN_PH()) {
{ constexpr int rep = 0;
                pg8::Gemm g{XN, (const bf16_t*)(ws + (f == 0 ? W_GU1 : W_GU2)), DM, DM, DM};
                pg8::StaticOrder S; S.init(MTOT / 256, 2 * DFF / 256, F.G, (int)blockIdx.x, 32);
                pg8::EpiSwiglu E{HB, DFF};
                pg8::gemm_phase<pg8::EpiSwiglu, pg8::StaticOrder, true, true>(F.lds, g, S, E, F.wave);
}
            }
            END_PH();
            if (IN_PH()) {
{ constexpr int rep = 0;
                pg8::Gemm g{HB, (const bf16_t*)(ws + (f == 0 ? W_D1 : W_D2)), DFF, DFF, DFF};
                pg8::StaticOrder S; S.init(MTOT / 256, DM / 256, F.G, (int)blockIdx.x, 4, 0);
                pg8::EpiDelta E{XN, DM, 0.5f};
                pg8::gemm_phase<pg8::EpiDelta, pg8::StaticOrder, true, true>(F.lds, g, S, E, F.wave);
}
            }
            END_PH();
            if (f == 0) {
                if (IN_PH()) { if (layer == 0) rms_phase(F, args.in[0], args.in[1], nullptr, XN, XN, args.in[6] + layer * DM, XN, XH);
                    else rms_phase(F, nullptr, nullptr, XH, XN, XN, args.in[6] + layer * DM, XN, XH); }
                END_PH();
{ constexpr int half = 0;
                    bf16_t* MIXh = XN + (size_t)half * MH * DM;
                    if (IN_PH()) {
{ constexpr int rep = 0;
                        pg8::Gemm g{XN + (size_t)half * MH * DM, (const bf16_t*)(ws + W_IN), DM, DM, DM};
                        pg8::StaticOrder S; S.init(MH / 256, IN_WP / 256, F.G, (int)blockIdx.x, 32);
                        pg8::EpiInProj E{PROJ, UG, GATES, args.in[10] + layer * 16, ROPE, half};
                        pg8::gemm_phase<pg8::EpiInProj, pg8::StaticOrder, true, true>(F.lds, g, S, E, F.wave);
}
                    }
                    END_PH();
                    if (IN_PH()) {
{ constexpr int rep = 0;
                        if (EN_MLSTM) { mlstm_conv_phase(F, half, PROJ, QKC, args.in[8] + layer * 5 * 1024, args.in[9] + layer * 1024); mlstm_scalar_phase(F, GATES, MSC); }
}
                        if (!EN_MLSTM) zero_mixed_cols(F, MIXh, 0);
                        if (!EN_DIFF) zero_mixed_cols(F, MIXh, 512);
                        if (!EN_NA) zero_mixed_cols(F, MIXh, 1024);
                        if (!EN_S5) zero_mixed_cols(F, MIXh, 1536);
                        if (EN_S5) { __syncthreads();
                            pg8::Gemm g{UG, (const bf16_t*)(ws + W_S5P), 512, S5K, 512}; pg8::S5OrderA S{F.G, (int)blockIdx.x}; pg8::EpiS5E E{S5E};
                            pg8::gemm_phase<pg8::EpiS5E, pg8::S5OrderA, true, true>(F.lds, g, S, E, F.wave); }
                    }
                    END_PH();
                    if (IN_PH()) {
{ constexpr int rep = 0;
                        if (EN_S5) s5_scan_phase(F, half, S5E, (const float*)(ws + W_LBL), UG);
}
{ constexpr int rep = 0;
                        if (EN_NA) { na_phase(F, half, PROJ, args.in[14] + (size_t)layer * 8 * 465, MIXh); __syncthreads(); }
}
{ constexpr int rep = 0;
                        if (EN_MLSTM) mlstm_state_phase(F, PROJ, QKC, MSC, CST, NST);
}
                    }
                    END_PH();
                    if (IN_PH()) {
                        if (EN_MLSTM) mlstm_scan_phase(F, half, MSC, CST, NST);
{ constexpr int rep = 0;
                        if (EN_S5) { pg8::Gemm g{UG, (const bf16_t*)(ws + W_S5MR), S5K, S5K, S5K}; pg8::S5OrderB S{F.G, (int)blockIdx.x}; pg8::EpiS5Z E{S5Z};
                            pg8::gemm_phase<pg8::EpiS5Z, pg8::S5OrderB, true, true>(F.lds, g, S, E, F.wave); __syncthreads(); }
}
{ constexpr int rep = 0;
                        if (EN_DIFF) diffattn_phase(F, half, layer, PROJ, MIXh, args.in[12] + layer * 256, args.in[13] + layer * 128);
}
                    }
                    END_PH();
                    if (IN_PH()) {
{ constexpr int rep = 0;
                        if (EN_MLSTM) mlstm_out_phase(F, PROJ, QKC, MSC, CST, NST, args.in[11] + layer * GWID, MIXh);
}
                        if (EN_S5) { __syncthreads();
                            pg8::Gemm g{S5Z, (const bf16_t*)(ws + W_GLU), GWID, GWID, GWID}; pg8::StaticOrder S; S.init(MH / 256, GWID / 256, F.G, (int)blockIdx.x);
                            pg8::EpiGlu E{S5Z, args.in[24] + layer * GWID, MIXh};
                            pg8::gemm_phase<pg8::EpiGlu, pg8::StaticOrder, true, true>(F.lds, g, S, E, F.wave); }
                    }
                    END_PH();
                    if (IN_PH()) {
{ constexpr int rep = 0;
                        pg8::Gemm g{MIXh, (const bf16_t*)(ws + W_OUT), DM, DM, DM};
                        pg8::StaticOrder S; S.init(MH / 256, DM / 256, F.G, (int)blockIdx.x, 32);
                        pg8::EpiDelta E{half == 0 ? (bf16_t*)(ws + WS_SPARE) : HB + (size_t)MH * DM, DM, 1.0f};
                        pg8::gemm_phase<pg8::EpiDelta, pg8::StaticOrder, true, true>(F.lds, g, S, E, F.wave);
}
                    }
                    END_PH();
}
{ constexpr int half = 1;
                    bf16_t* MIXh = XN + (size_t)half * MH * DM;
                    if (IN_PH()) {
{ constexpr int rep = 0;
                        pg8::Gemm g{XN + (size_t)half * MH * DM, (const bf16_t*)(ws + W_IN), DM, DM, DM};
                        pg8::StaticOrder S; S.init(MH / 256, IN_WP / 256, F.G, (int)blockIdx.x, 32);
                        pg8::EpiInProj E{PROJ, UG, GATES, args.in[10] + layer * 16, ROPE, half};
                        pg8::gemm_phase<pg8::EpiInProj, pg8::StaticOrder, true, true>(F.lds, g, S, E, F.wave);
}
                    }
                    END_PH();
                    if (IN_PH()) {
{ constexpr int rep = 0;
                        if (EN_MLSTM) { mlstm_conv_phase(F, half, PROJ, QKC, args.in[8] + layer * 5 * 1024, args.in[9] + layer * 1024); mlstm_scalar_phase(F, GATES, MSC); }
}
                        if (!EN_MLSTM) zero_mixed_cols(F, MIXh, 0);
                        if (!EN_DIFF) zero_mixed_cols(F, MIXh, 512);
                        if (!EN_NA) zero_mixed_cols(F, MIXh, 1024);
                        if (!EN_S5) zero_mixed_cols(F, MIXh, 1536);
                        if (EN_S5) { __syncthreads();
                            pg8::Gemm g{UG, (const bf16_t*)(ws + W_S5P), 512, S5K, 512}; pg8::S5OrderA S{F.G, (int)blockIdx.x}; pg8::EpiS5E E{S5E};
                            pg8::gemm_phase<pg8::EpiS5E, pg8::S5OrderA, true, true>(F.lds, g, S, E, F.wave); }
                    }
                    END_PH();
                    if (IN_PH()) {
{ constexpr int rep = 0;
                        if (EN_S5) s5_scan_phase(F, half, S5E, (const float*)(ws + W_LBL), UG);
}
{ constexpr int rep = 0;
                        if (EN_NA) { na_phase(F, half, PROJ, args.in[14] + (size_t)layer * 8 * 465, MIXh); __syncthreads(); }
}
{ constexpr int rep = 0;
                        if (EN_MLSTM) mlstm_state_phase(F, PROJ, QKC, MSC, CST, NST);
}
                    }
                    END_PH();
                    if (IN_PH()) {
                        if (EN_MLSTM) mlstm_scan_phase(F, half, MSC, CST, NST);
{ constexpr int rep = 0;
                        if (EN_S5) { pg8::Gemm g{UG, (const bf16_t*)(ws + W_S5MR), S5K, S5K, S5K}; pg8::S5OrderB S{F.G, (int)blockIdx.x}; pg8::EpiS5Z E{S5Z};
                            pg8::gemm_phase<pg8::EpiS5Z, pg8::S5OrderB, true, true>(F.lds, g, S, E, F.wave); __syncthreads(); }
}
{ constexpr int rep = 0;
                        if (EN_DIFF) diffattn_phase(F, half, layer, PROJ, MIXh, args.in[12] + layer * 256, args.in[13] + layer * 128);
}
                    }
                    END_PH();
                    if (IN_PH()) {
{ constexpr int rep = 0;
                        if (EN_MLSTM) mlstm_out_phase(F, PROJ, QKC, MSC, CST, NST, args.in[11] + layer * GWID, MIXh);
}
                        if (EN_S5) { __syncthreads();
                            pg8::Gemm g{S5Z, (const bf16_t*)(ws + W_GLU), GWID, GWID, GWID}; pg8::StaticOrder S; S.init(MH / 256, GWID / 256, F.G, (int)blockIdx.x);
                            pg8::EpiGlu E{S5Z, args.in[24] + layer * GWID, MIXh};
                            pg8::gemm_phase<pg8::EpiGlu, pg8::StaticOrder, true, true>(F.lds, g, S, E, F.wave); }
                    }
                    END_PH();
                    if (IN_PH()) {
{ constexpr int rep = 0;
                        pg8::Gemm g{MIXh, (const bf16_t*)(ws + W_OUT), DM, DM, DM};
                        pg8::StaticOrder S; S.init(MH / 256, DM / 256, F.G, (int)blockIdx.x, 32);
                        pg8::EpiDelta E{half == 0 ? (bf16_t*)(ws + WS_SPARE) : HB + (size_t)MH * DM, DM, 1.0f};
                        pg8::gemm_phase<pg8::EpiDelta, pg8::StaticOrder, true, true>(F.lds, g, S, E, F.wave);
}
                    }
                    END_PH();
}
            }
}
{ constexpr int f = 1;
            if (IN_PH()) {
{ constexpr int rep = 0;
                const float* g = (f == 0 ? args.in[2] : args.in[26]) + layer * DM;
                if (layer == 0 && f == 0) rms_phase(F, args.in[0], args.in[1], nullptr, nullptr, nullptr, g, XN, nullptr);
                else if (f == 0) rms_phase(F, nullptr, nullptr, XH, XN, XN, g, XN, XH);
                else rms_phase(F, nullptr, nullptr, XH, (const bf16_t*)(ws + WS_SPARE), HB, g, XN, XH);
}
            }
            END_PH();
            if (IN_PH()) {
{ constexpr int rep = 0;
                pg8::Gemm g{XN, (const bf16_t*)(ws + (f == 0 ? W_GU1 : W_GU2)), DM, DM, DM};
                pg8::StaticOrder S; S.init(MTOT / 256, 2 * DFF / 256, F.G, (int)blockIdx.x, 32);
                pg8::EpiSwiglu E{HB, DFF};
                pg8::gemm_phase<pg8::EpiSwiglu, pg8::StaticOrder, true, true>(F.lds, g, S, E, F.wave);
}
            }
            END_PH();
            if (IN_PH()) {
{ constexpr int rep = 0;
                pg8::Gemm g{HB, (const bf16_t*)(ws + (f == 0 ? W_D1 : W_D2)), DFF, DFF, DFF};
                pg8::StaticOrder S; S.init(MTOT / 256, DM / 256, F.G, (int)blockIdx.x, 4, 0);
                pg8::EpiDelta E{XN, DM, 0.5f};
                pg8::gemm_phase<pg8::EpiDelta, pg8::StaticOrder, true, true>(F.lds, g, S, E, F.wave);
}
            }
            END_PH();
            if (f == 0) {
                if (IN_PH()) { if (layer == 0) rms_phase(F, args.in[0], args.in[1], nullptr, XN, XN, args.in[6] + layer * DM, XN, XH);
                    else rms_phase(F, nullptr, nullptr, XH, XN, XN, args.in[6] + layer * DM, XN, XH); }
                END_PH();
{ constexpr int half = 0;
                    bf16_t* MIXh = XN + (size_t)half * MH * DM;
                    if (IN_PH()) {
{ constexpr int rep = 0;
                        pg8::Gemm g{XN + (size_t)half * MH * DM, (const bf16_t*)(ws + W_IN), DM, DM, DM};
                        pg8::StaticOrder S; S.init(MH / 256, IN_WP / 256, F.G, (int)blockIdx.x, 32);
                        pg8::EpiInProj E{PROJ, UG, GATES, args.in[10] + layer * 16, ROPE, half};
                        pg8::gemm_phase<pg8::EpiInProj, pg8::StaticOrder, true, true>(F.lds, g, S, E, F.wave);
}
                    }
                    END_PH();
                    if (IN_PH()) {
{ constexpr int rep = 0;
                        if (EN_MLSTM) { mlstm_conv_phase(F, half, PROJ, QKC, args.in[8] + layer * 5 * 1024, args.in[9] + layer * 1024); mlstm_scalar_phase(F, GATES, MSC); }
}
                        if (!EN_MLSTM) zero_mixed_cols(F, MIXh, 0);
                        if (!EN_DIFF) zero_mixed_cols(F, MIXh, 512);
                        if (!EN_NA) zero_mixed_cols(F, MIXh, 1024);
                        if (!EN_S5) zero_mixed_cols(F, MIXh, 1536);
                        if (EN_S5) { __syncthreads();
                            pg8::Gemm g{UG, (const bf16_t*)(ws + W_S5P), 512, S5K, 512}; pg8::S5OrderA S{F.G, (int)blockIdx.x}; pg8::EpiS5E E{S5E};
                            pg8::gemm_phase<pg8::EpiS5E, pg8::S5OrderA, true, true>(F.lds, g, S, E, F.wave); }
                    }
                    END_PH();
                    if (IN_PH()) {
{ constexpr int rep = 0;
                        if (EN_S5) s5_scan_phase(F, half, S5E, (const float*)(ws + W_LBL), UG);
}
{ constexpr int rep = 0;
                        if (EN_NA) { na_phase(F, half, PROJ, args.in[14] + (size_t)layer * 8 * 465, MIXh); __syncthreads(); }
}
{ constexpr int rep = 0;
                        if (EN_MLSTM) mlstm_state_phase(F, PROJ, QKC, MSC, CST, NST);
}
                    }
                    END_PH();
                    if (IN_PH()) {
                        if (EN_MLSTM) mlstm_scan_phase(F, half, MSC, CST, NST);
{ constexpr int rep = 0;
                        if (EN_S5) { pg8::Gemm g{UG, (const bf16_t*)(ws + W_S5MR), S5K, S5K, S5K}; pg8::S5OrderB S{F.G, (int)blockIdx.x}; pg8::EpiS5Z E{S5Z};
                            pg8::gemm_phase<pg8::EpiS5Z, pg8::S5OrderB, true, true>(F.lds, g, S, E, F.wave); __syncthreads(); }
}
{ constexpr int rep = 0;
                        if (EN_DIFF) diffattn_phase(F, half, layer, PROJ, MIXh, args.in[12] + layer * 256, args.in[13] + layer * 128);
}
                    }
                    END_PH();
                    if (IN_PH()) {
{ constexpr int rep = 0;
                        if (EN_MLSTM) mlstm_out_phase(F, PROJ, QKC, MSC, CST, NST, args.in[11] + layer * GWID, MIXh);
}
                        if (EN_S5) { __syncthreads();
                            pg8::Gemm g{S5Z, (const bf16_t*)(ws + W_GLU), GWID, GWID, GWID}; pg8::StaticOrder S; S.init(MH / 256, GWID / 256, F.G, (int)blockIdx.x);
                            pg8::EpiGlu E{S5Z, args.in[24] + layer * GWID, MIXh};
                            pg8::gemm_phase<pg8::EpiGlu, pg8::StaticOrder, true, true>(F.lds, g, S, E, F.wave); }
                    }
                    END_PH();
                    if (IN_PH()) {
{ constexpr int rep = 0;
                        pg8::Gemm g{MIXh, (const bf16_t*)(ws + W_OUT), DM, DM, DM};
                        pg8::StaticOrder S; S.init(MH / 256, DM / 256, F.G, (int)blockIdx.x, 32);
                        pg8::EpiDelta E{half == 0 ? (bf16_t*)(ws + WS_SPARE) : HB + (size_t)MH * DM, DM, 1.0f};
                        pg8::gemm_phase<pg8::EpiDelta, pg8::StaticOrder, true, true>(F.lds, g, S, E, F.wave);
}
                    }
                    END_PH();
}
{ constexpr int half = 1;
                    bf16_t* MIXh = XN + (size_t)half * MH * DM;
                    if (IN_PH()) {
{ constexpr int rep = 0;
                        pg8::Gemm g{XN + (size_t)half * MH * DM, (const bf16_t*)(ws + W_IN), DM, DM, DM};
                        pg8::StaticOrder S; S.init(MH / 256, IN_WP / 256, F.G, (int)blockIdx.x, 32);
                        pg8::EpiInProj E{PROJ, UG, GATES, args.in[10] + layer * 16, ROPE, half};
                        pg8::gemm_phase<pg8::EpiInProj, pg8::StaticOrder, true, true>(F.lds, g, S, E, F.wave);
}
                    }
                    END_PH();
                    if (IN_PH()) {
{ constexpr int rep = 0;
                        if (EN_MLSTM) { mlstm_conv_phase(F, half, PROJ, QKC, args.in[8] + layer * 5 * 1024, args.in[9] + layer * 1024); mlstm_scalar_phase(F, GATES, MSC); }
}
                        if (!EN_MLSTM) zero_mixed_cols(F, MIXh, 0);
                        if (!EN_DIFF) zero_mixed_cols(F, MIXh, 512);
                        if (!EN_NA) zero_mixed_cols(F, MIXh, 1024);
                        if (!EN_S5) zero_mixed_cols(F, MIXh, 1536);
                        if (EN_S5) { __syncthreads();
                            pg8::Gemm g{UG, (const bf16_t*)(ws + W_S5P), 512, S5K, 512}; pg8::S5OrderA S{F.G, (int)blockIdx.x}; pg8::EpiS5E E{S5E};
                            pg8::gemm_phase<pg8::EpiS5E, pg8::S5OrderA, true, true>(F.lds, g, S, E, F.wave); }
                    }
                    END_PH();
                    if (IN_PH()) {
{ constexpr int rep = 0;
                        if (EN_S5) s5_scan_phase(F, half, S5E, (const float*)(ws + W_LBL), UG);
}
{ constexpr int rep = 0;
                        if (EN_NA) { na_phase(F, half, PROJ, args.in[14] + (size_t)layer * 8 * 465, MIXh); __syncthreads(); }
}
{ constexpr int rep = 0;
                        if (EN_MLSTM) mlstm_state_phase(F, PROJ, QKC, MSC, CST, NST);
}
                    }
                    END_PH();
                    if (IN_PH()) {
                        if (EN_MLSTM) mlstm_scan_phase(F, half, MSC, CST, NST);
{ constexpr int rep = 0;
                        if (EN_S5) { pg8::Gemm g{UG, (const bf16_t*)(ws + W_S5MR), S5K, S5K, S5K}; pg8::S5OrderB S{F.G, (int)blockIdx.x}; pg8::EpiS5Z E{S5Z};
                            pg8::gemm_phase<pg8::EpiS5Z, pg8::S5OrderB, true, true>(F.lds, g, S, E, F.wave); __syncthreads(); }
}
{ constexpr int rep = 0;
                        if (EN_DIFF) diffattn_phase(F, half, layer, PROJ, MIXh, args.in[12] + layer * 256, args.in[13] + layer * 128);
}
                    }
                    END_PH();
                    if (IN_PH()) {
{ constexpr int rep = 0;
                        if (EN_MLSTM) mlstm_out_phase(F, PROJ, QKC, MSC, CST, NST, args.in[11] + layer * GWID, MIXh);
}
                        if (EN_S5) { __syncthreads();
                            pg8::Gemm g{S5Z, (const bf16_t*)(ws + W_GLU), GWID, GWID, GWID}; pg8::StaticOrder S; S.init(MH / 256, GWID / 256, F.G, (int)blockIdx.x);
                            pg8::EpiGlu E{S5Z, args.in[24] + layer * GWID, MIXh};
                            pg8::gemm_phase<pg8::EpiGlu, pg8::StaticOrder, true, true>(F.lds, g, S, E, F.wave); }
                    }
                    END_PH();
                    if (IN_PH()) {
{ constexpr int rep = 0;
                        pg8::Gemm g{MIXh, (const bf16_t*)(ws + W_OUT), DM, DM, DM};
                        pg8::StaticOrder S; S.init(MH / 256, DM / 256, F.G, (int)blockIdx.x, 32);
                        pg8::EpiDelta E{half == 0 ? (bf16_t*)(ws + WS_SPARE) : HB + (size_t)MH * DM, DM, 1.0f};
                        pg8::gemm_phase<pg8::EpiDelta, pg8::StaticOrder, true, true>(F.lds, g, S, E, F.wave);
}
                    }
                    END_PH();
}
            }
}
}
    if (IN_PH()) {
        constexpr int FT = 3072, A_END = MH - FT;
        _Float16* XT = (_Float16*)(ws + WS_SPARE);
        { const long gt = (long)F.vcu * (NWAVES * 64) + opaque_tid(F.wave), NT = (long)F.G * NWAVES * 64;
          for (long i = gt; i < (long)FT * DM / 8; i += NT) *(u32x4*)(XT + i * 8) = *(const u32x4*)(XH + (size_t)(MTOT - FT) * DM + i * 8); }
        final_norm_rows(F, X, XH, XN, args.in[30], 0, MH, 0);
        for (int a0 = 0; a0 < A_END; ) {
            xcd_barrier(bar, F.wave);
            const int a1 = (a0 + MH) / 2;
            final_norm_rows(F, X, XH, XN, args.in[30], MH + a0, MH + a1, 0);
            a0 = a1;
        }
        xcd_barrier(bar, F.wave);
        final_norm_rows(F, X, XT, XN, args.in[30], MTOT - FT, MTOT, MTOT - FT);
        if (xb_ld(ctl + CW_BAR + XB_TMO) != 0u) {
            const int gw = F.vcu * NWAVES + F.wave, NGW = F.G * NWAVES, ln = opaque_tid(F.wave) & 63; const float q = __builtin_nanf("");
            for (int m = gw; m < MTOT; m += NGW) X[(size_t)m * DM + ln] = q;
        }
    }
    ++ph;
#undef IN_PH
#undef END_PH
}

extern "C" void kernel_launch(void* const* d_in, const int* in_sizes, int n_in, void* d_out, int out_size, void* d_ws, size_t ws_size, hipStream_t stream) {
    static int grid = 0;
    if (grid == 0) {
        if (n_in != 31 || out_size != MTOT * DM || ws_size < WS_END) { fprintf(stderr, "kernel_launch: shape mismatch: n_in %d out %d ws %zu (need %zu)\n", n_in, out_size, ws_size, (size_t)WS_END); grid = -1; return; }
        int dev = 0, cus = 0, per_cu = 0;
        if (hipGetDevice(&dev) != hipSuccess || hipDeviceGetAttribute(&cus, hipDeviceAttributeMultiprocessorCount, dev) != hipSuccess) { grid = -1; return; }
        if (hipFuncSetAttribute((const void*)mk_fwd, hipFuncAttributeMaxDynamicSharedMemorySize, LDS_BYTES) != hipSuccess) { fprintf(stderr, "kernel_launch: hipFuncSetAttribute failed\n"); grid = -1; return; }
        if (hipOccupancyMaxActiveBlocksPerMultiprocessor(&per_cu, (const void*)mk_fwd, NWAVES * 64, LDS_BYTES) != hipSuccess || per_cu < 1) { fprintf(stderr, "kernel_launch: occupancy query says %d\n", per_cu); (void)hipGetLastError(); grid = -1; return; }
        grid = cus;
    }
    if (grid < 0) return;
    (void)hipMemsetAsync((char*)d_ws + WS_CTL, 0, CTL_ZERO_BYTES, stream);
    Args a{};
    for (int i = 0; i < 31; ++i) a.in[i] = (const float*)d_in[i];
    a.out = (float*)d_out; a.ws = (unsigned char*)d_ws; a.ph_lo = 0; a.ph_hi = 1 << 30;
    hipLaunchKernelGGL(mk_fwd, dim3(grid), dim3(NWAVES * 64), LDS_BYTES, stream, a);
    const hipError_t le = hipPeekAtLastError();
    if (le != hipSuccess) fprintf(stderr, "kernel_launch: launch failed: %s\n", hipGetErrorName(le));
}
```

Measured before the change: 18.00 ms.

## Merge first RMSNorm into weight-prep phase and defer half-0 out-projection into half-1 in-proj phase

Moves the pre-FFN1 RMSNorm into the same phase as weight conversion and S5 build, which removes one grid-wide barrier per layer. The half-0 output-projection GEMM no longer gets its own phase; it is folded into the half-1 input-projection phase, so the two GEMMs share one barrier. The control-region memset grows to 1 MiB and the barrier-word static_assert is dropped. The half-0 out-projection now reads XN (where half-0 mixer output lives), and its ordering relative to the writes of the following phases has to stay correct.

```diff
diff --git a/kernel.hip b/kernel.hip
--- a/kernel.hip
+++ b/kernel.hip
@@ -19,7 +19,7 @@
 constexpr int NWAVES = 8;
 
 constexpr size_t MiB = 1u << 20;
-constexpr size_t WS_CTL = 0, CTL_ZERO_BYTES = 32 * 1024;
+constexpr size_t WS_CTL = 0, CTL_ZERO_BYTES = 1 * MiB;
 constexpr size_t WS_ROPE = 1 * MiB;
 constexpr size_t WS_W = 4 * MiB;
 constexpr size_t W_GU1 = WS_W, W_D1 = W_GU1 + 44 * MiB, W_GU2 = W_D1 + 22 * MiB, W_D2 = W_GU2 + 44 * MiB;
@@ -30,7 +30,6 @@
 constexpr size_t WS_END = 1016 * MiB;
 static_assert(W_END <= WS_XN, "weights fit");
 constexpr int CW_BAR = 4096;
-static_assert((CW_BAR + 3456) * 4 <= (int)CTL_ZERO_BYTES, "barrier words inside the per-call memset");
 
 constexpr int RING_BYTES = 131072;
 constexpr int LDSCTL_OFF = RING_BYTES, MISC_OFF = LDSCTL_OFF + 320;
@@ -1347,18 +1346,15 @@
 { constexpr int rep = 0;
             if (EN_S5) s5_build_phase(F, layer, args.in, (bf16_t*)(ws + W_S5MR), (bf16_t*)(ws + W_S5P), (float*)(ws + W_LBL));
 }
+            if (layer == 0) rms_phase(F, args.in[0], args.in[1], nullptr, nullptr, nullptr, args.in[2] + layer * DM, XN, nullptr);
+            else rms_phase(F, nullptr, nullptr, XH, XN, XN, args.in[2] + layer * DM, XN, XH);
         }
         END_PH();
 { constexpr int f = 0;
-            if (IN_PH()) {
-{ constexpr int rep = 0;
-                const float* g = (f == 0 ? args.in[2] : args.in[26]) + layer * DM;
-                if (layer == 0 && f == 0) rms_phase(F, args.in[0], args.in[1], nullptr, nullptr, nullptr, g, XN, nullptr);
-                else if (f == 0) rms_phase(F, nullptr, nullptr, XH, XN, XN, g, XN, XH);
-                else rms_phase(F, nullptr, nullptr, XH, (const bf16_t*)(ws + WS_SPARE), HB, g, XN, XH);
-}
-            }
+            if (f == 1) {
+            if (IN_PH()) rms_phase(F, nullptr, nullptr, XH, (const bf16_t*)(ws + WS_SPARE), HB, args.in[26] + layer * DM, XN, XH);
             END_PH();
+            }
             if (IN_PH()) {
 { constexpr int rep = 0;
                 pg8::Gemm g{XN, (const bf16_t*)(ws + (f == 0 ? W_GU1 : W_GU2)), DM, DM, DM};
@@ -1390,6 +1386,12 @@
                         pg8::EpiInProj E{PROJ, UG, GATES, args.in[10] + layer * 16, ROPE, half};
                         pg8::gemm_phase<pg8::EpiInProj, pg8::StaticOrder, true, true>(F.lds, g, S, E, F.wave);
 }
+                        if (half == 1) {
+                            pg8::Gemm g0{XN, (const bf16_t*)(ws + W_OUT), DM, DM, DM};
+                            pg8::StaticOrder S0; S0.init(MH / 256, DM / 256, F.G, (int)blockIdx.x, 32);
+                            pg8::EpiDelta E0{(bf16_t*)(ws + WS_SPARE), DM, 1.0f};
+                            pg8::gemm_phase<pg8::EpiDelta, pg8::StaticOrder, true, true>(F.lds, g0, S0, E0, F.wave);
+                        }
                     }
                     END_PH();
                     if (IN_PH()) {
@@ -1438,15 +1440,15 @@
                             pg8::gemm_phase<pg8::EpiGlu, pg8::StaticOrder, true, true>(F.lds, g, S, E, F.wave); }
                     }
                     END_PH();
-                    if (IN_PH()) {
-{ constexpr int rep = 0;
+                    if (half == 1) {
+                    if (IN_PH()) {
                         pg8::Gemm g{MIXh, (const bf16_t*)(ws + W_OUT), DM, DM, DM};
                         pg8::StaticOrder S; S.init(MH / 256, DM / 256, F.G, (int)blockIdx.x, 32);
-                        pg8::EpiDelta E{half == 0 ? (bf16_t*)(ws + WS_SPARE) : HB + (size_t)MH * DM, DM, 1.0f};
+                        pg8::EpiDelta E{HB + (size_t)MH * DM, DM, 1.0f};
                         pg8::gemm_phase<pg8::EpiDelta, pg8::StaticOrder, true, true>(F.lds, g, S, E, F.wave);
-}
-                    }
-                    END_PH();
+                    }
+                    END_PH();
+                    }
 }
 { constexpr int half = 1;
                     bf16_t* MIXh = XN + (size_t)half * MH * DM;
@@ -1457,6 +1459,12 @@
                         pg8::EpiInProj E{PROJ, UG, GATES, args.in[10] + layer * 16, ROPE, half};
                         pg8::gemm_phase<pg8::EpiInProj, pg8::StaticOrder, true, true>(F.lds, g, S, E, F.wave);
 }
+                        if (half == 1) {
+                            pg8::Gemm g0{XN, (const bf16_t*)(ws + W_OUT), DM, DM, DM};
+                            pg8::StaticOrder S0; S0.init(MH / 256, DM / 256, F.G, (int)blockIdx.x, 32);
+                            pg8::EpiDelta E0{(bf16_t*)(ws + WS_SPARE), DM, 1.0f};
+                            pg8::gemm_phase<pg8::EpiDelta, pg8::StaticOrder, true, true>(F.lds, g0, S0, E0, F.wave);
+                        }
                     }
                     END_PH();
                     if (IN_PH()) {
@@ -1505,28 +1513,23 @@
                             pg8::gemm_phase<pg8::EpiGlu, pg8::StaticOrder, true, true>(F.lds, g, S, E, F.wave); }
                     }
                     END_PH();
-                    if (IN_PH()) {
-{ constexpr int rep = 0;
+                    if (half == 1) {
+                    if (IN_PH()) {
                         pg8::Gemm g{MIXh, (const bf16_t*)(ws + W_OUT), DM, DM, DM};
                         pg8::StaticOrder S; S.init(MH / 256, DM / 256, F.G, (int)blockIdx.x, 32);
-                        pg8::EpiDelta E{half == 0 ? (bf16_t*)(ws + WS_SPARE) : HB + (size_t)MH * DM, DM, 1.0f};
+                        pg8::EpiDelta E{HB + (size_t)MH * DM, DM, 1.0f};
                         pg8::gemm_phase<pg8::EpiDelta, pg8::StaticOrder, true, true>(F.lds, g, S, E, F.wave);
-}
-                    }
-                    END_PH();
+                    }
+                    END_PH();
+                    }
 }
             }
 }
 { constexpr int f = 1;
-            if (IN_PH()) {
-{ constexpr int rep = 0;
-                const float* g = (f == 0 ? args.in[2] : args.in[26]) + layer * DM;
-                if (layer == 0 && f == 0) rms_phase(F, args.in[0], args.in[1], nullptr, nullptr, nullptr, g, XN, nullptr);
-                else if (f == 0) rms_phase(F, nullptr, nullptr, XH, XN, XN, g, XN, XH);
-                else rms_phase(F, nullptr, nullptr, XH, (const bf16_t*)(ws + WS_SPARE), HB, g, XN, XH);
-}
-            }
+            if (f == 1) {
+            if (IN_PH()) rms_phase(F, nullptr, nullptr, XH, (const bf16_t*)(ws + WS_SPARE), HB, args.in[26] + layer * DM, XN, XH);
             END_PH();
+            }
             if (IN_PH()) {
 { constexpr int rep = 0;
                 pg8::Gemm g{XN, (const bf16_t*)(ws + (f == 0 ? W_GU1 : W_GU2)), DM, DM, DM};
@@ -1558,6 +1561,12 @@
                         pg8::EpiInProj E{PROJ, UG, GATES, args.in[10] + layer * 16, ROPE, half};
                         pg8::gemm_phase<pg8::EpiInProj, pg8::StaticOrder, true, true>(F.lds, g, S, E, F.wave);
 }
+                        if (half == 1) {
+                            pg8::Gemm g0{XN, (const bf16_t*)(ws + W_OUT), DM, DM, DM};
+                            pg8::StaticOrder S0; S0.init(MH / 256, DM / 256, F.G, (int)blockIdx.x, 32);
+                            pg8::EpiDelta E0{(bf16_t*)(ws + WS_SPARE), DM, 1.0f};
+                            pg8::gemm_phase<pg8::EpiDelta, pg8::StaticOrder, true, true>(F.lds, g0, S0, E0, F.wave);
+                        }
                     }
                     END_PH();
                     if (IN_PH()) {
@@ -1606,15 +1615,15 @@
                             pg8::gemm_phase<pg8::EpiGlu, pg8::StaticOrder, true, true>(F.lds, g, S, E, F.wave); }
                     }
                     END_PH();
-                    if (IN_PH()) {
-{ constexpr int rep = 0;
+                    if (half == 1) {
+                    if (IN_PH()) {
                         pg8::Gemm g{MIXh, (const bf16_t*)(ws + W_OUT), DM, DM, DM};
                         pg8::StaticOrder S; S.init(MH / 256, DM / 256, F.G, (int)blockIdx.x, 32);
-                        pg8::EpiDelta E{half == 0 ? (bf16_t*)(ws + WS_SPARE) : HB + (size_t)MH * DM, DM, 1.0f};
+                        pg8::EpiDelta E{HB + (size_t)MH * DM, DM, 1.0f};
                         pg8::gemm_phase<pg8::EpiDelta, pg8::StaticOrder, true, true>(F.lds, g, S, E, F.wave);
-}
-                    }
-                    END_PH();
+                    }
+                    END_PH();
+                    }
 }
 { constexpr int half = 1;
                     bf16_t* MIXh = XN + (size_t)half * MH * DM;
@@ -1625,6 +1634,12 @@
                         pg8::EpiInProj E{PROJ, UG, GATES, args.in[10] + layer * 16, ROPE, half};
                         pg8::gemm_phase<pg8::EpiInProj, pg8::StaticOrder, true, true>(F.lds, g, S, E, F.wave);
 }
+                        if (half == 1) {
+                            pg8::Gemm g0{XN, (const bf16_t*)(ws + W_OUT), DM, DM, DM};
+                            pg8::StaticOrder S0; S0.init(MH / 256, DM / 256, F.G, (int)blockIdx.x, 32);
+                            pg8::EpiDelta E0{(bf16_t*)(ws + WS_SPARE), DM, 1.0f};
+                            pg8::gemm_phase<pg8::EpiDelta, pg8::StaticOrder, true, true>(F.lds, g0, S0, E0, F.wave);
+                        }
                     }
                     END_PH();
                     if (IN_PH()) {
@@ -1673,15 +1688,15 @@
                             pg8::gemm_phase<pg8::EpiGlu, pg8::StaticOrder, true, true>(F.lds, g, S, E, F.wave); }
                     }
                     END_PH();
-                    if (IN_PH()) {
-{ constexpr int rep = 0;
+                    if (half == 1) {
+                    if (IN_PH()) {
                         pg8::Gemm g{MIXh, (const bf16_t*)(ws + W_OUT), DM, DM, DM};
                         pg8::StaticOrder S; S.init(MH / 256, DM / 256, F.G, (int)blockIdx.x, 32);
-                        pg8::EpiDelta E{half == 0 ? (bf16_t*)(ws + WS_SPARE) : HB + (size_t)MH * DM, DM, 1.0f};
+                        pg8::EpiDelta E{HB + (size_t)MH * DM, DM, 1.0f};
                         pg8::gemm_phase<pg8::EpiDelta, pg8::StaticOrder, true, true>(F.lds, g, S, E, F.wave);
-}
-                    }
-                    END_PH();
+                    }
+                    END_PH();
+                    }
 }
             }
 }
@@ -1699,18 +1714,15 @@
 { constexpr int rep = 0;
             if (EN_S5) s5_build_phase(F, layer, args.in, (bf16_t*)(ws + W_S5MR), (bf16_t*)(ws + W_S5P), (float*)(ws + W_LBL));
 }
+            if (layer == 0) rms_phase(F, args.in[0], args.in[1], nullptr, nullptr, nullptr, args.in[2] + layer * DM, XN, nullptr);
+            else rms_phase(F, nullptr, nullptr, XH, XN, XN, args.in[2] + layer * DM, XN, XH);
         }
         END_PH();
 { constexpr int f = 0;
-            if (IN_PH()) {
-{ constexpr int rep = 0;
-                const float* g = (f == 0 ? args.in[2] : args.in[26]) + layer * DM;
-                if (layer == 0 && f == 0) rms_phase(F, args.in[0], args.in[1], nullptr, nullptr, nullptr, g, XN, nullptr);
-                else if (f == 0) rms_phase(F, nullptr, nullptr, XH, XN, XN, g, XN, XH);
-                else rms_phase(F, nullptr, nullptr, XH, (const bf16_t*)(ws + WS_SPARE), HB, g, XN, XH);
-}
-            }
+            if (f == 1) {
+            if (IN_PH()) rms_phase(F, nullptr, nullptr, XH, (const bf16_t*)(ws + WS_SPARE), HB, args.in[26] + layer * DM, XN, XH);
             END_PH();
+            }
             if (IN_PH()) {
 { constexpr int rep = 0;
                 pg8::Gemm g{XN, (const bf16_t*)(ws + (f == 0 ? W_GU1 : W_GU2)), DM, DM, DM};
@@ -1742,6 +1754,12 @@
                         pg8::EpiInProj E{PROJ, UG, GATES, args.in[10] + layer * 16, ROPE, half};
                         pg8::gemm_phase<pg8::EpiInProj, pg8::StaticOrder, true, true>(F.lds, g, S, E, F.wave);
 }
+                        if (half == 1) {
+                            pg8::Gemm g0{XN, (const bf16_t*)(ws + W_OUT), DM, DM, DM};
+                            pg8::StaticOrder S0; S0.init(MH / 256, DM / 256, F.G, (int)blockIdx.x, 32);
+                            pg8::EpiDelta E0{(bf16_t*)(ws + WS_SPARE), DM, 1.0f};
+                            pg8::gemm_phase<pg8::EpiDelta, pg8::StaticOrder, true, true>(F.lds, g0, S0, E0, F.wave);
+                        }
                     }
                     END_PH();
                     if (IN_PH()) {
@@ -1790,15 +1808,15 @@
                             pg8::gemm_phase<pg8::EpiGlu, pg8::StaticOrder, true, true>(F.lds, g, S, E, F.wave); }
                     }
                     END_PH();
-                    if (IN_PH()) {
-{ constexpr int rep = 0;
+                    if (half == 1) {
+                    if (IN_PH()) {
                         pg8::Gemm g{MIXh, (const bf16_t*)(ws + W_OUT), DM, DM, DM};
                         pg8::StaticOrder S; S.init(MH / 256, DM / 256, F.G, (int)blockIdx.x, 32);
-                        pg8::EpiDelta E{half == 0 ? (bf16_t*)(ws + WS_SPARE) : HB + (size_t)MH * DM, DM, 1.0f};
+                        pg8::EpiDelta E{HB + (size_t)MH * DM, DM, 1.0f};
                         pg8::gemm_phase<pg8::EpiDelta, pg8::StaticOrder, true, true>(F.lds, g, S, E, F.wave);
-}
-                    }
-                    END_PH();
+                    }
+                    END_PH();
+                    }
 }
 { constexpr int half = 1;
                     bf16_t* MIXh = XN + (size_t)half * MH * DM;
@@ -1809,6 +1827,12 @@
                         pg8::EpiInProj E{PROJ, UG, GATES, args.in[10] + layer * 16, ROPE, half};
                         pg8::gemm_phase<pg8::EpiInProj, pg8::StaticOrder, true, true>(F.lds, g, S, E, F.wave);
 }
+                        if (half == 1) {
+                            pg8::Gemm g0{XN, (const bf16_t*)(ws + W_OUT), DM, DM, DM};
+                            pg8::StaticOrder S0; S0.init(MH / 256, DM / 256, F.G, (int)blockIdx.x, 32);
+                            pg8::EpiDelta E0{(bf16_t*)(ws + WS_SPARE), DM, 1.0f};
+                            pg8::gemm_phase<pg8::EpiDelta, pg8::StaticOrder, true, true>(F.lds, g0, S0, E0, F.wave);
+                        }
                     }
                     END_PH();
                     if (IN_PH()) {
@@ -1857,28 +1881,23 @@
                             pg8::gemm_phase<pg8::EpiGlu, pg8::StaticOrder, true, true>(F.lds, g, S, E, F.wave); }
                     }
                     END_PH();
-                    if (IN_PH()) {
-{ constexpr int rep = 0;
+                    if (half == 1) {
+                    if (IN_PH()) {
                         pg8::Gemm g{MIXh, (const bf16_t*)(ws + W_OUT), DM, DM, DM};
                         pg8::StaticOrder S; S.init(MH / 256, DM / 256, F.G, (int)blockIdx.x, 32);
-                        pg8::EpiDelta E{half == 0 ? (bf16_t*)(ws + WS_SPARE) : HB + (size_t)MH * DM, DM, 1.0f};
+                        pg8::EpiDelta E{HB + (size_t)MH * DM, DM, 1.0f};
                         pg8::gemm_phase<pg8::EpiDelta, pg8::StaticOrder, true, true>(F.lds, g, S, E, F.wave);
-}
-                    }
-                    END_PH();
+                    }
+                    END_PH();
+                    }
 }
             }
 }
 { constexpr int f = 1;
-            if (IN_PH()) {
-{ constexpr int rep = 0;
-                const float* g = (f == 0 ? args.in[2] : args.in[26]) + layer * DM;
-                if (layer == 0 && f == 0) rms_phase(F, args.in[0], args.in[1], nullptr, nullptr, nullptr, g, XN, nullptr);
-                else if (f == 0) rms_phase(F, nullptr, nullptr, XH, XN, XN, g, XN, XH);
-                else rms_phase(F, nullptr, nullptr, XH, (const bf16_t*)(ws + WS_SPARE), HB, g, XN, XH);
-}
-            }
+            if (f == 1) {
+            if (IN_PH()) rms_phase(F, nullptr, nullptr, XH, (const bf16_t*)(ws + WS_SPARE), HB, args.in[26] + layer * DM, XN, XH);
             END_PH();
+            }
             if (IN_PH()) {
 { constexpr int rep = 0;
                 pg8::Gemm g{XN, (const bf16_t*)(ws + (f == 0 ? W_GU1 : W_GU2)), DM, DM, DM};
@@ -1910,6 +1929,12 @@
                         pg8::EpiInProj E{PROJ, UG, GATES, args.in[10] + layer * 16, ROPE, half};
                         pg8::gemm_phase<pg8::EpiInProj, pg8::StaticOrder, true, true>(F.lds, g, S, E, F.wave);
 }
+                        if (half == 1) {
+                            pg8::Gemm g0{XN, (const bf16_t*)(ws + W_OUT), DM, DM, DM};
+                            pg8::StaticOrder S0; S0.init(MH / 256, DM / 256, F.G, (int)blockIdx.x, 32);
+                            pg8::EpiDelta E0{(bf16_t*)(ws + WS_SPARE), DM, 1.0f};
+                            pg8::gemm_phase<pg8::EpiDelta, pg8::StaticOrder, true, true>(F.lds, g0, S0, E0, F.wave);
+                        }
                     }
                     END_PH();
                     if (IN_PH()) {
@@ -1958,15 +1983,15 @@
                             pg8::gemm_phase<pg8::EpiGlu, pg8::StaticOrder, true, true>(F.lds, g, S, E, F.wave); }
                     }
                     END_PH();
-                    if (IN_PH()) {
-{ constexpr int rep = 0;
+                    if (half == 1) {
+                    if (IN_PH()) {
                         pg8::Gemm g{MIXh, (const bf16_t*)(ws + W_OUT), DM, DM, DM};
                         pg8::StaticOrder S; S.init(MH / 256, DM / 256, F.G, (int)blockIdx.x, 32);
-                        pg8::EpiDelta E{half == 0 ? (bf16_t*)(ws + WS_SPARE) : HB + (size_t)MH * DM, DM, 1.0f};
+                        pg8::EpiDelta E{HB + (size_t)MH * DM, DM, 1.0f};
                         pg8::gemm_phase<pg8::EpiDelta, pg8::StaticOrder, true, true>(F.lds, g, S, E, F.wave);
-}
-                    }
-                    END_PH();
+                    }
+                    END_PH();
+                    }
 }
 { constexpr int half = 1;
                     bf16_t* MIXh = XN + (size_t)half * MH * DM;
@@ -1977,6 +2002,12 @@
                         pg8::EpiInProj E{PROJ, UG, GATES, args.in[10] + layer * 16, ROPE, half};
                         pg8::gemm_phase<pg8::EpiInProj, pg8::StaticOrder, true, true>(F.lds, g, S, E, F.wave);
 }
+                        if (half == 1) {
+                            pg8::Gemm g0{XN, (const bf16_t*)(ws + W_OUT), DM, DM, DM};
+                            pg8::StaticOrder S0; S0.init(MH / 256, DM / 256, F.G, (int)blockIdx.x, 32);
+                            pg8::EpiDelta E0{(bf16_t*)(ws + WS_SPARE), DM, 1.0f};
+                            pg8::gemm_phase<pg8::EpiDelta, pg8::StaticOrder, true, true>(F.lds, g0, S0, E0, F.wave);
+                        }
                     }
                     END_PH();
                     if (IN_PH()) {
@@ -2025,15 +2056,15 @@
                             pg8::gemm_phase<pg8::EpiGlu, pg8::StaticOrder, true, true>(F.lds, g, S, E, F.wave); }
                     }
                     END_PH();
-                    if (IN_PH()) {
-{ constexpr int rep = 0;
+                    if (half == 1) {
+                    if (IN_PH()) {
                         pg8::Gemm g{MIXh, (const bf16_t*)(ws + W_OUT), DM, DM, DM};
                         pg8::StaticOrder S; S.init(MH / 256, DM / 256, F.G, (int)blockIdx.x, 32);
-                        pg8::EpiDelta E{half == 0 ? (bf16_t*)(ws + WS_SPARE) : HB + (size_t)MH * DM, DM, 1.0f};
+                        pg8::EpiDelta E{HB + (size_t)MH * DM, DM, 1.0f};
                         pg8::gemm_phase<pg8::EpiDelta, pg8::StaticOrder, true, true>(F.lds, g, S, E, F.wave);
-}
-                    }
-                    END_PH();
+                    }
+                    END_PH();
+                    }
 }
             }
 }
```

Result: no change. 17.92 ms (-0.4%).
